# Optimization experiments

Measured on AMD Instinct MI355X. Metric: run time of the kernel, lower is better.

## Reference

```python
"""One inference step of a YOCO-style hybrid decoder trunk (DEPTH layers) for two request groups.

Layers 0..N_A-1: pre-RMSNorm Griffin recurrent block (GeLU gate branch x [width-4 causal depthwise conv -> RG-LRU] branch) + pre-RMSNorm gated ConvFFN.
After layer N_A-1 (incl. its ConvFFN) ONE shared K/V (GQA, QK-normed keys) is projected from the residual stream.
Layers N_A..DEPTH-1: pre-RMSNorm sliding-window (128) GQA with learned per-head sinks, per-head QK RMSNorm and a shared
T5 relative-position bias, attending to the shared K/V; + pre-RMSNorm gated ConvFFN.

Inputs: x_prompt (BATCH, SEQ, D_MODEL), x_sample (DEC_BATCH, DEC_SEQ, D_MODEL),
  state_lru_h (N_A, DEC_BATCH, D_RNN), state_lru_conv (N_A, DEC_BATCH, CONV_W-1, D_RNN),
  state_ffn_conv (DEPTH, DEC_BATCH, FFN_CONV_W-1, D_FF),
  cache_k_win / cache_v_win (DEC_BATCH, WINDOW, N_KV_HEADS, HEAD_DIM) = shared K/V of positions PAST_LEN-WINDOW..PAST_LEN-1,
  then weights.
Returns (y_prompt (BATCH,SEQ,D), y_sample (DEC_BATCH,DEC_SEQ,D),
  lru_h_p (N_A,BATCH,D_RNN), lru_conv_p (N_A,BATCH,CONV_W-1,D_RNN), ffn_conv_p (DEPTH,BATCH,FFN_CONV_W-1,D_FF),
  k_win_p (BATCH,WINDOW,N_KV_HEADS,HEAD_DIM), v_win_p (same),
  lru_h_s (N_A,DEC_BATCH,D_RNN), lru_conv_s (N_A,DEC_BATCH,CONV_W-1,D_RNN), ffn_conv_s (DEPTH,DEC_BATCH,FFN_CONV_W-1,D_FF),
  k_win_s (DEC_BATCH,WINDOW,N_KV_HEADS,HEAD_DIM), v_win_s (same)).
"""
import math
import jax, jax.numpy as jnp
from jax import lax


D_MODEL = 1024
BATCH = 4
SEQ = 4096
DEPTH = 4
DEC_BATCH = 128
DEC_SEQ = 8

N_A = DEPTH // 2
N_B = DEPTH - N_A
D_RNN = D_MODEL
N_LRU_BLOCKS = 4
LRU_BW = D_RNN // N_LRU_BLOCKS
CONV_W = 4
C_GATE = 8.0
N_HEADS = 16
N_KV_HEADS = 4
HEAD_DIM = 64
GROUP = N_HEADS // N_KV_HEADS
WINDOW = 128
ATTN_BLOCK = WINDOW
N_BUCKETS = 32
MAX_DISTANCE = 128
D_FF = 3 * D_MODEL
FFN_CONV_W = 3
EPS = 1e-6
NEG_INF = -1e30


def rmsnorm(x, g):
    xf = x.astype(jnp.float32)
    y = xf * lax.rsqrt(jnp.mean(xf * xf, axis=-1, keepdims=True) + EPS)
    return (y * g.astype(jnp.float32)).astype(x.dtype)


def causal_dwconv(x, buf, w, b):
    """x (B,T,C), buf (B,W-1,C) previous inputs, w (W,C), b (C,). Returns y (B,T,C), new buffer (B,W-1,C)."""
    T = x.shape[1]
    W = w.shape[0]
    xp = jnp.concatenate([buf.astype(x.dtype), x], axis=1)
    y = b
    for k in range(W):
        y = y + w[k] * xp[:, k:k + T]
    return y, xp[:, T:]


def lru_scan(a, b, h0):
    """h_t = a_t * h_{t-1} + b_t over positions. a, b (B,T,C) f32; h0 (B,C) f32."""
    def step(h, ab):
        a_t, b_t = ab
        h = a_t * h + b_t
        return h, h
    h_last, hs = lax.scan(step, h0, (jnp.swapaxes(a, 0, 1), jnp.swapaxes(b, 0, 1)))
    return jnp.swapaxes(hs, 0, 1), h_last


def rglru_block(xn, h0, conv_buf, w_in, conv_w, conv_b, gr_w, gr_b, gi_w, gi_b, lam, w_out):
    B, T, _ = xn.shape
    u = xn @ w_in
    gate, xb = u[..., :D_RNN], u[..., D_RNN:]
    xc, new_buf = causal_dwconv(xb, conv_buf, conv_w, conv_b)
    xblk = xc.reshape(B, T, N_LRU_BLOCKS, LRU_BW)
    r = jax.nn.sigmoid(jnp.einsum('btnc,ncd->btnd', xblk, gr_w).reshape(B, T, D_RNN) + gr_b)
    i = jax.nn.sigmoid(jnp.einsum('btnc,ncd->btnd', xblk, gi_w).reshape(B, T, D_RNN) + gi_b)
    log_a = -C_GATE * r.astype(jnp.float32) * jax.nn.softplus(-lam.astype(jnp.float32))
    a = jnp.exp(log_a)
    b = jnp.sqrt(-jnp.expm1(2.0 * log_a)) * (i * xc).astype(jnp.float32)
    hs, h_last = lru_scan(a, b, h0.astype(jnp.float32))
    y = (jax.nn.gelu(gate) * hs.astype(xn.dtype)) @ w_out
    return y, h_last.astype(h0.dtype), new_buf.astype(conv_buf.dtype)


def conv_ffn(xn, buf, w_up, conv_w, conv_b, w_down):
    u = xn @ w_up
    g, v = u[..., :D_FF], u[..., D_FF:]
    gc, new_buf = causal_dwconv(g, buf, conv_w, conv_b)
    return (jax.nn.gelu(gc) * v) @ w_down, new_buf.astype(buf.dtype)


def rel_bucket(dist):
    """T5 causal relative-position bucket of distance q_pos - k_pos (int32)."""
    max_exact = N_BUCKETS // 2
    d = jnp.maximum(dist, 0)
    df = jnp.maximum(d, 1).astype(jnp.float32)
    large = max_exact + (jnp.log(df / max_exact) / math.log(MAX_DISTANCE / max_exact)
                         * (N_BUCKETS - max_exact)).astype(jnp.int32)
    large = jnp.minimum(large, N_BUCKETS - 1)
    return jnp.where(d < max_exact, d, large)


def rel_bias_heads(rel_bias, dist):
    b = rel_bias.astype(jnp.float32)[rel_bucket(dist)]
    Q, S = dist.shape
    return jnp.moveaxis(b, -1, 0).reshape(N_KV_HEADS, GROUP, Q, S)


def sink_softmax(scores, sinks):
    """scores (...,KV,G,Q,S) f32; sinks (KV,G): softmax with one extra learned logit per head in the denominator."""
    s = sinks.astype(jnp.float32)[:, :, None]
    m = jnp.maximum(jnp.max(scores, axis=-1), s)
    p = jnp.exp(scores - m[..., None])
    denom = jnp.sum(p, axis=-1) + jnp.exp(s - m)
    return p / denom[..., None]


def swa_prompt(q, k, v, sinks, rel_bias):
    """Banded sliding-window attention. q (B,S,H,HD); k,v (B,S,KV,HD)."""
    B, S = q.shape[0], q.shape[1]
    nb = S // ATTN_BLOCK
    qb = q.reshape(B, nb, ATTN_BLOCK, N_KV_HEADS, GROUP, HEAD_DIM)
    kc = k.reshape(B, nb, ATTN_BLOCK, N_KV_HEADS, HEAD_DIM)
    vc = v.reshape(B, nb, ATTN_BLOCK, N_KV_HEADS, HEAD_DIM)
    kb = jnp.concatenate([jnp.concatenate([jnp.zeros_like(kc[:, :1]), kc[:, :-1]], axis=1), kc], axis=2)
    vb = jnp.concatenate([jnp.concatenate([jnp.zeros_like(vc[:, :1]), vc[:, :-1]], axis=1), vc], axis=2)
    scores = jnp.einsum('bnqkgd,bnskd->bnkgqs', qb, kb,
                        preferred_element_type=jnp.float32) * (HEAD_DIM ** -0.5)
    qi = jnp.arange(ATTN_BLOCK)[:, None]
    sj = jnp.arange(2 * ATTN_BLOCK)[None, :]
    dist = qi + ATTN_BLOCK - sj
    band = (dist >= 0) & (dist < WINDOW)
    has_prev = (jnp.arange(nb)[:, None, None] > 0) | (sj >= ATTN_BLOCK)[None]
    valid = band[None] & has_prev
    scores = jnp.where(valid[None, :, None, None], scores + rel_bias_heads(rel_bias, dist), NEG_INF)
    probs = sink_softmax(scores, sinks.reshape(N_KV_HEADS, GROUP))
    out = jnp.einsum('bnkgqs,bnskd->bnqkgd', probs.astype(v.dtype), vb)
    return out.reshape(B, S, N_HEADS * HEAD_DIM)


def swa_sample(q, k_all, v_all, sinks, rel_bias):
    """q (DB,T,H,HD); k_all,v_all (DB,WINDOW+T,KV,HD) = window buffer followed by the new rows."""
    DB, T = q.shape[0], q.shape[1]
    L = k_all.shape[1]
    W = L - T
    qg = q.reshape(DB, T, N_KV_HEADS, GROUP, HEAD_DIM)
    scores = jnp.einsum('btkgd,bskd->bkgts', qg, k_all,
                        preferred_element_type=jnp.float32) * (HEAD_DIM ** -0.5)
    dist = jnp.arange(T)[:, None] + W - jnp.arange(L)[None, :]
    valid = (dist >= 0) & (dist < WINDOW)
    scores = jnp.where(valid, scores + rel_bias_heads(rel_bias, dist), NEG_INF)
    probs = sink_softmax(scores, sinks.reshape(N_KV_HEADS, GROUP))
    out = jnp.einsum('bkgts,bskd->btkgd', probs.astype(v_all.dtype), v_all)
    return out.reshape(DB, T, N_HEADS * HEAD_DIM)


def shared_kv(x, kv_norm, w_kv, b_kv, k_norm):
    B, T, _ = x.shape
    kv = rmsnorm(x, kv_norm) @ w_kv + b_kv
    hkv = N_KV_HEADS * HEAD_DIM
    k = rmsnorm(kv[..., :hkv].reshape(B, T, N_KV_HEADS, HEAD_DIM), k_norm)
    v = kv[..., hkv:].reshape(B, T, N_KV_HEADS, HEAD_DIM)
    return k, v


def trunk(x, lru_h, lru_conv, ffn_conv, win_k, win_v, P, prompt):
    B, T, _ = x.shape
    new_h, new_c, new_f = [], [], []
    k = v = new_k = new_v = None
    for layer in range(DEPTH):
        if layer < N_A:
            i = layer
            y, h_i, c_i = rglru_block(rmsnorm(x, P['a_norm'][i]), lru_h[i], lru_conv[i],
                                      P['a_w_in'][i], P['a_conv_w'][i], P['a_conv_b'][i],
                                      P['a_gate_r_w'][i], P['a_gate_r_b'][i],
                                      P['a_gate_i_w'][i], P['a_gate_i_b'][i],
                                      P['a_lambda'][i], P['a_w_out'][i])
            new_h.append(h_i)
            new_c.append(c_i)
        else:
            j = layer - N_A
            q = rmsnorm(x, P['b_norm'][j]) @ P['w_q'][j] + P['b_q'][j]
            q = rmsnorm(q.reshape(B, T, N_HEADS, HEAD_DIM), P['q_norm'][j])
            if prompt:
                o = swa_prompt(q, k, v, P['sinks'][j], P['rel_bias'])
            else:
                o = swa_sample(q, k, v, P['sinks'][j], P['rel_bias'])
            y = o @ P['w_o'][j] + P['b_o'][j]
        x = x + y
        f, f_i = conv_ffn(rmsnorm(x, P['f_norm'][layer]), ffn_conv[layer], P['f_w_up'][layer],
                          P['f_conv_w'][layer], P['f_conv_b'][layer], P['f_w_down'][layer])
        new_f.append(f_i)
        x = x + f
        if layer == N_A - 1:
            k, v = shared_kv(x, P['kv_norm'], P['w_kv'], P['b_kv'], P['k_norm'])
            if not prompt:
                k = jnp.concatenate([win_k.astype(k.dtype), k], axis=1)
                v = jnp.concatenate([win_v.astype(v.dtype), v], axis=1)
            new_k = k[:, -WINDOW:]
            new_v = v[:, -WINDOW:]
    return x, jnp.stack(new_h), jnp.stack(new_c), jnp.stack(new_f), new_k, new_v


def setup_inputs(seed: int = 0) -> dict:
    key = jax.random.key(seed)
    ks = iter(jax.random.split(key, 48))

    def nrm(shape, scale):
        return scale * jax.random.normal(next(ks), shape, jnp.float32)

    def gain(shape):
        return 1.0 + nrm(shape, 0.05)

    HQ = N_HEADS * HEAD_DIM
    HKV = N_KV_HEADS * HEAD_DIM
    a_c = jax.random.uniform(next(ks), (N_A, D_RNN), jnp.float32, 0.9, 0.999)
    a_base = jnp.exp(jnp.log(a_c) / C_GATE)
    a_lambda = jnp.log(a_base) - jnp.log1p(-a_base)
    return {
        "x_prompt": nrm((BATCH, SEQ, D_MODEL), 1.0),
        "x_sample": nrm((DEC_BATCH, DEC_SEQ, D_MODEL), 1.0),
        "state_lru_h": nrm((N_A, DEC_BATCH, D_RNN), 0.5),
        "state_lru_conv": nrm((N_A, DEC_BATCH, CONV_W - 1, D_RNN), 0.5),
        "state_ffn_conv": nrm((DEPTH, DEC_BATCH, FFN_CONV_W - 1, D_FF), 0.5),
        "cache_k_win": nrm((DEC_BATCH, WINDOW, N_KV_HEADS, HEAD_DIM), 1.0),
        "cache_v_win": nrm((DEC_BATCH, WINDOW, N_KV_HEADS, HEAD_DIM), 1.0),
        "a_norm": gain((N_A, D_MODEL)),
        "a_w_in": nrm((N_A, D_MODEL, 2 * D_RNN), D_MODEL ** -0.5),
        "a_conv_w": nrm((N_A, CONV_W, D_RNN), CONV_W ** -0.5),
        "a_conv_b": nrm((N_A, D_RNN), 0.02),
        "a_gate_r_w": nrm((N_A, N_LRU_BLOCKS, LRU_BW, LRU_BW), LRU_BW ** -0.5),
        "a_gate_r_b": nrm((N_A, D_RNN), 0.02),
        "a_gate_i_w": nrm((N_A, N_LRU_BLOCKS, LRU_BW, LRU_BW), LRU_BW ** -0.5),
        "a_gate_i_b": nrm((N_A, D_RNN), 0.02),
        "a_lambda": a_lambda,
        "a_w_out": nrm((N_A, D_RNN, D_MODEL), D_RNN ** -0.5),
        "kv_norm": gain((D_MODEL,)),
        "w_kv": nrm((D_MODEL, 2 * HKV), D_MODEL ** -0.5),
        "b_kv": nrm((2 * HKV,), 0.02),
        "k_norm": gain((HEAD_DIM,)),
        "b_norm": gain((N_B, D_MODEL)),
        "w_q": nrm((N_B, D_MODEL, HQ), D_MODEL ** -0.5),
        "b_q": nrm((N_B, HQ), 0.02),
        "q_norm": gain((N_B, HEAD_DIM)),
        "sinks": nrm((N_B, N_HEADS), 0.5),
        "w_o": nrm((N_B, HQ, D_MODEL), HQ ** -0.5),
        "b_o": nrm((N_B, D_MODEL), 0.02),
        "rel_bias": nrm((N_BUCKETS, N_HEADS), 0.5),
        "f_norm": gain((DEPTH, D_MODEL)),
        "f_w_up": nrm((DEPTH, D_MODEL, 2 * D_FF), D_MODEL ** -0.5),
        "f_conv_w": nrm((DEPTH, FFN_CONV_W, D_FF), FFN_CONV_W ** -0.5),
        "f_conv_b": nrm((DEPTH, D_FF), 0.02),
        "f_w_down": nrm((DEPTH, D_FF, D_MODEL), D_FF ** -0.5),
    }


def reference(x_prompt, x_sample, state_lru_h, state_lru_conv, state_ffn_conv, cache_k_win, cache_v_win,
              a_norm, a_w_in, a_conv_w, a_conv_b, a_gate_r_w, a_gate_r_b, a_gate_i_w, a_gate_i_b,
              a_lambda, a_w_out, kv_norm, w_kv, b_kv, k_norm, b_norm, w_q, b_q, q_norm, sinks,
              w_o, b_o, rel_bias, f_norm, f_w_up, f_conv_w, f_conv_b, f_w_down):
    P = dict(a_norm=a_norm, a_w_in=a_w_in, a_conv_w=a_conv_w, a_conv_b=a_conv_b,
             a_gate_r_w=a_gate_r_w, a_gate_r_b=a_gate_r_b, a_gate_i_w=a_gate_i_w, a_gate_i_b=a_gate_i_b,
             a_lambda=a_lambda, a_w_out=a_w_out, kv_norm=kv_norm, w_kv=w_kv, b_kv=b_kv, k_norm=k_norm,
             b_norm=b_norm, w_q=w_q, b_q=b_q, q_norm=q_norm, sinks=sinks, w_o=w_o, b_o=b_o,
             rel_bias=rel_bias, f_norm=f_norm, f_w_up=f_w_up, f_conv_w=f_conv_w, f_conv_b=f_conv_b,
             f_w_down=f_w_down)
    B = x_prompt.shape[0]
    dt = x_prompt.dtype
    zero_h = jnp.zeros((N_A, B, D_RNN), dt)
    zero_c = jnp.zeros((N_A, B, CONV_W - 1, D_RNN), dt)
    zero_f = jnp.zeros((DEPTH, B, FFN_CONV_W - 1, D_FF), dt)
    y_prompt, h_p, c_p, f_p, k_p, v_p = trunk(x_prompt, zero_h, zero_c, zero_f, None, None, P, True)
    y_sample, h_s, c_s, f_s, k_s, v_s = trunk(x_sample, state_lru_h, state_lru_conv, state_ffn_conv,
                                              cache_k_win, cache_v_win, P, False)
    return (y_prompt, y_sample, h_p, c_p, f_p, k_p, v_p, h_s, c_s, f_s, k_s, v_s)
```

## Files before the change

### kernel.hip

```cpp
#include <hip/hip_runtime.h>
#include <cstdio>
#include <cstdint>

#ifndef MK_PER_PHASE
#define MK_PER_PHASE 0
#endif

#ifndef PROBE_KIND
#define PROBE_KIND -1
#endif
#ifndef PROBE_REP
#define PROBE_REP 1
#endif
#ifdef PROBE_NOSMALL
#define PROBE_SKIP_SMALL probe_extra
#else
#define PROBE_SKIP_SMALL false
#endif
#define LAS __attribute__((address_space(3)))
#define GAS __attribute__((address_space(1)))
typedef _Float16 f16;
typedef _Float16 f16x2 __attribute__((ext_vector_type(2)));
typedef _Float16 f16x4 __attribute__((ext_vector_type(4)));
typedef _Float16 f16x8 __attribute__((ext_vector_type(8)));
typedef float f32x2 __attribute__((ext_vector_type(2)));
typedef float f32x4 __attribute__((ext_vector_type(4)));
typedef float f32x16 __attribute__((ext_vector_type(16)));
typedef unsigned u32x2 __attribute__((ext_vector_type(2)));
typedef unsigned u32x4 __attribute__((ext_vector_type(4)));
typedef short s16x4 __attribute__((ext_vector_type(4)));
typedef GAS unsigned gu32;

constexpr int MP = 16384, MS = 1024, M = MP + MS, D = 1024, FF = 3072, SEQ = 4096, TS = 8, NDB = 128;
constexpr float EPS = 1e-6f;
constexpr float LOG2E = 1.4426950408889634f;
constexpr float QSCALE = 0.125f * LOG2E;

constexpr size_t O_Y = 0, O_HP = 17825792, O_CP = 17833984, O_FP = 17858560, O_KP = 17956864, O_VP = 18087936,
                 O_HS = 18219008, O_CS = 18481152, O_FS = 19267584, O_KS = 22413312, O_VS = 26607616, O_END = 30801920;

constexpr size_t MiB = 1u << 20;
constexpr size_t WS_CTL = 0, CTL_ZERO_BYTES = 65536;
constexpr size_t WS_WIN = 2 * MiB;
constexpr size_t WS_WG = 10 * MiB;
constexpr size_t WS_WOUT = 12 * MiB;
constexpr size_t WS_WUP = 16 * MiB;
constexpr size_t WS_WDN = 64 * MiB;
constexpr size_t WS_WKV = 88 * MiB;
constexpr size_t WS_WQ = 89 * MiB;
constexpr size_t WS_WO = 93 * MiB;
constexpr size_t WS_CONST = 97 * MiB;
constexpr size_t WS_SS = 98 * MiB;
constexpr size_t WS_PH = 100 * MiB;
constexpr size_t WS_X16 = 102 * MiB;
constexpr size_t WS_K16 = 136 * MiB, WS_V16 = 144 * MiB;
constexpr size_t WS_KS16 = 152 * MiB, WS_VS16 = 162 * MiB;
constexpr size_t WS_GF = 172 * MiB, WS_VF = 175 * MiB, WS_GL = 178 * MiB;
constexpr size_t WS_XF = WS_GF, WS_XL = WS_VF;
constexpr size_t WS_R1 = 182 * MiB;
constexpr size_t WS_GG = WS_R1, WS_XB = WS_R1 + 34 * MiB, WS_XC = WS_R1 + 68 * MiB, WS_LA = WS_R1 + 102 * MiB, WS_BB = WS_R1 + 136 * MiB;
constexpr size_t WS_Y16 = WS_XB;
constexpr size_t WS_Q16 = WS_R1, WS_O16 = WS_R1 + 34 * MiB;
constexpr size_t WS_H16 = WS_R1;
constexpr size_t WS_END = WS_R1 + 170 * MiB;

constexpr int C_SP2 = 0;
constexpr int C_BIAS2 = 2048;
constexpr int C_SINK2 = 4096;

constexpr int CW_BAR = 4096;

constexpr int RING_BYTES = 131072;
constexpr int LDS_BYTES = 155648;
constexpr int LDSCTL_OFF = LDS_BYTES - 1024, MISC_OFF = LDSCTL_OFF + 320;

__device__ __forceinline__ unsigned pk2h(float lo, float hi) { f32x2 v = {lo, hi}; f16x2 h = __builtin_convertvector(v, f16x2); return __builtin_bit_cast(unsigned, h); }
__device__ __forceinline__ void ld8(const f16* p, float (&o)[8]) { const f16x8 v = *(const f16x8*)p;
#pragma unroll
    for (int i = 0; i < 8; ++i) o[i] = (float)v[i]; }
__device__ __forceinline__ void st8(f16* p, const float (&v)[8]) { u32x4 w; w.x = pk2h(v[0], v[1]); w.y = pk2h(v[2], v[3]); w.z = pk2h(v[4], v[5]); w.w = pk2h(v[6], v[7]); *(u32x4*)p = w; }
__device__ __forceinline__ float gelu_t(float x) {
    const float e = __builtin_amdgcn_exp2f(x * (-2.302208198f - 0.10294324f * x * x));
    return x * __builtin_amdgcn_rcpf(1.0f + e);
}
__device__ __forceinline__ float sigmoid_f(float x) { return __builtin_amdgcn_rcpf(1.0f + __builtin_amdgcn_exp2f(-LOG2E * x)); }
template <int CTRL> __device__ __forceinline__ float dppf(float v) { return __builtin_bit_cast(float, __builtin_amdgcn_update_dpp(0, __builtin_bit_cast(int, v), CTRL, 0xf, 0xf, false)); }
#define SHR1 0x111
#define SHR2 0x112
#define SHR4 0x114
#define SHR8 0x118
template <int CTRL> __device__ __forceinline__ float dpp1(float v) { return __builtin_bit_cast(float, __builtin_amdgcn_update_dpp(0x3f800000, __builtin_bit_cast(int, v), CTRL, 0xf, 0xf, false)); }
template <int CTRL> __device__ __forceinline__ float dppz(float v) { return __builtin_bit_cast(float, __builtin_amdgcn_update_dpp(0, __builtin_bit_cast(int, v), CTRL, 0xf, 0xf, true)); }
__device__ __forceinline__ float xor16f(float v) { return __builtin_bit_cast(float, __builtin_amdgcn_ds_swizzle(__builtin_bit_cast(int, v), 0x401F)); }
__device__ __forceinline__ float other32f(float v) { const unsigned u = __builtin_bit_cast(unsigned, v); auto r = __builtin_amdgcn_permlane32_swap(u, u, false, false);
    return __builtin_bit_cast(float, r[0] ^ r[1] ^ u); }
__device__ __forceinline__ float sum16_32(float v) { v += xor16f(v); return v + other32f(v); }
__device__ __forceinline__ float sum8(float v) { v += dppf<0xB1>(v); v += dppf<0x4E>(v); return v + dppf<0x141>(v); }
#define ROR1 0x121
#define ROR2 0x122
#define ROR3 0x123

#ifndef PG8_SP2
#define PG8_SP2 1
#endif
#ifndef PG8_ALIGN
#define PG8_ALIGN 1
#endif
namespace pg8 {
constexpr int BM = 256, BK = 64, HALF = 128, HTB = HALF * BK * 2, STAGE_BYTES = 8 * HTB, NXCD = 8, WGM = 8;
__host__ __device__ __forceinline__ int lds_byte(int r, int c) { const int st = (r >> 4) * 2 + (c >> 5), rr = r & 15, cc = c & 31, ob = rr * 64 + cc * 2; return st * 1024 + (ob ^ (((ob >> 9) & 1) << 5)); }
__host__ __device__ __forceinline__ void stage_rc(int b, int& R, int& C) { const int st = b / 1024, sb = b % 1024, swz = sb ^ (((sb >> 9) & 1) << 5); R = (st >> 1) * 16 + swz / 64; C = (st & 1) * 32 + (swz % 64) / 2; }
__host__ __device__ __forceinline__ int perm32(int rho) { const int n = rho >> 4, i = rho & 15; return 8 * (i >> 2) + 4 * n + (i & 3); }

struct Unit { int pm, pn; };
struct Gemm { const f16* A; const f16* Bt; int M, N, K, lda, amode; };

struct StaticOrder {
    int nM, nN, nwg, G, c; bool lin;
    __device__ void init(int M_, int N_, int G_, int c_, bool lin_ = false) { nM = M_ / BM; nN = N_ / BM; nwg = nM * nN; G = G_; c = c_; lin = lin_; }
    __device__ bool next(int i, Unit& u) const {
        const long L = (long)i * G + c; if (L >= nwg) return false;
        if (lin) { u.pm = (int)(L % nM); u.pn = (int)(L / nM); return true; }
        int wgid = (int)L; { const int q = nwg / NXCD, r = nwg % NXCD, xcd = wgid % NXCD, off = wgid / NXCD; wgid = (xcd < r ? xcd * (q + 1) : r * (q + 1) + (xcd - r) * q) + off; }
        const int nig = WGM * nN, gid = wgid / nig, fm = gid * WGM, gsz = (nM - fm) < WGM ? (nM - fm) : WGM;
        u.pm = fm + ((wgid % nig) % gsz); u.pn = (wgid % nig) / gsz; return true;
    }
};

template <class Epi>
__device__ __forceinline__ void gemm_phase(LAS unsigned char* lds, const Gemm g, const StaticOrder& S, const Epi& E, const int tid) {
    const int wid = __builtin_amdgcn_readfirstlane(tid >> 6), lane = tid & 63, wr = wid >> 2, wc = wid & 3, fr = lane & 15, fq = lane >> 4;
    const int K = g.K, nt = K / BK, lda = g.lda;
    unsigned voffA[2], voffB[2];
#pragma unroll
    for (int i = 0; i < 2; ++i) { int R, C; stage_rc(tid * 16 + i * 8192, R, C); const int Rb = Epi::PERM ? ((R & ~31) + perm32(R & 31)) : R;
        const int Ra = (R & ~63) + 4 * (R & 15) + ((R >> 4) & 3);
        voffA[i] = (unsigned)(Ra * lda + C) * 2u; voffB[i] = (unsigned)(Rb * K + C) * 2u; }
    const size_t kstep = (size_t)(BK * 2);
    const size_t hstepA = (size_t)HALF * lda * 2, hstepB = (size_t)HALF * K * 2;
    const size_t tstepA = 2 * hstepA, tstepB = 2 * hstepB;
    const unsigned ldsw = (unsigned)wid * 1024u;
    const int aoff = lds_byte(wr * 64 + fr, fq * 8), boff = lds_byte(wc * 32 + fr, fq * 8);
#define PG8_SA(b, h) (((b) * 2 + (h)) * HTB)
#define PG8_SB(b, h) ((4 + (b) * 2 + (h)) * HTB)
#define PG8_STAGE(bufoff, gbase, voff) do { _Pragma("unroll") for (int _i = 0; _i < 2; ++_i) \
        __builtin_amdgcn_global_load_lds((const unsigned*)((const char*)(gbase) + (voff)[_i]), (LAS unsigned*)(lds + (bufoff) + ldsw + _i * 8192), 16, 0, 0); } while (0)
#define PG8_LDA(dst, b, h) do { _Pragma("unroll") for (int m = 0; m < 4; ++m) _Pragma("unroll") for (int k = 0; k < 2; ++k) dst[m][k] = *(const LAS f16x8*)(lds + PG8_SA(b, h) + aoff + m * 2048 + k * 1024); } while (0)
#define PG8_LDB(dst, b, h) do { _Pragma("unroll") for (int n = 0; n < 2; ++n) _Pragma("unroll") for (int k = 0; k < 2; ++k) dst[n][k] = *(const LAS f16x8*)(lds + PG8_SB(b, h) + boff + n * 2048 + k * 1024); } while (0)
#define PG8_MMA(ai, bj, At, Bt) do { __builtin_amdgcn_s_setprio(1); _Pragma("unroll") for (int m = 0; m < 4; ++m) _Pragma("unroll") for (int n = 0; n < 2; ++n) _Pragma("unroll") for (int k = 0; k < 2; ++k) \
        acc[ai][bj][m][n] = __builtin_amdgcn_mfma_f32_16x16x32_f16(Bt[n][k], At[m][k], acc[ai][bj][m][n], 0, 0, 0); __builtin_amdgcn_s_setprio(0); } while (0)
#define PG8_WAIT_V(n) asm volatile("s_waitcnt vmcnt(" #n ")" ::: "memory")
#define PG8_WAIT_L(n) asm volatile("s_waitcnt lgkmcnt(" #n ")" ::: "memory")
#define PG8_BAR __builtin_amdgcn_s_barrier()
#define PG8_SCHED __builtin_amdgcn_sched_barrier(0)
#define PG8_ACOL(u) ((size_t)(g.amode ? (((u).pn >> 1) * 256 * 2) : 0))
    Unit cur, nxt; int ui = 0;
    if (!S.next(0, cur)) return;
    f32x4 acc[2][2][4][2];
#pragma unroll
    for (int a = 0; a < 2; ++a)
#pragma unroll
        for (int b = 0; b < 2; ++b)
#pragma unroll
            for (int m = 0; m < 4; ++m)
#pragma unroll
                for (int n = 0; n < 2; ++n) acc[a][b][m][n] = (f32x4){0.f, 0.f, 0.f, 0.f};
    f16x8 At[4][2], B0[2][2], B1[2][2];
    const char* cA = (const char*)g.A + (size_t)cur.pm * tstepA + PG8_ACOL(cur); const char* cB = (const char*)g.Bt + (size_t)cur.pn * tstepB;
#if PG8_SP2
    PG8_STAGE(PG8_SB(0, 0), cB, voffB); PG8_STAGE(PG8_SB(0, 1), cB + hstepB, voffB); PG8_STAGE(PG8_SA(0, 0), cA, voffA); PG8_STAGE(PG8_SA(0, 1), cA + hstepA, voffA);
    if (wr == 1) PG8_BAR;
    PG8_WAIT_V(2); PG8_BAR;
    PG8_STAGE(PG8_SB(1, 0), cB + kstep, voffB); PG8_STAGE(PG8_SA(1, 0), cA + kstep, voffA); PG8_STAGE(PG8_SB(1, 1), cB + hstepB + kstep, voffB);
    PG8_WAIT_V(6); PG8_BAR;
#else
    PG8_STAGE(PG8_SB(0, 0), cB, voffB); PG8_STAGE(PG8_SA(0, 0), cA, voffA); PG8_STAGE(PG8_SB(0, 1), cB + hstepB, voffB); PG8_STAGE(PG8_SA(0, 1), cA + hstepA, voffA);
    if (wr == 1) PG8_BAR;
    PG8_WAIT_V(4); PG8_BAR;
    PG8_STAGE(PG8_SB(1, 0), cB + kstep, voffB); PG8_STAGE(PG8_SA(1, 0), cA + kstep, voffA); PG8_STAGE(PG8_SB(1, 1), cB + hstepB + kstep, voffB);
    PG8_WAIT_V(6); PG8_BAR;
#endif
    for (;;) {
        const bool has_next = S.next(ui + 1, nxt);
        const char* nA = has_next ? (const char*)g.A + (size_t)nxt.pm * tstepA + PG8_ACOL(nxt) : cA; const char* nB = has_next ? (const char*)g.Bt + (size_t)nxt.pn * tstepB : cB;
#pragma unroll 1
        for (int t = 0; t < nt; t += 2) {
            const bool last = (t == nt - 2);
            const char* a1 = cA + (size_t)(t + 1) * kstep;
            const char* a2 = last ? nA : cA + (size_t)(t + 2) * kstep; const char* b2 = last ? nB : cB + (size_t)(t + 2) * kstep;
            const char* a3 = a2 + kstep; const char* b3 = b2 + kstep;
#if PG8_SP2
            PG8_LDB(B0, 0, 0); PG8_LDB(B1, 0, 1); PG8_SCHED; PG8_LDA(At, 0, 0); PG8_STAGE(PG8_SA(1, 1), a1 + hstepA, voffA);
            PG8_WAIT_V(8); PG8_WAIT_L(0); PG8_BAR; PG8_MMA(0, 0, At, B0); PG8_MMA(0, 1, At, B1); PG8_BAR; PG8_SCHED;
            PG8_LDA(At, 0, 1); PG8_STAGE(PG8_SB(0, 0), b2, voffB); PG8_STAGE(PG8_SB(0, 1), b2 + hstepB, voffB); PG8_STAGE(PG8_SA(0, 0), a2, voffA);
            PG8_WAIT_V(8); PG8_WAIT_L(0); PG8_BAR; PG8_MMA(1, 0, At, B0); PG8_MMA(1, 1, At, B1); PG8_BAR; PG8_SCHED;
            PG8_LDB(B0, 1, 0); PG8_LDB(B1, 1, 1); PG8_SCHED; PG8_LDA(At, 1, 0); PG8_STAGE(PG8_SA(0, 1), a2 + hstepA, voffA);
            PG8_WAIT_V(8); PG8_WAIT_L(0); PG8_BAR; PG8_MMA(0, 0, At, B0); PG8_MMA(0, 1, At, B1); PG8_BAR; PG8_SCHED;
            PG8_LDA(At, 1, 1); PG8_STAGE(PG8_SB(1, 0), b3, voffB); PG8_STAGE(PG8_SB(1, 1), b3 + hstepB, voffB); PG8_STAGE(PG8_SA(1, 0), a3, voffA);
            PG8_WAIT_V(8); PG8_WAIT_L(0); PG8_BAR; PG8_MMA(1, 0, At, B0); PG8_MMA(1, 1, At, B1); PG8_BAR; PG8_SCHED;
        #else
            PG8_LDB(B0, 0, 0); PG8_SCHED; PG8_LDA(At, 0, 0); PG8_STAGE(PG8_SA(1, 1), a1 + hstepA, voffA);
            PG8_WAIT_L(8); PG8_BAR; PG8_WAIT_L(0); PG8_MMA(0, 0, At, B0); PG8_BAR; PG8_SCHED;
            PG8_LDB(B1, 0, 1); PG8_STAGE(PG8_SB(0, 0), b2, voffB);
            PG8_BAR; PG8_WAIT_L(0); PG8_MMA(0, 1, At, B1); PG8_BAR;
            PG8_LDA(At, 0, 1); PG8_STAGE(PG8_SA(0, 0), a2, voffA);
            PG8_BAR; PG8_WAIT_L(0); PG8_MMA(1, 0, At, B0); PG8_BAR; PG8_SCHED;
            PG8_STAGE(PG8_SB(0, 1), b2 + hstepB, voffB);
            PG8_WAIT_V(6); PG8_BAR; PG8_MMA(1, 1, At, B1); PG8_BAR;
            PG8_LDB(B0, 1, 0); PG8_SCHED; PG8_LDA(At, 1, 0); PG8_STAGE(PG8_SA(0, 1), a2 + hstepA, voffA);
            PG8_WAIT_L(8); PG8_BAR; PG8_WAIT_L(0); PG8_MMA(0, 0, At, B0); PG8_BAR; PG8_SCHED;
            PG8_LDB(B1, 1, 1); PG8_STAGE(PG8_SB(1, 0), b3, voffB);
            PG8_BAR; PG8_WAIT_L(0); PG8_MMA(0, 1, At, B1); PG8_BAR;
            PG8_LDA(At, 1, 1); PG8_STAGE(PG8_SA(1, 0), a3, voffA);
            PG8_BAR; PG8_WAIT_L(0); PG8_MMA(1, 0, At, B0); PG8_BAR; PG8_SCHED;
            PG8_STAGE(PG8_SB(1, 1), b3 + hstepB, voffB);
            PG8_WAIT_V(6); PG8_BAR; PG8_MMA(1, 1, At, B1); PG8_BAR;
#endif
        }
#if PG8_ALIGN
        if (wr == 0) PG8_BAR;
#endif
        { int z_ = 0; asm volatile("" : "+v"(z_));
          const int l2 = (int)__builtin_amdgcn_mbcnt_hi(~0u, __builtin_amdgcn_mbcnt_lo(~0u, (unsigned)z_));
          E(acc, cur, wr, wc, l2 & 15, l2 >> 4); }
        if (!has_next) break;
#pragma unroll
        for (int a = 0; a < 2; ++a)
#pragma unroll
            for (int b = 0; b < 2; ++b)
#pragma unroll
                for (int m = 0; m < 4; ++m)
#pragma unroll
                    for (int n = 0; n < 2; ++n) acc[a][b][m][n] = (f32x4){0.f, 0.f, 0.f, 0.f};
        cur = nxt; cA = nA; cB = nB; ++ui;
#if PG8_ALIGN
        if (wr == 1) PG8_BAR;
#endif
    }
    PG8_WAIT_V(0);
#if !PG8_ALIGN
    if (wr == 0) PG8_BAR;
#endif
    PG8_BAR;
#undef PG8_SA
#undef PG8_SB
#undef PG8_STAGE
#undef PG8_LDA
#undef PG8_LDB
#undef PG8_MMA
#undef PG8_WAIT_V
#undef PG8_WAIT_L
#undef PG8_BAR
#undef PG8_SCHED
#undef PG8_ACOL
}
}
using pg8::Unit;

__device__ __forceinline__ float row_rstd(const float* SS, int row, int fq) {
    const f32x4 s = *(const f32x4*)(SS + (size_t)row * 16 + fq * 4);
    float t = (s.x + s.y) + (s.z + s.w);
    t = sum16_32(t);
    return __builtin_amdgcn_rsqf(t * (1.0f / 1024.0f) + EPS);
}
#define ACC_T const f32x4 (&acc)[2][2][4][2]

__device__ __forceinline__ f16x2 h2(float a, float b) { f32x2 v = {a, b}; return __builtin_convertvector(v, f16x2); }
template <int CTRL> __device__ __forceinline__ f16x2 dpph2(f16x2 v) { return __builtin_bit_cast(f16x2, __builtin_amdgcn_mov_dpp(__builtin_bit_cast(int, v), CTRL, 0xf, 0xf, true)); }
__device__ __forceinline__ f16x2 exp2_h2(f16x2 t) { unsigned r; asm("v_exp_f16_e32 %0, %1\n\ts_nop 0\n\tv_exp_f16_sdwa %0, %1 dst_sel:WORD_1 dst_unused:UNUSED_PRESERVE src0_sel:WORD_1\n\ts_nop 0" : "=&v"(r) : "v"(t)); return __builtin_bit_cast(f16x2, r); }
__device__ __forceinline__ f16x2 rcp_h2(f16x2 t)  { unsigned r; asm("v_rcp_f16_e32 %0, %1\n\ts_nop 0\n\tv_rcp_f16_sdwa %0, %1 dst_sel:WORD_1 dst_unused:UNUSED_PRESERVE src0_sel:WORD_1\n\ts_nop 0" : "=&v"(r) : "v"(t)); return __builtin_bit_cast(f16x2, r); }
__device__ __forceinline__ f16x2 gelu_h2(f16x2 x) {
    const f16x2 c1 = {(f16)-2.302208198f, (f16)-2.302208198f}, c2 = {(f16)-0.10294324f, (f16)-0.10294324f}, one = {(f16)1.0f, (f16)1.0f};
    f16x2 t = x * x; t = t * c2 + c1; t = x * t;
    return x * rcp_h2(exp2_h2(t) + one);
}
#define SB_ __builtin_amdgcn_sched_barrier(0)
__device__ __forceinline__ void gelu4_h2(const f16x2 (&x)[4], f16x2 (&r)[4]) {
    const f16x2 c1 = {(f16)-2.302208198f, (f16)-2.302208198f}, c2 = {(f16)-0.10294324f, (f16)-0.10294324f}, one = {(f16)1.0f, (f16)1.0f};
    f16x2 t[4];
    SB_;
#pragma unroll
    for (int k = 0; k < 4; ++k) t[k] = x[k] * x[k];
    SB_;
#pragma unroll
    for (int k = 0; k < 4; ++k) t[k] = t[k] * c2 + c1;
    SB_;
#pragma unroll
    for (int k = 0; k < 4; ++k) t[k] = x[k] * t[k];
    SB_;
    unsigned e[4];
#pragma unroll
    for (int k = 0; k < 4; ++k) asm("v_exp_f16_e32 %0, %1" : "=&v"(e[k]) : "v"(t[k]));
    SB_;
#pragma unroll
    for (int k = 0; k < 4; ++k) asm("v_exp_f16_sdwa %0, %1 dst_sel:WORD_1 dst_unused:UNUSED_PRESERVE src0_sel:WORD_1" : "+v"(e[k]) : "v"(t[k]));
    SB_;
#pragma unroll
    for (int k = 0; k < 4; ++k) t[k] = __builtin_bit_cast(f16x2, e[k]) + one;
    SB_;
#pragma unroll
    for (int k = 0; k < 4; ++k) asm("v_rcp_f16_e32 %0, %1" : "=&v"(e[k]) : "v"(t[k]));
    SB_;
#pragma unroll
    for (int k = 0; k < 4; ++k) asm("v_rcp_f16_sdwa %0, %1 dst_sel:WORD_1 dst_unused:UNUSED_PRESERVE src0_sel:WORD_1" : "+v"(e[k]) : "v"(t[k]));
    SB_;
#pragma unroll
    for (int k = 0; k < 4; ++k) t[k] = __builtin_bit_cast(f16x2, e[k]);
    SB_;
#pragma unroll
    for (int k = 0; k < 4; ++k) r[k] = x[k] * t[k];
    SB_;
}
struct EpiIn {
    static constexpr bool PERM = true;
    const float* SS; f16* GG; f16* XC; f16* XF; f16* XL; const float* cw; const float* cb; float* conv_p;
    __device__ __forceinline__ void operator()(ACC_T, const Unit& u, int wr, int wc, int fr, int fq) const {
        const bool gate = u.pn < 4;
        const int col0 = (u.pn & 3) * 256 + wc * 32 + 8 * fq;
        if (gate) {
            float rsa[2][4];
#pragma unroll
            for (int ai = 0; ai < 2; ++ai)
#pragma unroll
                for (int m = 0; m < 4; ++m) rsa[ai][m] = row_rstd(SS, u.pm * 256 + ai * 128 + wr * 64 + 4 * fr + m, fq);
#pragma unroll
            for (int ai = 0; ai < 2; ++ai)
#pragma unroll
                for (int m = 0; m < 4; ++m) {
                    const int row = u.pm * 256 + ai * 128 + wr * 64 + 4 * fr + m;
                    const f16x2 rs2 = h2(rsa[ai][m], rsa[ai][m]);
#pragma unroll
                    for (int bj = 0; bj < 2; ++bj) {
                        u32x4 w;
#pragma unroll
                        for (int j = 0; j < 4; ++j) { const f16x2 x = h2(acc[ai][bj][m][j >> 1][2 * (j & 1)], acc[ai][bj][m][j >> 1][2 * (j & 1) + 1]) * rs2; w[j] = __builtin_bit_cast(unsigned, gelu_h2(x)); }
                        *(u32x4*)(GG + (size_t)row * 1024 + col0 + bj * 128) = w;
                    }
                }
        } else {
#pragma unroll
            for (int bj = 0; bj < 2; ++bj) {
                const int col = col0 + bj * 128;
                f16x2 w0[4], w1[4], w2[4], w3[4], b0[4];
#pragma unroll
                for (int j = 0; j < 4; ++j) { w0[j] = h2(cw[col + 2 * j], cw[col + 2 * j + 1]); w1[j] = h2(cw[1024 + col + 2 * j], cw[1024 + col + 2 * j + 1]); w2[j] = h2(cw[2048 + col + 2 * j], cw[2048 + col + 2 * j + 1]);
                                              w3[j] = h2(cw[3072 + col + 2 * j], cw[3072 + col + 2 * j + 1]); b0[j] = h2(cb[col + 2 * j], cb[col + 2 * j + 1]); }
#pragma unroll
                for (int ai = 0; ai < 2; ++ai) {
                    const int cidx = u.pm * 4 + ai * 2 + wr, rowb = u.pm * 256 + ai * 128 + wr * 64 + 4 * fr;
                    float rs4[4];
#pragma unroll
                    for (int m = 0; m < 4; ++m) rs4[m] = row_rstd(SS, rowb + m, fq);
                    f16x2 x[4][4];
#pragma unroll
                    for (int m = 0; m < 4; ++m) { const f16x2 rs2 = h2(rs4[m], rs4[m]);
#pragma unroll
                        for (int j = 0; j < 4; ++j) x[m][j] = h2(acc[ai][bj][m][j >> 1][2 * (j & 1)], acc[ai][bj][m][j >> 1][2 * (j & 1) + 1]) * rs2; }
                    u32x4 xc[4];
#pragma unroll
                    for (int j = 0; j < 4; ++j) {
                        const f16x2 p3 = dpph2<SHR1>(x[3][j]), p2 = dpph2<SHR1>(x[2][j]), p1 = dpph2<SHR1>(x[1][j]);
                        xc[0][j] = __builtin_bit_cast(unsigned, b0[j] + w0[j] * p1 + w1[j] * p2 + w2[j] * p3 + w3[j] * x[0][j]);
                        xc[1][j] = __builtin_bit_cast(unsigned, b0[j] + w0[j] * p2 + w1[j] * p3 + w2[j] * x[0][j] + w3[j] * x[1][j]);
                        xc[2][j] = __builtin_bit_cast(unsigned, b0[j] + w0[j] * p3 + w1[j] * x[0][j] + w2[j] * x[1][j] + w3[j] * x[2][j]);
                        xc[3][j] = __builtin_bit_cast(unsigned, b0[j] + w0[j] * x[0][j] + w1[j] * x[1][j] + w2[j] * x[2][j] + w3[j] * x[3][j]);
                    }
#pragma unroll
                    for (int m = 0; m < 4; ++m) {
                        *(u32x4*)(XC + (size_t)(rowb + m) * 1024 + col) = xc[m];
#define XR_ (u32x4){__builtin_bit_cast(unsigned, x[m][0]), __builtin_bit_cast(unsigned, x[m][1]), __builtin_bit_cast(unsigned, x[m][2]), __builtin_bit_cast(unsigned, x[m][3])}
                        if (m < 3 && fr == 0) *(u32x4*)(XF + ((size_t)cidx * 3 + m) * 1024 + col) = XR_;
                        if (m >= 1 && fr == 15) {
                            *(u32x4*)(XL + ((size_t)cidx * 3 + (m - 1)) * 1024 + col) = XR_;
                            const int t = (rowb + m) & 4095;
                            if (t >= 4093) { float* dst = conv_p + ((size_t)((rowb + m) >> 12) * 3 + (t - 4093)) * 1024 + col; *(f32x4*)dst = acc[ai][bj][m][0] * rs4[m]; *(f32x4*)(dst + 4) = acc[ai][bj][m][1] * rs4[m]; }
                        }
#undef XR_
                    }
                }
            }
        }
    }
};

__device__ __forceinline__ void gate_ab(float ar, float ai_, float cbr, float cbi, float csp, float xc, float& a, float& b) {
    const float r = __builtin_amdgcn_rcpf(1.0f + __builtin_amdgcn_exp2f(ar * -LOG2E + cbr)), ig = __builtin_amdgcn_rcpf(1.0f + __builtin_amdgcn_exp2f(ai_ * -LOG2E + cbi));
    a = __builtin_amdgcn_exp2f(-r * csp);
    b = __builtin_amdgcn_sqrtf(__builtin_fmaf(-a, a, 1.0f)) * ig * xc;
}
constexpr int GL_TOT = 131072, GL_AGL = GL_TOT + 4096, GL_CAR = GL_AGL + 16384;
constexpr int CW_GFLAG = 8192;
__device__ __forceinline__ unsigned flag_ld(unsigned* p) { return __hip_atomic_load(p, __ATOMIC_RELAXED, __HIP_MEMORY_SCOPE_AGENT); }
struct EpiGate {
    static constexpr bool PERM = true;
    const f16* XC; const f16* GG; f16* Y; float* AGG; unsigned* FLG; float* hp; const float* br; const float* bi; const float* sp2; LAS unsigned char* lds;
    __device__ __forceinline__ void operator()(const f32x4 (&acc)[2][2][4][2], const Unit& u, int wr, int wc, int fr, int fq) const {
        const int cl = 32 * wc + 8 * fq, ch0 = 128 * u.pn + cl;
        const f16* xcp = XC + (size_t)(u.pm * 256 + wr * 64 + 4 * fr) * 1024 + ch0;
        LAS float* TOT = (LAS float*)(lds + GL_TOT);
        u32x2 hlp[2][2][4], acp[2][2][4];
        u32x2 xhi[2][4];
#pragma unroll
        for (int n = 0; n < 2; ++n) {
            float cbr[4], cbi[4], csp[4];
#pragma unroll
            for (int j = 0; j < 4; ++j) { cbr[j] = br[ch0 + 4 * n + j] * -LOG2E; cbi[j] = bi[ch0 + 4 * n + j] * -LOG2E; csp[j] = sp2[ch0 + 4 * n + j]; }
#pragma unroll
            for (int ai = 0; ai < 2; ++ai) {
                float a[4][4], b[4][4];
#pragma unroll
                for (int m = 0; m < 4; ++m) {
                    f16x4 xc;
                    if (n == 0) { const u32x4 x8 = *(const u32x4*)(xcp + (size_t)(ai * 128 + m) * 1024); xc = __builtin_bit_cast(f16x4, (u32x2){x8.x, x8.y}); xhi[ai][m] = (u32x2){x8.z, x8.w}; }
                    else xc = __builtin_bit_cast(f16x4, xhi[ai][m]);
#pragma unroll
                    for (int j = 0; j < 4; ++j) gate_ab(acc[ai][0][m][n][j], acc[ai][1][m][n][j], cbr[j], cbi[j], csp[j], (float)xc[j], a[m][j], b[m][j]);
                }
#pragma unroll
                for (int m = 1; m < 4; ++m)
#pragma unroll
                    for (int j = 0; j < 4; ++j) { b[m][j] = a[m][j] * b[m - 1][j] + b[m][j]; a[m][j] = a[m][j] * a[m - 1][j]; }
                float A[4], B[4];
#pragma unroll
                for (int j = 0; j < 4; ++j) { A[j] = a[3][j]; B[j] = b[3][j]; }
#define SCAN_STEP(CTRL, D) _Pragma("unroll") for (int j = 0; j < 4; ++j) { const float ap = dpp1<CTRL>(A[j]), bp = dppz<CTRL>(B[j]); B[j] = A[j] * bp + B[j]; A[j] = A[j] * ap; }
                SCAN_STEP(SHR1, 1) SCAN_STEP(SHR2, 2) SCAN_STEP(SHR4, 4) SCAN_STEP(SHR8, 8)
#undef SCAN_STEP
                float Ae[4], Be[4];
#pragma unroll
                for (int j = 0; j < 4; ++j) { Ae[j] = dpp1<SHR1>(A[j]); Be[j] = dppz<SHR1>(B[j]); }
#pragma unroll
                for (int m = 0; m < 4; ++m) {
                    hlp[n][ai][m] = (u32x2){pk2h(a[m][0] * Be[0] + b[m][0], a[m][1] * Be[1] + b[m][1]), pk2h(a[m][2] * Be[2] + b[m][2], a[m][3] * Be[3] + b[m][3])};
                    acp[n][ai][m] = (u32x2){pk2h(a[m][0] * Ae[0], a[m][1] * Ae[1]), pk2h(a[m][2] * Ae[2], a[m][3] * Ae[3])};
                    asm volatile("" : "+v"(hlp[n][ai][m]), "+v"(acp[n][ai][m]));
                }
                if (fr == 15) {
                    LAS float* t = TOT + ((ai * 2 + wr) * 128 + cl + 4 * n) * 2;
                    *(LAS f32x4*)t = (f32x4){A[0], B[0], A[1], B[1]}; *(LAS f32x4*)(t + 4) = (f32x4){A[2], B[2], A[3], B[3]};
                }
            }
            __builtin_amdgcn_sched_barrier(0);
        }
        asm volatile("" ::: "memory");
        int frg = fr; asm volatile("" : "+v"(frg));
        u32x4 ggv[2][4];
#pragma unroll
        for (int ai = 0; ai < 2; ++ai)
#pragma unroll
            for (int m = 0; m < 4; ++m) ggv[ai][m] = *(const u32x4*)(GG + (size_t)(u.pm * 256 + ai * 128 + wr * 64 + 4 * frg + m) * 1024 + 128 * u.pn + 32 * wc + 8 * (frg - fr + fq));
        asm volatile("s_waitcnt lgkmcnt(0)" ::: "memory"); __builtin_amdgcn_s_barrier(); asm volatile("" ::: "memory");
        const int wid = wr * 4 + wc, lane = fq * 16 + fr, tid = wid * 64 + lane, sp = u.pm & 15;
        float* aggb = AGG + (size_t)(u.pn * 64) * 256;
        unsigned* flg = FLG + u.pn * 64;
        if (wid == 0) {
#pragma unroll
            for (int hh = 0; hh < 2; ++hh) {
                const int c = lane + 64 * hh; float P = 1.f, H = 0.f;
#pragma unroll
                for (int k = 0; k < 4; ++k) { const f32x2 t = *(const LAS f32x2*)(TOT + (k * 128 + c) * 2); H = t.x * H + t.y; P *= t.x; }
                __hip_atomic_store((GAS unsigned long long*)(aggb + (size_t)u.pm * 256 + 2 * c), ((unsigned long long)__builtin_bit_cast(unsigned, H) << 32) | __builtin_bit_cast(unsigned, P), __ATOMIC_RELAXED, __HIP_MEMORY_SCOPE_AGENT);
            }
            asm volatile("s_waitcnt vmcnt(0)" ::: "memory");
            if (lane == 0) __hip_atomic_store(flg + u.pm, 1u, __ATOMIC_RELAXED, __HIP_MEMORY_SCOPE_AGENT);
            if (lane < sp) { unsigned* f = flg + u.pm - 1 - lane; unsigned spn = 0; while (flag_ld(f) == 0u) { __builtin_amdgcn_s_sleep(1); if (++spn > (1u << 20)) break; } }
            __builtin_amdgcn_fence(__ATOMIC_ACQUIRE, "agent");
            asm volatile("s_waitcnt vmcnt(0)" ::: "memory");
        }
        asm volatile("" ::: "memory"); __builtin_amdgcn_s_barrier(); asm volatile("" ::: "memory");
        {   LAS float* AGL = (LAS float*)(lds + GL_AGL);
            for (int it = tid; it < sp * 64; it += 512) { const int k = 1 + (it >> 6), q = it & 63;
                const f32x4 v = *(const f32x4*)(aggb + (size_t)(u.pm - k) * 256 + q * 4); *(LAS f32x4*)(AGL + k * 256 + q * 4) = v; }
        }
        asm volatile("s_waitcnt vmcnt(0) lgkmcnt(0)" ::: "memory"); __builtin_amdgcn_s_barrier(); asm volatile("" ::: "memory");
        if (tid < 128) {
            const LAS float* AGL = (const LAS float*)(lds + GL_AGL); LAS float* CAR = (LAS float*)(lds + GL_CAR);
            float carry = 0.f;
            for (int k = sp; k >= 1; --k) { const f32x2 t = *(const LAS f32x2*)(AGL + k * 256 + 2 * tid); carry = t.x * carry + t.y; }
#pragma unroll
            for (int k = 0; k < 4; ++k) { CAR[k * 128 + tid] = carry; const f32x2 t = *(const LAS f32x2*)(TOT + (k * 128 + tid) * 2); carry = t.x * carry + t.y; }
            if (sp == 15) hp[(size_t)(u.pm >> 4) * 1024 + 128 * u.pn + tid] = carry;
        }
        asm volatile("s_waitcnt lgkmcnt(0)" ::: "memory"); __builtin_amdgcn_s_barrier(); asm volatile("" ::: "memory");
        int fry = fr; asm volatile("" : "+v"(fry));
#pragma unroll
        for (int ai = 0; ai < 2; ++ai) {
            const LAS float* cp = (const LAS float*)(lds + GL_CAR) + (ai * 2 + wr) * 128 + cl;
            const f32x4 c0 = *(const LAS f32x4*)cp, c1 = *(const LAS f32x4*)(cp + 4);
            const f16x2 cpk[4] = {h2(c0[0], c0[1]), h2(c0[2], c0[3]), h2(c1[0], c1[1]), h2(c1[2], c1[3])};
#pragma unroll
            for (int m = 0; m < 4; ++m) {
                const int row = u.pm * 256 + ai * 128 + wr * 64 + 4 * fry + m;
                const u32x4 gw = ggv[ai][m];
                u32x4 o;
#pragma unroll
                for (int n = 0; n < 2; ++n)
#pragma unroll
                    for (int k = 0; k < 2; ++k) {
                        const unsigned h_ = hlp[n][ai][m][k], a_ = acp[n][ai][m][k], g_ = gw[2 * n + k];
                        const f16x2 hl = __builtin_bit_cast(f16x2, h_), ac = __builtin_bit_cast(f16x2, a_), gg = __builtin_bit_cast(f16x2, g_);
                        o[2 * n + k] = __builtin_bit_cast(unsigned, (hl + ac * cpk[2 * n + k]) * gg);
                    }
                *(u32x4*)(Y + (size_t)row * 1024 + 128 * u.pn + 32 * wc + 8 * (fry - fr + fq)) = o;
            }
        }
    }
};

struct EpiRes {
    static constexpr bool PERM = true;
    const float* xin;
    float* yout;
    f16* X16; float* SS; const float* bias; bool dry;
    __device__ __forceinline__ void fin(const f32x4 (&acc)[2][2][4][2], const f32x4 (&bv)[2][2], const f32x4& x0, const f32x4& x1, int ai, int bj, int m, int row, int col, float& ss) const {
        const f32x4 v0 = x0 + acc[ai][bj][m][0] + bv[bj][0], v1 = x1 + acc[ai][bj][m][1] + bv[bj][1];
        u32x4 h; h.x = pk2h(v0[0], v0[1]); h.y = pk2h(v0[2], v0[3]); h.z = pk2h(v1[0], v1[1]); h.w = pk2h(v1[2], v1[3]);
        if (!dry && !yout) *(u32x4*)(X16 + (size_t)row * 1024 + col) = h;
        if (yout) { float* y = yout + (size_t)row * 1024 + col; *(f32x4*)y = v0; *(f32x4*)(y + 4) = v1; }
        ss += ((v0[0] * v0[0] + v0[1] * v0[1]) + (v0[2] * v0[2] + v0[3] * v0[3])) + ((v1[0] * v1[0] + v1[1] * v1[1]) + (v1[2] * v1[2] + v1[3] * v1[3]));
    }
    __device__ __forceinline__ void operator()(const f32x4 (&acc)[2][2][4][2], const Unit& u, int wr, int wc, int fr, int fq) const {
        const int col0 = u.pn * 256 + wc * 32 + 8 * fq;
        f32x4 bv[2][2];
#pragma unroll
        for (int bj = 0; bj < 2; ++bj)
#pragma unroll
            for (int n = 0; n < 2; ++n) bv[bj][n] = bias ? *(const f32x4*)(bias + col0 + bj * 128 + n * 4) : (f32x4){0.f, 0.f, 0.f, 0.f};
#pragma unroll
        for (int ai = 0; ai < 2; ++ai) {
            const int rowb = u.pm * 256 + ai * 128 + wr * 64 + 4 * fr;
            if (xin) {
                f32x4 xa[4][2][2];
#pragma unroll
                for (int m = 0; m < 4; ++m)
#pragma unroll
                    for (int bj = 0; bj < 2; ++bj) { const float* p = xin + (size_t)(rowb + m) * 1024 + col0 + bj * 128; xa[m][bj][0] = *(const f32x4*)p; xa[m][bj][1] = *(const f32x4*)(p + 4); }
                asm volatile("" ::: "memory");
#pragma unroll
                for (int m = 0; m < 4; ++m) { float ss = 0.f;
#pragma unroll
                    for (int bj = 0; bj < 2; ++bj) fin(acc, bv, xa[m][bj][0], xa[m][bj][1], ai, bj, m, rowb + m, col0 + bj * 128, ss);
                    ss = sum16_32(ss);
                    if (fq == 0 && !dry && !yout) SS[(size_t)(rowb + m) * 16 + u.pn * 4 + wc] = ss; }
            } else {
                f16x8 xa[4][2];
#pragma unroll
                for (int m = 0; m < 4; ++m)
#pragma unroll
                    for (int bj = 0; bj < 2; ++bj) xa[m][bj] = *(const f16x8*)(X16 + (size_t)(rowb + m) * 1024 + col0 + bj * 128);
                asm volatile("" ::: "memory");
#pragma unroll
                for (int m = 0; m < 4; ++m) { float ss = 0.f;
#pragma unroll
                    for (int bj = 0; bj < 2; ++bj) { const f16x8 q = xa[m][bj]; const f32x4 x0 = {(float)q[0], (float)q[1], (float)q[2], (float)q[3]}, x1 = {(float)q[4], (float)q[5], (float)q[6], (float)q[7]};
                        fin(acc, bv, x0, x1, ai, bj, m, rowb + m, col0 + bj * 128, ss); }
                    ss = sum16_32(ss);
                    if (fq == 0 && !dry && !yout) SS[(size_t)(rowb + m) * 16 + u.pn * 4 + wc] = ss; }
            }
            asm volatile("" ::: "memory");
        }
    }
};

struct EpiUp {
    static constexpr bool PERM = true;
    const float* SS; f16* H; f16* GF; f16* VF; f16* GL; const float* cw; const float* cb; const float* st; float* fp; float* fs;
    __device__ __forceinline__ void operator()(const f32x4 (&acc)[2][2][4][2], const Unit& u, int wr, int wc, int fr, int fq) const {
        const int ch0 = 128 * u.pn + 32 * wc + 8 * fq;
        f16x2 w0[4], w1[4], w2[4], b0[4];
#pragma unroll
        for (int j = 0; j < 4; ++j) { w0[j] = h2(cw[ch0 + 2 * j], cw[ch0 + 2 * j + 1]); w1[j] = h2(cw[FF + ch0 + 2 * j], cw[FF + ch0 + 2 * j + 1]);
                                      w2[j] = h2(cw[2 * FF + ch0 + 2 * j], cw[2 * FF + ch0 + 2 * j + 1]); b0[j] = h2(cb[ch0 + 2 * j], cb[ch0 + 2 * j + 1]); }
#pragma unroll
        for (int ai = 0; ai < 2; ++ai) {
            const int cidx = u.pm * 4 + ai * 2 + wr, rowb = u.pm * 256 + ai * 128 + wr * 64 + 4 * fr;
            float rsa[4];
#pragma unroll
            for (int m = 0; m < 4; ++m) rsa[m] = row_rstd(SS, rowb + m, fq);
            f16x2 g[4][4], v[4][4];
#pragma unroll
            for (int m = 0; m < 4; ++m) { const f16x2 rs2 = h2(rsa[m], rsa[m]);
#pragma unroll
                for (int j = 0; j < 4; ++j) { g[m][j] = h2(acc[ai][0][m][j >> 1][2 * (j & 1)], acc[ai][0][m][j >> 1][2 * (j & 1) + 1]) * rs2;
                                              v[m][j] = h2(acc[ai][1][m][j >> 1][2 * (j & 1)], acc[ai][1][m][j >> 1][2 * (j & 1) + 1]) * rs2; } }
            u32x4 hw[4];
#pragma unroll
            for (int j = 0; j < 4; ++j) {
                const f16x2 p3 = dpph2<SHR1>(g[3][j]), p2 = dpph2<SHR1>(g[2][j]);
                const f16x2 gc[4] = {b0[j] + w0[j] * p2 + w1[j] * p3 + w2[j] * g[0][j], b0[j] + w0[j] * p3 + w1[j] * g[0][j] + w2[j] * g[1][j],
                                     b0[j] + w0[j] * g[0][j] + w1[j] * g[1][j] + w2[j] * g[2][j], b0[j] + w0[j] * g[1][j] + w1[j] * g[2][j] + w2[j] * g[3][j]};
                f16x2 ge[4]; gelu4_h2(gc, ge);
#pragma unroll
                for (int m = 0; m < 4; ++m) hw[m][j] = __builtin_bit_cast(unsigned, ge[m] * v[m][j]);
            }
#pragma unroll
            for (int m = 0; m < 4; ++m) {
                *(u32x4*)(H + (size_t)(rowb + m) * FF + ch0) = hw[m];
#define GR_ (u32x4){__builtin_bit_cast(unsigned, g[m][0]), __builtin_bit_cast(unsigned, g[m][1]), __builtin_bit_cast(unsigned, g[m][2]), __builtin_bit_cast(unsigned, g[m][3])}
                if (m < 2 && fr == 0) {
                    *(u32x4*)(GF + ((size_t)cidx * 2 + m) * FF + ch0) = GR_;
                    *(u32x4*)(VF + ((size_t)cidx * 2 + m) * FF + ch0) = (u32x4){__builtin_bit_cast(unsigned, v[m][0]), __builtin_bit_cast(unsigned, v[m][1]), __builtin_bit_cast(unsigned, v[m][2]), __builtin_bit_cast(unsigned, v[m][3])};
                }
                if (m >= 2 && fr == 15) {
                    *(u32x4*)(GL + ((size_t)cidx * 2 + (m - 2)) * FF + ch0) = GR_;
                    const int t = (rowb + m) & 4095;
                    if (t >= 4094) { float* dst = fp + ((size_t)((rowb + m) >> 12) * 2 + (t - 4094)) * FF + ch0;
                        *(f32x4*)dst = acc[ai][0][m][0] * rsa[m]; *(f32x4*)(dst + 4) = acc[ai][0][m][1] * rsa[m]; }
                }
#undef GR_
            }
        }
    }
};

struct EpiKV {
    static constexpr bool PERM = true;
    const float* SS; const float* bkv; const float* knorm; f16* K16; f16* V16; f16* KS16; f16* VS16; float* out;
    __device__ __forceinline__ void operator()(ACC_T, const Unit& u, int wr, int wc, int fr, int fq) const {
        const bool isv = u.pn == 1;
        f32x4 bv[2][2], gn[2][2];
#pragma unroll
        for (int bj = 0; bj < 2; ++bj)
#pragma unroll
            for (int n = 0; n < 2; ++n) { const int d = 32 * bj + 8 * fq + 4 * n; bv[bj][n] = *(const f32x4*)(bkv + u.pn * 256 + 64 * wc + d); gn[bj][n] = *(const f32x4*)(knorm + d); }
        float rsa[2][4];
#pragma unroll
        for (int ai = 0; ai < 2; ++ai)
#pragma unroll
            for (int m = 0; m < 4; ++m) rsa[ai][m] = row_rstd(SS, u.pm * 256 + ai * 128 + wr * 64 + 4 * fr + m, fq);
#pragma unroll
        for (int ai = 0; ai < 2; ++ai)
#pragma unroll
            for (int m = 0; m < 4; ++m) {
                const int row = u.pm * 256 + ai * 128 + wr * 64 + 4 * fr + m;
                const float rs = rsa[ai][m];
                f32x4 v[2][2]; float ss = 0.f;
#pragma unroll
                for (int bj = 0; bj < 2; ++bj)
#pragma unroll
                    for (int n = 0; n < 2; ++n) { v[bj][n] = acc[ai][bj][m][n] * rs + bv[bj][n]; const f32x4 q = v[bj][n]; ss += (q[0] * q[0] + q[1] * q[1]) + (q[2] * q[2] + q[3] * q[3]); }
                ss = sum16_32(ss);
                const float ri = __builtin_amdgcn_rsqf(ss * (1.0f / 64.0f) + EPS);
                f16* d16 = (isv ? V16 : K16) + (size_t)row * 256 + 64 * wc; float* d32 = nullptr;
                { const int t = row & 4095; if (t >= 3968) d32 = out + (isv ? O_VP : O_KP) + ((size_t)(row >> 12) * 128 + (t - 3968)) * 256 + 64 * wc; }
#pragma unroll
                for (int bj = 0; bj < 2; ++bj) {
                    const int d = 32 * bj + 8 * fq;
                    f32x4 o0 = v[bj][0], o1 = v[bj][1]; if (!isv) { o0 = o0 * ri * gn[bj][0]; o1 = o1 * ri * gn[bj][1]; }
                    u32x4 h; h.x = pk2h(o0[0], o0[1]); h.y = pk2h(o0[2], o0[3]); h.z = pk2h(o1[0], o1[1]); h.w = pk2h(o1[2], o1[3]);
                    *(u32x4*)(d16 + d) = h;
                    if (d32) { *(f32x4*)(d32 + d) = o0; *(f32x4*)(d32 + d + 4) = o1; }
                }
            }
    }
};

struct EpiQ {
    static constexpr bool PERM = true;
    const float* SS; const float* bq; const float* qnorm; f16* Q16;
    __device__ __forceinline__ void operator()(ACC_T, const Unit& u, int wr, int wc, int fr, int fq) const {
        f32x4 bv[2][2], gn[2][2];
        const int hc = u.pn * 256 + 64 * wc;
#pragma unroll
        for (int bj = 0; bj < 2; ++bj)
#pragma unroll
            for (int n = 0; n < 2; ++n) { const int d = 32 * bj + 8 * fq + 4 * n; bv[bj][n] = *(const f32x4*)(bq + hc + d); gn[bj][n] = *(const f32x4*)(qnorm + d) * QSCALE; }
        float rsa[2][4];
#pragma unroll
        for (int ai = 0; ai < 2; ++ai)
#pragma unroll
            for (int m = 0; m < 4; ++m) rsa[ai][m] = row_rstd(SS, u.pm * 256 + ai * 128 + wr * 64 + 4 * fr + m, fq);
#pragma unroll
        for (int ai = 0; ai < 2; ++ai)
#pragma unroll
            for (int m = 0; m < 4; ++m) {
                const int row = u.pm * 256 + ai * 128 + wr * 64 + 4 * fr + m;
                const float rs = rsa[ai][m];
                f32x4 v[2][2]; float ss = 0.f;
#pragma unroll
                for (int bj = 0; bj < 2; ++bj)
#pragma unroll
                    for (int n = 0; n < 2; ++n) { v[bj][n] = acc[ai][bj][m][n] * rs + bv[bj][n]; const f32x4 q = v[bj][n]; ss += (q[0] * q[0] + q[1] * q[1]) + (q[2] * q[2] + q[3] * q[3]); }
                ss = sum16_32(ss);
                const float ri = __builtin_amdgcn_rsqf(ss * (1.0f / 64.0f) + EPS);
#pragma unroll
                for (int bj = 0; bj < 2; ++bj) {
                    const int d = 32 * bj + 8 * fq;
                    const f32x4 o0 = v[bj][0] * ri * gn[bj][0], o1 = v[bj][1] * ri * gn[bj][1];
                    u32x4 h; h.x = pk2h(o0[0], o0[1]); h.y = pk2h(o0[2], o0[3]); h.z = pk2h(o1[0], o1[1]); h.w = pk2h(o1[2], o1[3]);
                    *(u32x4*)(Q16 + (size_t)row * 1024 + hc + d) = h;
                }
            }
    }
};
#undef ACC_T


__device__ __forceinline__ float rstd_row(const float* SS, int row) {
    const f32x4* p = (const f32x4*)(SS + (size_t)row * 16);
    const f32x4 a = p[0], b = p[1], c = p[2], d = p[3];
    const float t = ((a.x + a.y) + (a.z + a.w)) + ((b.x + b.y) + (b.z + b.w)) + ((c.x + c.y) + (c.z + c.w)) + ((d.x + d.y) + (d.z + d.w));
    return __builtin_amdgcn_rsqf(t * (1.0f / 1024.0f) + EPS);
}
namespace sg {
constexpr int TST = 68;
constexpr int PT_BYTES = 64 * TST * 4;
struct SGemm { const f16* A; int lda; const f16* Bt; int K; };
template <class EPI>
__device__ __forceinline__ void stile_finish(LAS unsigned char* lds, const f32x4 (&acc)[4][4], const EPI& E, int rt, int ct, int wave) {
    int z_ = 0; asm volatile("" : "+v"(z_));
    const int lane_ = (int)__builtin_amdgcn_mbcnt_hi(~0u, __builtin_amdgcn_mbcnt_lo(~0u, (unsigned)z_)), tid = wave * 64 + lane_, fr = lane_ & 15, fq = lane_ >> 4;
    LAS float* P = (LAS float*)(lds + wave * PT_BYTES);
#pragma unroll
    for (int mb = 0; mb < 4; ++mb)
#pragma unroll
        for (int nb = 0; nb < 4; ++nb) *(LAS f32x4*)(P + (16 * mb + fr) * TST + 16 * nb + 4 * fq) = acc[mb][nb];
    __syncthreads();
    {   const int r = tid >> 3, c8 = (tid & 7) * 8;
        LAS float* T0 = (LAS float*)lds + r * TST + c8;
        f32x4 s0 = *(LAS f32x4*)T0, s1 = *(LAS f32x4*)(T0 + 4);
#pragma unroll
        for (int w = 1; w < 8; ++w) { const LAS float* Tw = (const LAS float*)(lds + w * PT_BYTES) + r * TST + c8; s0 += *(const LAS f32x4*)Tw; s1 += *(const LAS f32x4*)(Tw + 4); }
        if constexpr (EPI::ROWSCALE) { const float rs = rstd_row(E.SS, MP + 64 * rt + r); s0 = s0 * rs; s1 = s1 * rs; }
        *(LAS f32x4*)T0 = s0; *(LAS f32x4*)(T0 + 4) = s1;
    }
    __syncthreads();
    E.tile((LAS float*)lds, rt, ct, tid);
    __syncthreads();
}
template <int NSTEP, class EPI>
__device__ __forceinline__ void sgemm_phase(LAS unsigned char* lds, const SGemm g, const int nct, const EPI& E, const int vcu, const int G, const int tid) {
    const int lane = tid & 63, wave = __builtin_amdgcn_readfirstlane(tid >> 6), fr = lane & 15, fq = lane >> 4;
    constexpr int kw = NSTEP * 32;
    const int nunits = 16 * nct;
    if constexpr (NSTEP == 4) {
        int su = vcu; if (su >= nunits) return;
        f16x8 af[4][4], bf[4][4]; int rt_have = -1;
        {   const int ct = su >> 4;
#pragma unroll
            for (int nb = 0; nb < 4; ++nb) { const f16* Bb = g.Bt + (size_t)(E.brow(ct, nb) + fr) * g.K + wave * kw + 8 * fq;
#pragma unroll
                for (int s = 0; s < 4; ++s) bf[s][nb] = *(const f16x8*)(Bb + 32 * s); } }
        for (; su < nunits; su += G) {
            const int rt = su & 15, ct = su >> 4;
            if (rt != rt_have) { rt_have = rt; const f16* Ab = g.A + (size_t)(MP + 64 * rt + fr) * g.lda + E.acol(ct) + wave * kw + 8 * fq;
#pragma unroll
                for (int mb = 0; mb < 4; ++mb)
#pragma unroll
                    for (int s = 0; s < 4; ++s) af[s][mb] = *(const f16x8*)(Ab + (size_t)mb * 16 * g.lda + 32 * s); }
            f32x4 acc[4][4];
#pragma unroll
            for (int a = 0; a < 4; ++a)
#pragma unroll
                for (int b = 0; b < 4; ++b) acc[a][b] = (f32x4){0.f, 0.f, 0.f, 0.f};
#pragma unroll
            for (int s = 0; s < 4; ++s)
#pragma unroll
                for (int mb = 0; mb < 4; ++mb)
#pragma unroll
                    for (int nb = 0; nb < 4; ++nb) acc[mb][nb] = __builtin_amdgcn_mfma_f32_16x16x32_f16(bf[s][nb], af[s][mb], acc[mb][nb], 0, 0, 0);
            if (su + G < nunits) { const int ctn = (su + G) >> 4;
#pragma unroll
                for (int nb = 0; nb < 4; ++nb) { const f16* Bb = g.Bt + (size_t)(E.brow(ctn, nb) + fr) * g.K + wave * kw + 8 * fq;
#pragma unroll
                    for (int s = 0; s < 4; ++s) bf[s][nb] = *(const f16x8*)(Bb + 32 * s); } }
            stile_finish(lds, acc, E, rt, ct, wave);
        }
    } else {
        constexpr int CH = NSTEP >= 2 ? 2 : 1, NCH = NSTEP / CH;
        for (int su = vcu; su < nunits; su += G) {
            const int rt = su & 15, ct = su >> 4;
            f32x4 acc[4][4];
#pragma unroll
            for (int a = 0; a < 4; ++a)
#pragma unroll
                for (int b = 0; b < 4; ++b) acc[a][b] = (f32x4){0.f, 0.f, 0.f, 0.f};
            const f16* Ab = g.A + (size_t)(MP + 64 * rt + fr) * g.lda + E.acol(ct) + wave * kw + 8 * fq;
            const f16* Bb[4];
#pragma unroll
            for (int nb = 0; nb < 4; ++nb) Bb[nb] = g.Bt + (size_t)(E.brow(ct, nb) + fr) * g.K + wave * kw + 8 * fq;
            f16x8 a0[CH][4], b0[CH][4], a1[CH][4], b1[CH][4];
#define SG_LOAD(A_, B_, c) do { _Pragma("unroll") for (int s = 0; s < CH; ++s) { _Pragma("unroll") for (int mb = 0; mb < 4; ++mb) A_[s][mb] = *(const f16x8*)(Ab + (size_t)mb * 16 * g.lda + 32 * ((c) * CH + s)); \
                _Pragma("unroll") for (int nb = 0; nb < 4; ++nb) B_[s][nb] = *(const f16x8*)(Bb[nb] + 32 * ((c) * CH + s)); } } while (0)
#define SG_MMA(A_, B_) do { _Pragma("unroll") for (int s = 0; s < CH; ++s) _Pragma("unroll") for (int mb = 0; mb < 4; ++mb) _Pragma("unroll") for (int nb = 0; nb < 4; ++nb) \
                acc[mb][nb] = __builtin_amdgcn_mfma_f32_16x16x32_f16(B_[s][nb], A_[s][mb], acc[mb][nb], 0, 0, 0); } while (0)
            SG_LOAD(a0, b0, 0);
            if constexpr (NCH == 1) { SG_MMA(a0, b0); }
            else {
#pragma unroll 1
                for (int c = 0; c < NCH; c += 2) {
                    SG_LOAD(a1, b1, c + 1);
                    SG_MMA(a0, b0);
                    if (c + 2 < NCH) SG_LOAD(a0, b0, c + 2);
                    SG_MMA(a1, b1);
                }
            }
#undef SG_LOAD
#undef SG_MMA
            stile_finish(lds, acc, E, rt, ct, wave);
        }
    }
}
template <class EPI>
__device__ __forceinline__ void sgemm_staged(LAS unsigned char* lds, const SGemm g, const int nct, const EPI& E, const int vcu, const int G, const int tid) {
    const int lane = tid & 63, wave = __builtin_amdgcn_readfirstlane(tid >> 6), fr = lane & 15, fq = lane >> 4;
    const int nunits = 16 * nct, nch = g.K >> 8;
    int R, C; pg8::stage_rc(tid * 16, R, C);
    const unsigned ldsw = (unsigned)wave * 1024u;
    const int rdoff = (wave >> 1) * 8192 + pg8::lds_byte(fr, 32 * (wave & 1) + 8 * fq);
    for (int su = vcu; su < nunits; su += G) {
        const int rt = su & 15, ct = su >> 4;
        const char* Ap = (const char*)(g.A + (size_t)(MP + 64 * rt + R) * g.lda + E.acol(ct) + C);
        const char* Bp = (const char*)(g.Bt + (size_t)(E.brow(ct, R >> 4) + (R & 15)) * g.K + C);
#define SGS_STAGE(buf, kc) do { _Pragma("unroll") for (int s_ = 0; s_ < 4; ++s_) { \
            __builtin_amdgcn_global_load_lds((const unsigned*)(Ap + (size_t)(kc) * 512 + s_ * 128), (LAS unsigned*)(lds + (buf) * 65536 + s_ * 8192 + ldsw), 16, 0, 0); \
            __builtin_amdgcn_global_load_lds((const unsigned*)(Bp + (size_t)(kc) * 512 + s_ * 128), (LAS unsigned*)(lds + (buf) * 65536 + 32768 + s_ * 8192 + ldsw), 16, 0, 0); } } while (0)
        f32x4 acc[4][4];
#pragma unroll
        for (int a = 0; a < 4; ++a)
#pragma unroll
            for (int b = 0; b < 4; ++b) acc[a][b] = (f32x4){0.f, 0.f, 0.f, 0.f};
        SGS_STAGE(0, 0); if (nch > 1) SGS_STAGE(1, 1);
#pragma unroll 1
        for (int kc = 0; kc < nch; ++kc) {
            const int buf = kc & 1;
            if (kc + 1 < nch) asm volatile("s_waitcnt vmcnt(8)" ::: "memory"); else asm volatile("s_waitcnt vmcnt(0)" ::: "memory");
            __builtin_amdgcn_s_barrier(); asm volatile("" ::: "memory");
            f16x8 af[4], bf[4];
#pragma unroll
            for (int mb = 0; mb < 4; ++mb) af[mb] = *(const LAS f16x8*)(lds + buf * 65536 + rdoff + mb * 2048);
#pragma unroll
            for (int nb = 0; nb < 4; ++nb) bf[nb] = *(const LAS f16x8*)(lds + buf * 65536 + 32768 + rdoff + nb * 2048);
            asm volatile("s_waitcnt lgkmcnt(0)" ::: "memory");
            __builtin_amdgcn_s_barrier(); asm volatile("" ::: "memory");
            if (kc + 2 < nch) SGS_STAGE(buf, kc + 2);
            __builtin_amdgcn_sched_barrier(0);
#pragma unroll
            for (int mb = 0; mb < 4; ++mb)
#pragma unroll
                for (int nb = 0; nb < 4; ++nb) acc[mb][nb] = __builtin_amdgcn_mfma_f32_16x16x32_f16(bf[nb], af[mb], acc[mb][nb], 0, 0, 0);
        }
#undef SGS_STAGE
        stile_finish(lds, acc, E, rt, ct, wave);
    }
}
}

#define STILE(r, c) T[(r) * sg::TST + (c)]
struct SEpiIn {
    static constexpr bool ROWSCALE = true;
    const float* SS; f16* GG; f16* XC; const float* cw; const float* cb; const float* st  ; float* conv_s;
    __device__ __forceinline__ int acol(int) const { return 0; }
    __device__ __forceinline__ int brow(int ct, int nb) const { return 64 * ct + 16 * nb; }
    __device__ __forceinline__ void tile(LAS float* T, int rt, int ct, int tid) const {
        const int r = tid >> 3, c8 = (tid & 7) * 8, row = MP + 64 * rt + r;
        float v[8];
#pragma unroll
        for (int i = 0; i < 8; ++i) v[i] = STILE(r, c8 + i);
        if (ct < 16) {
#pragma unroll
            for (int i = 0; i < 8; ++i) v[i] = gelu_t(v[i]);
            st8(GG + (size_t)row * 1024 + 64 * ct + c8, v);
        } else {
            const int col = 64 * (ct - 16) + c8, t = row & 7, db = (row - MP) >> 3;
            float o[8];
#pragma unroll
            for (int i = 0; i < 8; ++i) {
                float acc_ = cb[col + i] + cw[3072 + col + i] * v[i];
#pragma unroll
                for (int k = 1; k <= 3; ++k) { const float xk = t >= k ? STILE(t >= k ? r - k : r, c8 + i) : st[((size_t)db * 3 + (3 + t - k)) * 1024 + col + i]; acc_ += cw[(3 - k) * 1024 + col + i] * xk; }
                o[i] = acc_;
            }
            st8(XC + (size_t)row * 1024 + col, o);
            if (t >= 5) { float* dst = conv_s + ((size_t)db * 3 + (t - 5)) * 1024 + col; *(f32x4*)dst = (f32x4){v[0], v[1], v[2], v[3]}; *(f32x4*)(dst + 4) = (f32x4){v[4], v[5], v[6], v[7]}; }
        }
    }
};
struct SEpiGate {
    static constexpr bool ROWSCALE = false; const float* SS = nullptr;
    const f16* XC; const f16* GG; f16* Y; const float* hst  ; float* hs  ; const float* br; const float* bi; const float* sp2;
    __device__ __forceinline__ int acol(int ct) const { return (ct >> 3) * 256; }
    __device__ __forceinline__ int brow(int ct, int nb) const { return 256 * (ct >> 2) + 32 * (ct & 3) + 16 * (nb & 1) + 128 * (nb >> 1); }
    __device__ __forceinline__ void tile(LAS float* T, int rt, int ct, int tid) const {
        const int r = tid >> 3, c4 = (tid & 7) * 4, row = MP + 64 * rt + r, ch = 32 * ct + c4;
        const f16x4 xc = *(const f16x4*)(XC + (size_t)row * 1024 + ch);
#pragma unroll
        for (int j = 0; j < 4; ++j) { float a, b; gate_ab(STILE(r, c4 + j), STILE(r, 32 + c4 + j), br[ch + j] * -LOG2E, bi[ch + j] * -LOG2E, sp2[ch + j], (float)xc[j], a, b); STILE(r, c4 + j) = a; STILE(r, 32 + c4 + j) = b; }
        __syncthreads();
        const int t = r & 7, db = (row - MP) >> 3;
        const f32x4 h0 = *(const f32x4*)(hst + (size_t)db * 1024 + ch);
        const f16x4 gg = *(const f16x4*)(GG + (size_t)row * 1024 + ch);
        float y[4], hf[4];
#pragma unroll
        for (int j = 0; j < 4; ++j) { float h = h0[j];
            for (int s = 0; s <= t; ++s) { const float a = STILE(r - t + s, c4 + j), b = STILE(r - t + s, 32 + c4 + j); h = a * h + b; }
            hf[j] = h; y[j] = (float)gg[j] * h; }
        u32x2 x; x.x = pk2h(y[0], y[1]); x.y = pk2h(y[2], y[3]); *(u32x2*)(Y + (size_t)row * 1024 + ch) = x;
        if (t == 7) *(f32x4*)(hs + (size_t)db * 1024 + ch) = (f32x4){hf[0], hf[1], hf[2], hf[3]};
    }
};
struct SEpiRes {
    static constexpr bool ROWSCALE = false;
    const float* xin;
    float* yout;
    f16* X16; float* SS; const float* bias; bool dry;
    __device__ __forceinline__ int acol(int) const { return 0; }
    __device__ __forceinline__ int brow(int ct, int nb) const { return 64 * ct + 16 * nb; }
    __device__ __forceinline__ void tile(LAS float* T, int rt, int ct, int tid) const {
        const int r = tid >> 3, c8 = (tid & 7) * 8, row = MP + 64 * rt + r, col = 64 * ct + c8;
        float x[8];
        if (xin) { const float* xo = xin + (size_t)(row - MP) * 1024 + col; const f32x4 x0 = *(const f32x4*)xo, x1 = *(const f32x4*)(xo + 4);
#pragma unroll
            for (int i = 0; i < 4; ++i) { x[i] = x0[i]; x[4 + i] = x1[i]; } }
        else ld8(X16 + (size_t)row * 1024 + col, x);
        float v[8]; float ss = 0.f;
#pragma unroll
        for (int i = 0; i < 8; ++i) { v[i] = STILE(r, c8 + i) + x[i] + (bias ? bias[col + i] : 0.f); ss += v[i] * v[i]; }
        if (yout) { float* xd = yout + (size_t)(row - MP) * 1024 + col; *(f32x4*)xd = (f32x4){v[0], v[1], v[2], v[3]}; *(f32x4*)(xd + 4) = (f32x4){v[4], v[5], v[6], v[7]}; }
        ss = sum8(ss);
        if (!dry && !yout) { st8(X16 + (size_t)row * 1024 + col, v); if ((tid & 7) == 0) SS[(size_t)row * 16 + ct] = ss; }
    }
};
struct SEpiUp {
    static constexpr bool ROWSCALE = true;
    const float* SS; f16* H; const float* cw; const float* cb; const float* st; float* fs;
    __device__ __forceinline__ int acol(int) const { return 0; }
    __device__ __forceinline__ int brow(int ct, int nb) const { return 256 * (ct >> 2) + 32 * (ct & 3) + 16 * (nb & 1) + 128 * (nb >> 1); }
    __device__ __forceinline__ void tile(LAS float* T, int rt, int ct, int tid) const {
        const int r = tid >> 3, c4 = (tid & 7) * 4, row = MP + 64 * rt + r, t = r & 7, db = (64 * rt + r) >> 3, ch = 128 * (ct >> 2) + 32 * (ct & 3) + c4;
        float h[4], g0[4];
#pragma unroll
        for (int j = 0; j < 4; ++j) {
            g0[j] = STILE(r, c4 + j); const float vv = STILE(r, 32 + c4 + j);
            const float s1 = st[((size_t)db * 2 + 1) * FF + ch + j], s0 = st[((size_t)db * 2) * FF + ch + j];
            const float gm1 = t >= 1 ? STILE(t >= 1 ? r - 1 : r, c4 + j) : s1;
            const float gm2 = t >= 2 ? STILE(t >= 2 ? r - 2 : r, c4 + j) : (t == 1 ? s1 : s0);
            const float gc = cb[ch + j] + cw[ch + j] * gm2 + cw[FF + ch + j] * gm1 + cw[2 * FF + ch + j] * g0[j];
            h[j] = gelu_t(gc) * vv;
        }
        u32x2 a; a.x = pk2h(h[0], h[1]); a.y = pk2h(h[2], h[3]); *(u32x2*)(H + (size_t)row * FF + ch) = a;
        if (t >= 6) *(f32x4*)(fs + ((size_t)db * 2 + (t - 6)) * FF + ch) = (f32x4){g0[0], g0[1], g0[2], g0[3]};
    }
};
struct SEpiKV {
    static constexpr bool ROWSCALE = true;
    const float* SS; const float* bkv; const float* knorm; f16* KS16; f16* VS16; float* out;
    __device__ __forceinline__ int acol(int) const { return 0; }
    __device__ __forceinline__ int brow(int ct, int nb) const { return 256 * (ct >> 2) + 128 * (nb >> 1) + 32 * (ct & 3) + 16 * (nb & 1); }
    __device__ __forceinline__ void tile(LAS float* T, int rt, int ct, int tid) const {
        const int r = tid >> 3, c8 = (tid & 7) * 8, row = MP + 64 * rt + r; const bool isv = ct >= 4; const int hd = ct & 3;
        float v[8]; float ss = 0.f;
#pragma unroll
        for (int i = 0; i < 8; ++i) { v[i] = STILE(r, c8 + i) + bkv[64 * ct + c8 + i]; ss += v[i] * v[i]; }
        ss = sum8(ss);
        if (!isv) { const float ri = __builtin_amdgcn_rsqf(ss * (1.0f / 64.0f) + EPS);
#pragma unroll
            for (int i = 0; i < 8; ++i) v[i] = v[i] * ri * knorm[c8 + i]; }
        const int db = (row - MP) >> 3, t = row & 7;
        st8((isv ? VS16 : KS16) + ((size_t)db * 160 + 128 + t) * 256 + 64 * hd + c8, v);
        float* d32 = out + (isv ? O_VS : O_KS) + ((size_t)db * 128 + 120 + t) * 256 + 64 * hd + c8;
        *(f32x4*)d32 = (f32x4){v[0], v[1], v[2], v[3]}; *(f32x4*)(d32 + 4) = (f32x4){v[4], v[5], v[6], v[7]};
    }
};
struct SEpiQ {
    static constexpr bool ROWSCALE = true;
    const float* SS; const float* bq; const float* qnorm; f16* Q16;
    __device__ __forceinline__ int acol(int) const { return 0; }
    __device__ __forceinline__ int brow(int ct, int nb) const { return 256 * (ct >> 2) + 128 * (nb >> 1) + 32 * (ct & 3) + 16 * (nb & 1); }
    __device__ __forceinline__ void tile(LAS float* T, int rt, int ct, int tid) const {
        const int r = tid >> 3, c8 = (tid & 7) * 8, row = MP + 64 * rt + r;
        float v[8]; float ss = 0.f;
#pragma unroll
        for (int i = 0; i < 8; ++i) { v[i] = STILE(r, c8 + i) + bq[64 * ct + c8 + i]; ss += v[i] * v[i]; }
        ss = sum8(ss);
        const float ri = __builtin_amdgcn_rsqf(ss * (1.0f / 64.0f) + EPS) * QSCALE;
#pragma unroll
        for (int i = 0; i < 8; ++i) v[i] = v[i] * ri * qnorm[c8 + i];
        st8(Q16 + (size_t)row * 1024 + 64 * ct + c8, v);
    }
};
#undef STILE

struct EpiNull {
    static constexpr bool PERM = true; float* sink;
    __device__ __forceinline__ void operator()(const f32x4 (&acc)[2][2][4][2], const Unit& u, int wr, int wc, int fr, int fq) const {
        float s = 0.f;
#pragma unroll
        for (int ai = 0; ai < 2; ++ai)
#pragma unroll
            for (int bj = 0; bj < 2; ++bj)
#pragma unroll
                for (int m = 0; m < 4; ++m)
#pragma unroll
                    for (int n = 0; n < 2; ++n) s += (acc[ai][bj][m][n][0] + acc[ai][bj][m][n][1]) + (acc[ai][bj][m][n][2] + acc[ai][bj][m][n][3]);
        if (s == 123.456f) sink[fr] = s;
    }
};
struct EpiKVQ {
    static constexpr bool PERM = true; EpiKV kv; EpiQ q;
    __device__ __forceinline__ void operator()(const f32x4 (&acc)[2][2][4][2], const Unit& u, int wr, int wc, int fr, int fq) const {
        if (u.pn < 2) kv(acc, u, wr, wc, fr, fq); else { const Unit u2{u.pm, u.pn - 2}; q(acc, u2, wr, wc, fr, fq); }
    }
};
struct SEpiKVQ {
    static constexpr bool ROWSCALE = true; SEpiKV kv; SEpiQ q; const float* SS;
    __device__ __forceinline__ int acol(int) const { return 0; }
    __device__ __forceinline__ int brow(int ct, int nb) const { return 256 * (ct >> 2) + 128 * (nb >> 1) + 32 * (ct & 3) + 16 * (nb & 1); }
    __device__ __forceinline__ void tile(LAS float* T, int rt, int ct, int tid) const { if (ct < 8) kv.tile(T, rt, ct, tid); else q.tile(T, rt, ct - 8, tid); }
};

__device__ __forceinline__ void sup_phase(LAS unsigned char* lds, const f16* X16, const f16* Wt, const float* SS, f16* H, const float* cw, const float* cb, const float* st, float* fs,
                                          const int vcu, const int G, const int tid) {
    if (vcu >= 8 * 24) return;
    const int lane = tid & 63, wave = __builtin_amdgcn_readfirstlane(tid >> 6), fr = lane & 15, fq = lane >> 4;
    constexpr int SA = 0, SB = 49152, SBUF_A = 16384, SBUF_B = 32768;
    unsigned voffA[2], voffB[4];
    { int R, C;
#pragma unroll
      for (int i = 0; i < 2; ++i) { pg8::stage_rc(tid * 16 + i * 8192, R, C); voffA[i] = (unsigned)(R * 1024 + C) * 2u; }
#pragma unroll
      for (int p = 0; p < 4; ++p) { pg8::stage_rc(tid * 16 + (p & 1) * 8192, R, C); const int rho = 128 * (p >> 1) + R;
          voffB[p] = (unsigned)((128 * ((rho >> 4) & 1) + 16 * (rho >> 5) + (rho & 15)) * 1024 + C) * 2u; } }
    const unsigned ldsw = (unsigned)wave * 1024u;
    const int aoff = pg8::lds_byte(fr, fq * 8), boff = (wave >> 2) * 16384 + pg8::lds_byte((wave & 3) * 32 + fr, fq * 8);
#define SUP_STAGE(buf, kc) do { \
        _Pragma("unroll") for (int i_ = 0; i_ < 2; ++i_) __builtin_amdgcn_global_load_lds((const unsigned*)(Ag + voffA[i_] + (size_t)(kc) * 128), (LAS unsigned*)(lds + SA + (buf) * SBUF_A + i_ * 8192 + ldsw), 16, 0, 0); \
        _Pragma("unroll") for (int p_ = 0; p_ < 4; ++p_) __builtin_amdgcn_global_load_lds((const unsigned*)(Bgp + voffB[p_] + (size_t)(kc) * 128), (LAS unsigned*)(lds + SB + (buf) * SBUF_B + p_ * 8192 + ldsw), 16, 0, 0); } while (0)
    for (int su = vcu; su < 8 * 24; su += G) {
        const int rt = su & 7, ct = su >> 3;
        const char* Ag = (const char*)(X16 + (size_t)(MP + 128 * rt) * 1024); const char* Bgp = (const char*)(Wt + (size_t)(256 * ct) * 1024);
        const int c0 = 128 * ct + 16 * wave + 4 * fq, t = fr & 7;
        float rs[8];
#pragma unroll
        for (int mb = 0; mb < 8; ++mb) rs[mb] = row_rstd(SS, MP + 128 * rt + 16 * mb + fr, fq);
        const f32x4 w0 = *(const f32x4*)(cw + c0), w1 = *(const f32x4*)(cw + FF + c0), w2 = *(const f32x4*)(cw + 2 * FF + c0), b0 = *(const f32x4*)(cb + c0);
        asm volatile("s_waitcnt vmcnt(0)" ::: "memory");
        f32x4 acc[2][8];
#pragma unroll
        for (int a = 0; a < 2; ++a)
#pragma unroll
            for (int b = 0; b < 8; ++b) acc[a][b] = (f32x4){0.f, 0.f, 0.f, 0.f};
        SUP_STAGE(0, 0); SUP_STAGE(1, 1);
        int buf = 0;
#pragma unroll 1
        for (int kc = 0; kc < 16; ++kc) {
            if (kc + 1 < 16) asm volatile("s_waitcnt vmcnt(6)" ::: "memory"); else asm volatile("s_waitcnt vmcnt(0)" ::: "memory");
            __builtin_amdgcn_s_barrier(); asm volatile("" ::: "memory");
            if (kc + 2 < 16) { const int b2 = buf == 0 ? 2 : buf - 1; SUP_STAGE(b2, kc + 2); }
            f16x8 bf[2][2];
#pragma unroll
            for (int n = 0; n < 2; ++n)
#pragma unroll
                for (int k = 0; k < 2; ++k) bf[n][k] = *(const LAS f16x8*)(lds + SB + buf * SBUF_B + boff + n * 2048 + k * 1024);
#pragma unroll
            for (int hm = 0; hm < 2; ++hm) {
                f16x8 af[4][2];
#pragma unroll
                for (int mb = 0; mb < 4; ++mb)
#pragma unroll
                    for (int k = 0; k < 2; ++k) af[mb][k] = *(const LAS f16x8*)(lds + SA + buf * SBUF_A + aoff + (4 * hm + mb) * 2048 + k * 1024);
                asm volatile("s_waitcnt lgkmcnt(0)" ::: "memory");
                __builtin_amdgcn_sched_barrier(0);
#pragma unroll
                for (int mb = 0; mb < 4; ++mb)
#pragma unroll
                    for (int n = 0; n < 2; ++n)
#pragma unroll
                        for (int k = 0; k < 2; ++k) acc[n][4 * hm + mb] = __builtin_amdgcn_mfma_f32_16x16x32_f16(bf[n][k], af[mb][k], acc[n][4 * hm + mb], 0, 0, 0);
                __builtin_amdgcn_sched_barrier(0);
            }
            buf = buf == 2 ? 0 : buf + 1;
        }
        __builtin_amdgcn_s_barrier(); asm volatile("" ::: "memory");
        f32x4 s1a[8], s0a[8];
#pragma unroll
        for (int mb = 0; mb < 8; ++mb) { const int db = (128 * rt + 16 * mb + fr) >> 3; const int tt = t < 2 ? 1 : 0;
            s1a[mb] = *(const f32x4*)(st + ((size_t)db * 2 + tt) * FF + c0); s0a[mb] = *(const f32x4*)(st + ((size_t)db * 2) * FF + c0); }
#pragma unroll
        for (int mb = 0; mb < 8; ++mb) {
            const int rl = 128 * rt + 16 * mb + fr, db = rl >> 3; const size_t row = (size_t)MP + rl;
            const f32x4 g = acc[0][mb] * rs[mb], v = acc[1][mb] * rs[mb];
            const f32x4 s1 = s1a[mb], s0 = s0a[mb];
            float h[4];
#pragma unroll
            for (int j = 0; j < 4; ++j) {
                const float p1 = dppz<SHR1>(g[j]), p2 = dppz<SHR2>(g[j]);
                const float gm1 = t >= 1 ? p1 : s1[j], gm2 = t >= 2 ? p2 : (t == 1 ? s1[j] : s0[j]);
                const float gc = b0[j] + w0[j] * gm2 + w1[j] * gm1 + w2[j] * g[j];
                h[j] = gelu_t(gc) * v[j];
            }
            u32x2 o; o.x = pk2h(h[0], h[1]); o.y = pk2h(h[2], h[3]);
            *(u32x2*)(H + row * FF + c0) = o;
            if (t >= 6) *(f32x4*)(fs + ((size_t)db * 2 + (t - 6)) * FF + c0) = g;
        }
    }
#undef SUP_STAGE
}

#define XB_TMO      128
#define XB_XCNT(j)  (256  + 64 * (j))
#define XB_XSUB(j)  (1280 + 64 * (j))
#define XB_XGEN(j)  (2304 + 64 * (j))
#define XB_TOP      3328
#define XB_TOPGEN   3392
#define XCD_BAR_WORDS 3456
#define XB_SPIN_CAP (1u << 18)
__device__ __forceinline__ unsigned xb_ld(unsigned* p)              { return __hip_atomic_load(p, __ATOMIC_RELAXED, __HIP_MEMORY_SCOPE_AGENT); }
__device__ __forceinline__ unsigned xb_add(unsigned* p, unsigned v) { return __hip_atomic_fetch_add(p, v, __ATOMIC_RELAXED, __HIP_MEMORY_SCOPE_AGENT); }
__device__ __forceinline__ unsigned xb_xcc_id() { return (unsigned)__builtin_amdgcn_s_getreg((3 << 11) | 20) & 0xFu; }
#define XB_SPIN(cond, bar) do { unsigned _sp = 0; while (cond) { __builtin_amdgcn_s_sleep(1); \
    if ((++_sp & 255u) == 0u) { if (xb_ld(&(bar)[XB_TMO])) break; if (_sp > XB_SPIN_CAP) { atomicAdd(&(bar)[XB_TMO], 1u); break; } } } } while (0)
struct XcdBarrier { unsigned* bar; unsigned x; volatile LAS unsigned* st; };
__device__ __forceinline__ XcdBarrier xcd_barrier_post(unsigned* bar, volatile LAS unsigned* st) {
    XcdBarrier b; b.bar = bar; b.x = xb_xcc_id(); b.st = st;
    if (threadIdx.x == 0) (void)xb_add(&bar[XB_XCNT(b.x)], 1u);
    return b;
}
__device__ __forceinline__ void xcd_barrier_complete(unsigned* bar, unsigned x, unsigned& nloc, unsigned& nx) {
    const unsigned G = gridDim.x * gridDim.y * gridDim.z;
    unsigned sum, cnt, mine, sp = 0u;
    for (;;) {
        sum = 0u; cnt = 0u; mine = 0u;
#pragma unroll
        for (unsigned j = 0; j < 16; ++j) { const unsigned c = xb_ld(&bar[XB_XCNT(j)]); sum += c; cnt += (c > 0u) ? 1u : 0u; mine = (j == x) ? c : mine; }
        if (sum == G) break;
        __builtin_amdgcn_s_sleep(1);
        if ((++sp & 255u) == 0u) { if (xb_ld(&bar[XB_TMO])) break; if (sp > XB_SPIN_CAP) { atomicAdd(&bar[XB_TMO], 1u); break; } }
    }
    nloc = mine > 0u ? mine : 1u; nx = cnt > 0u ? cnt : 1u;
}
__device__ __forceinline__ void xcd_barrier(const XcdBarrier& b) {
    asm volatile("s_waitcnt vmcnt(0)" ::: "memory");
    __syncthreads();
    if (threadIdx.x == 0) {
        unsigned* bar = b.bar;
        __builtin_amdgcn_s_waitcnt(0);
        unsigned nloc = b.st[0], nx = b.st[1];
        if (nloc == 0u) { xcd_barrier_complete(bar, b.x, nloc, nx); b.st[0] = nloc; b.st[1] = nx; }
        const unsigned old = xb_add(&bar[XB_XSUB(b.x)], 1u);
        const unsigned gen = old / nloc;
        if (old + 1u == (gen + 1u) * nloc) {
            __builtin_amdgcn_fence(__ATOMIC_RELEASE, "agent");
            asm volatile("s_waitcnt vmcnt(0)" ::: "memory");
            const unsigned og = xb_add(&bar[XB_TOP], 1u);
            const unsigned tg = og / nx;
            if (og + 1u == (tg + 1u) * nx) xb_add(&bar[XB_TOPGEN], 1u);
            else XB_SPIN(xb_ld(&bar[XB_TOPGEN]) == tg, bar);
            __builtin_amdgcn_fence(__ATOMIC_ACQUIRE, "agent");
            asm volatile("s_waitcnt vmcnt(0)" ::: "memory");
        } else {
            XB_SPIN(xb_ld(&bar[XB_TOPGEN]) == gen, bar);
            __builtin_amdgcn_fence(__ATOMIC_ACQUIRE, "agent");
            asm volatile("s_waitcnt vmcnt(0)" ::: "memory");
        }
    }
    __syncthreads();
}

struct Args { const float* in[34]; float* out; unsigned char* ws; int ph_lo, ph_hi; unsigned char tab[64]; };
typedef const __attribute__((address_space(4))) Args* ArgsP;
#define IN(k) ((const float*)(const GAS float*)(Ap->in[k]))

__device__ __forceinline__ float wave_sum(float v) {
    v = sum8(v); v += dppf<0x140>(v);
    return sum16_32(v);
}
__device__ __forceinline__ void tr_item(const float* W, int ldw, int c0, const float* gain, f16* Wt, int K, int n0, int k0, LAS float* scr, int lane) {
    f32x4 ld[8];
#pragma unroll
    for (int i = 0; i < 8; ++i) ld[i] = *(const f32x4*)(W + (size_t)(k0 + 8 * i + (lane >> 3)) * ldw + c0 + 4 * (lane & 7));
#pragma unroll
    for (int i = 0; i < 8; ++i) { const int kk = 8 * i + (lane >> 3); f32x4 w = ld[i]; if (gain) w = w * gain[k0 + kk];
        LAS float* d = scr + kk * 33 + 4 * (lane & 7); d[0] = w[0]; d[1] = w[1]; d[2] = w[2]; d[3] = w[3]; }
    asm volatile("s_waitcnt lgkmcnt(0)" ::: "memory");
    const int c = lane & 7;
#pragma unroll
    for (int j = 0; j < 4; ++j) { const int n = (lane >> 3) + 8 * j; const LAS float* s = scr + (8 * c) * 33 + n;
        u32x4 o; o.x = pk2h(s[0 * 33], s[1 * 33]); o.y = pk2h(s[2 * 33], s[3 * 33]); o.z = pk2h(s[4 * 33], s[5 * 33]); o.w = pk2h(s[6 * 33], s[7 * 33]);
        *(u32x4*)(Wt + (size_t)(n0 + n) * K + k0 + 8 * c) = o; }
    asm volatile("s_waitcnt lgkmcnt(0)" ::: "memory");
}
__device__ const unsigned char REL_BUCKET[128] = {0,1,2,3,4,5,6,7,8,9,10,11,12,13,14,15,16,16,16,17,17,18,18,18,19,19,19,20,20,20,20,21,21,21,21,22,22,22,22,22,23,23,23,23,23,23,24,24,24,24,24,24,25,25,25,25,25,25,25,26,26,26,26,26,26,26,26,27,27,27,27,27,27,27,27,27,27,28,28,28,28,28,28,28,28,28,28,29,29,29,29,29,29,29,29,29,29,29,29,30,30,30,30,30,30,30,30,30,30,30,30,30,30,31,31,31,31,31,31,31,31,31,31,31,31,31,31,31};

constexpr int KVC_ITEMS = 2 * NDB * 128 * 32, KVC_SPLIT = KVC_ITEMS / 8 * 5;
__device__ __forceinline__ void kvcache_items(ArgsP Ap, unsigned char* ws, float* out, int lo, int hi, int gt, int NT) {
    for (int id0 = lo + gt; id0 < hi; id0 += 4 * NT) {
        f32x4 a[4], b[4];
#pragma unroll
        for (int k = 0; k < 4; ++k) { const int id = id0 + k * NT; if (id < hi) { const int isv = id >= NDB * 128 * 32; const int r = isv ? id - NDB * 128 * 32 : id;
            const float* src = IN(isv ? 6 : 5) + (size_t)r * 8; a[k] = *(const f32x4*)src; b[k] = *(const f32x4*)(src + 4); } }
#pragma unroll
        for (int k = 0; k < 4; ++k) { const int id = id0 + k * NT; if (id < hi) { const int isv = id >= NDB * 128 * 32; const int r = isv ? id - NDB * 128 * 32 : id;
            const int c8 = r & 31, key = (r >> 5) & 127, db = r >> 12;
            u32x4 h; h.x = pk2h(a[k].x, a[k].y); h.y = pk2h(a[k].z, a[k].w); h.z = pk2h(b[k].x, b[k].y); h.w = pk2h(b[k].z, b[k].w);
            *(u32x4*)((f16*)(ws + (isv ? WS_VS16 : WS_KS16)) + ((size_t)db * 160 + key) * 256 + c8 * 8) = h;
            if (key >= 8) { float* o = out + (isv ? O_VS : O_KS) + ((size_t)db * 128 + key - 8) * 256 + c8 * 8; *(f32x4*)o = a[k]; *(f32x4*)(o + 4) = b[k]; } } }
    }
}
__device__ __forceinline__ void kvcache_zero(unsigned char* ws, int gt, int NT) {
    for (int id = gt; id < 2 * NDB * 24 * 32; id += NT) {
        const int isv = id >= NDB * 24 * 32; const int r = isv ? id - NDB * 24 * 32 : id; const int c8 = r & 31, key = 136 + (r >> 5) % 24, db = (r >> 5) / 24;
        unsigned z0 = 0u; asm volatile("" : "+v"(z0));
        *(u32x4*)((f16*)(ws + (isv ? WS_VS16 : WS_KS16)) + ((size_t)db * 160 + key) * 256 + c8 * 8) = (u32x4){z0, z0, z0, z0};
    }
}

__device__ __forceinline__ void phase_prep(ArgsP Ap, unsigned char* ws, float* out, LAS unsigned char* lds, int vcu, int G, int tid, int lane, int wave) {
    LAS float* scr = (LAS float*)(lds + wave * 16384);
    const int gw = vcu * 8 + wave, NGW = G * 8;
    constexpr int I_IN = 16 * 64, I_G = 4 * 64, I_OUT = 16 * 32, I_UP = 16 * 192, I_DN = 48 * 32, I_Q = 16 * 32, I_O = 16 * 32, I_KV = 16 * 16;
    constexpr int NITEMS = 2 * I_IN + 2 * I_G + 2 * I_OUT + 4 * I_UP + 4 * I_DN + 2 * I_Q + 2 * I_O + I_KV;
    for (int it = gw; it < NITEMS; it += NGW) {
        int r = it;
        if (r < 2 * I_IN) { const int l = r / I_IN; r %= I_IN; const int kb = r / 64, nb = r % 64;
            tr_item(IN(8) + (size_t)l * 1024 * 2048, 2048, 32 * nb, IN(7) + l * 1024, (f16*)(ws + WS_WIN + l * 4 * MiB), 1024, 32 * nb, 64 * kb, scr, lane); continue; } r -= 2 * I_IN;
        if (r < 2 * I_G) { const int l = r / I_G; r %= I_G; const int kb = r / 64, nb = r % 64;
            const int pn = nb >> 3, bj = (nb >> 2) & 1, blk = pn >> 1, dcol = 128 * (pn & 1) + 32 * (nb & 3);
            const float* W = (bj ? IN(13) : IN(11)) + ((size_t)l * 4 + blk) * 65536;
            tr_item(W, 256, dcol, nullptr, (f16*)(ws + WS_WG + l * 1 * MiB), 256, 32 * nb, 64 * kb, scr, lane); continue; } r -= 2 * I_G;
        if (r < 2 * I_OUT) { const int l = r / I_OUT; r %= I_OUT; const int kb = r / 32, nb = r % 32;
            tr_item(IN(16) + (size_t)l * 1024 * 1024, 1024, 32 * nb, nullptr, (f16*)(ws + WS_WOUT + l * 2 * MiB), 1024, 32 * nb, 64 * kb, scr, lane); continue; } r -= 2 * I_OUT;
        if (r < 4 * I_UP) { const int l = r / I_UP; r %= I_UP; const int kb = r / 192, nb = r % 192;
            const int pn = nb >> 3, bj = (nb >> 2) & 1, c0 = (bj ? FF : 0) + 128 * pn + 32 * (nb & 3);
            tr_item(IN(30) + (size_t)l * 1024 * 6144, 6144, c0, IN(29) + l * 1024, (f16*)(ws + WS_WUP + l * 12 * MiB), 1024, 32 * nb, 64 * kb, scr, lane); continue; } r -= 4 * I_UP;
        if (r < 4 * I_DN) { const int l = r / I_DN; r %= I_DN; const int kb = r / 32, nb = r % 32;
            tr_item(IN(33) + (size_t)l * 3072 * 1024, 1024, 32 * nb, nullptr, (f16*)(ws + WS_WDN + l * 6 * MiB), 3072, 32 * nb, 64 * kb, scr, lane); continue; } r -= 4 * I_DN;
        if (r < 2 * I_Q) { const int l = r / I_Q; r %= I_Q; const int kb = r / 32, nb = r % 32;
            const int c0 = 32 * (8 * (nb >> 3) + 2 * (nb & 3) + ((nb >> 2) & 1));
            tr_item(IN(22) + (size_t)l * 1024 * 1024, 1024, c0, IN(21) + l * 1024, (f16*)(ws + WS_WQ + l * 2 * MiB), 1024, 32 * nb, 64 * kb, scr, lane); continue; } r -= 2 * I_Q;
        if (r < 2 * I_O) { const int l = r / I_O; r %= I_O; const int kb = r / 32, nb = r % 32;
            tr_item(IN(26) + (size_t)l * 1024 * 1024, 1024, 32 * nb, nullptr, (f16*)(ws + WS_WO + l * 2 * MiB), 1024, 32 * nb, 64 * kb, scr, lane); continue; } r -= 2 * I_O;
        { const int kb = r / 16, nb = r % 16; const int c0 = 32 * (8 * (nb >> 3) + 2 * (nb & 3) + ((nb >> 2) & 1));
            tr_item(IN(18), 512, c0, IN(17), (f16*)(ws + WS_WKV), 1024, 32 * nb, 64 * kb, scr, lane); }
    }
    f16* X16 = (f16*)(ws + WS_X16); float* SS = (float*)(ws + WS_SS);
    for (int m = gw; m < M; m += NGW) {
        const float* xrow = m < MP ? IN(0) + (size_t)m * 1024 : IN(1) + (size_t)(m - MP) * 1024;
        const f32x4* xr = (const f32x4*)xrow + lane; float s = 0.f;
        u32x2* o8 = (u32x2*)(X16 + (size_t)m * 1024) + lane;
#pragma unroll
        for (int j = 0; j < 4; ++j) { const f32x4 v = xr[64 * j]; s += (v.x * v.x + v.y * v.y) + (v.z * v.z + v.w * v.w); u32x2 h; h.x = pk2h(v.x, v.y); h.y = pk2h(v.z, v.w); o8[64 * j] = h; }
        s = wave_sum(s);
        if (lane < 16) SS[(size_t)m * 16 + lane] = lane == 0 ? s : 0.f;
    }
    const int gt = vcu * 512 + tid, NT = G * 512;
    kvcache_items(Ap, ws, out, KVC_SPLIT, KVC_ITEMS, gt, NT); kvcache_zero(ws, gt, NT);
    float* CST = (float*)(ws + WS_CONST);
    for (int id = gt; id < 2048; id += NT) { const float lam = IN(15)[id]; const float e = __builtin_amdgcn_exp2f(-lam * LOG2E);
        const float ser = e * (1.0f + e * (-0.5f + e * (0.33333334f + e * (-0.25f + e * 0.2f))));
        const float sp = e < 0.05f ? ser : __builtin_amdgcn_logf(1.0f + e) * 0.6931471806f;
        CST[C_SP2 + id] = 8.0f * sp * LOG2E; }
    for (int id = gt; id < 2048; id += NT) { const int h = id >> 7, dist = id & 127; CST[C_BIAS2 + id] = IN(28)[REL_BUCKET[dist] * 16 + h] * LOG2E; }
    for (int id = gt; id < 32; id += NT) CST[C_SINK2 + id] = IN(25)[id] * LOG2E;
}


__device__ __forceinline__ void convfix_block(const f16* XF, const f16* XL, f16* XC, const float* cw, const float* cb, int pm, int col0, int first, int nthr) {
    for (int id = first; id < 4 * 3 * 32; id += nthr) {
        const int c0 = col0 + (id & 31) * 8, cr = id >> 5, r = cr % 3, cidx = 4 * pm + cr / 3;
        const bool seq0 = (cidx & 63) == 0;
        float x[4][8];
#pragma unroll
        for (int k = 0; k < 4; ++k) {
            const int p = r - k;
            if (p >= 0) ld8(XF + ((size_t)cidx * 3 + p) * 1024 + c0, x[k]);
            else if (!seq0) ld8(XL + ((size_t)(cidx - 1) * 3 + (3 + p)) * 1024 + c0, x[k]);
            else {
#pragma unroll
                for (int i = 0; i < 8; ++i) x[k][i] = 0.f; }
        }
        float o[8];
#pragma unroll
        for (int i = 0; i < 8; ++i) o[i] = cb[c0 + i] + cw[3072 + c0 + i] * x[0][i] + cw[2048 + c0 + i] * x[1][i] + cw[1024 + c0 + i] * x[2][i] + cw[c0 + i] * x[3][i];
        st8(XC + ((size_t)cidx * 64 + r) * 1024 + c0, o);
    }
}

__device__ __forceinline__ void phase_scan2(const f16* HL, const f16* AC, const f16* GG, f16* Y, const float* P, const float* Hl, const float* hst  , float* hp  , float* hs  , int gt, int NT) {
    for (int id = gt; id < 4 * 64 * 512 + NDB * 128; id += NT) {
        float c[8]; size_t row0; int nstep; float* fin = nullptr; int cg;
        if (id < 4 * 64 * 512) {
            cg = id & 127; const int rq = (id >> 7) & 3, bc = id >> 9, ch = bc & 63, b = bc >> 6;
#pragma unroll
            for (int i = 0; i < 8; ++i) c[i] = 0.f;
            const float* Pb = P + (size_t)(b * 64) * 1024 + cg * 8; const float* Hb = Hl + (size_t)(b * 64) * 1024 + cg * 8;
            int j = 0;
            for (; j + 4 <= ch; j += 4) {
                f32x4 p[4][2], q[4][2];
#pragma unroll
                for (int k = 0; k < 4; ++k) { p[k][0] = *(const f32x4*)(Pb + (size_t)(j + k) * 1024); p[k][1] = *(const f32x4*)(Pb + (size_t)(j + k) * 1024 + 4);
                                              q[k][0] = *(const f32x4*)(Hb + (size_t)(j + k) * 1024); q[k][1] = *(const f32x4*)(Hb + (size_t)(j + k) * 1024 + 4); }
#pragma unroll
                for (int k = 0; k < 4; ++k)
#pragma unroll
                    for (int i = 0; i < 8; ++i) c[i] = p[k][i >> 2][i & 3] * c[i] + q[k][i >> 2][i & 3];
            }
            for (; j < ch; ++j) { const f32x4 p0 = *(const f32x4*)(Pb + (size_t)j * 1024), p1 = *(const f32x4*)(Pb + (size_t)j * 1024 + 4), q0 = *(const f32x4*)(Hb + (size_t)j * 1024), q1 = *(const f32x4*)(Hb + (size_t)j * 1024 + 4);
#pragma unroll
                for (int i = 0; i < 4; ++i) { c[i] = p0[i] * c[i] + q0[i]; c[4 + i] = p1[i] * c[4 + i] + q1[i]; } }
            row0 = (size_t)bc * 64 + rq * 16; nstep = 16; if (ch == 63 && rq == 3) fin = hp + b * 1024 + cg * 8;
        } else {
            const int r = id - 4 * 64 * 512; cg = r & 127; const int db = r >> 7;
            const f32x4 q0 = *(const f32x4*)(hst + (size_t)db * 1024 + cg * 8), q1 = *(const f32x4*)(hst + (size_t)db * 1024 + cg * 8 + 4);
#pragma unroll
            for (int i = 0; i < 4; ++i) { c[i] = q0[i]; c[4 + i] = q1[i]; }
            row0 = (size_t)MP + db * 8; nstep = 8; fin = hs + (size_t)db * 1024 + cg * 8;
        }
        const f16* hl = HL + row0 * 1024 + cg * 8; const f16* ac = AC + row0 * 1024 + cg * 8; const f16* gg = GG + row0 * 1024 + cg * 8; f16* y = Y + row0 * 1024 + cg * 8;
        float h[8];
#pragma unroll
        for (int i = 0; i < 8; ++i) h[i] = 0.f;
#pragma unroll 4
        for (int s = 0; s < nstep; ++s) {
            const f16x8 l = *(const f16x8*)(hl + (size_t)s * 1024), a = *(const f16x8*)(ac + (size_t)s * 1024), g = *(const f16x8*)(gg + (size_t)s * 1024);
            float o[8];
#pragma unroll
            for (int i = 0; i < 8; ++i) { h[i] = (float)l[i] + (float)a[i] * c[i]; o[i] = (float)g[i] * h[i]; }
            st8(y + (size_t)s * 1024, o);
        }
        if (fin) { *(f32x4*)fin = (f32x4){h[0], h[1], h[2], h[3]}; *(f32x4*)(fin + 4) = (f32x4){h[4], h[5], h[6], h[7]}; }
    }
}

__device__ __forceinline__ void fix_panel(const f16* GF, const f16* VF, const f16* GL, f16* H, const float* cw, const float* cb, int pm, int first, int nthr) {
    for (int id = first; id < 4 * 2 * 384; id += nthr) {
        const int cg = id % 384, cr = id / 384, r = cr & 1, cidx = 4 * pm + (cr >> 1), c0 = cg * 8;
        float g0[8], v[8], gm1[8], gm2[8];
        ld8(GF + ((size_t)cidx * 2 + r) * FF + c0, g0); ld8(VF + ((size_t)cidx * 2 + r) * FF + c0, v);
        const bool first = (cidx & 63) == 0;
#pragma unroll
        for (int i = 0; i < 8; ++i) { gm1[i] = 0.f; gm2[i] = 0.f; }
        if (r == 1) { ld8(GF + ((size_t)cidx * 2) * FF + c0, gm1); if (!first) ld8(GL + ((size_t)(cidx - 1) * 2 + 1) * FF + c0, gm2); }
        else if (!first) { ld8(GL + ((size_t)(cidx - 1) * 2 + 1) * FF + c0, gm1); ld8(GL + ((size_t)(cidx - 1) * 2) * FF + c0, gm2); }
        float h[8];
#pragma unroll
        for (int i = 0; i < 8; ++i) { const float gc = cb[c0 + i] + cw[c0 + i] * gm2[i] + cw[FF + c0 + i] * gm1[i] + cw[2 * FF + c0 + i] * g0[i]; h[i] = gelu_t(gc) * v[i]; }
        st8(H + ((size_t)cidx * 64 + r) * FF + c0, h);
    }
}

__device__ __forceinline__ int crow(int r, int hi) { return (r & 3) + 8 * (r >> 2) + 4 * hi; }
constexpr int ATT_K = 0, ATT_V = 32768, ATT_BIAS = 81920, ATT_STG = 106496;
constexpr int ATT_SK = 20480, ATT_SV = 40960;
__device__ __forceinline__ void attn_group(LAS unsigned char* lds, const f16* Q, f16* O, int qrow, int head, int qoff, int sjmin, int tile0, float sink2, int lane, int wave, int omode, int orow0, int ohead0, int koff, int voff) {
    const int q31 = lane & 31, hi = lane >> 5;
    f16x8 qf[4];
#pragma unroll
    for (int ds = 0; ds < 4; ++ds) qf[ds] = *(const f16x8*)(Q + (size_t)qrow * 1024 + head * 64 + ds * 16 + hi * 8);
    f32x16 s[5];
#pragma unroll
    for (int kt = 0; kt < 5; ++kt) {
        const int key = (tile0 + kt) * 32 + q31;
        f32x16 a = {};
#pragma unroll
        for (int ds = 0; ds < 4; ++ds) {
            const f16x8 kf = *(const LAS f16x8*)(lds + koff + key * 128 + (((ds * 2 + hi) ^ (key & 7)) << 4));
            a = __builtin_amdgcn_mfma_f32_32x32x16_f16(kf, qf[ds], a, 0, 0, 0);
        }
        s[kt] = a;
    }
    float mx = sink2;
    if (sjmin == 0) {
        const LAS float* tb = (const LAS float*)(lds + ATT_BIAS) + head * 384 + 128 + (qoff - 32 * tile0 - 4 * hi);
#pragma unroll
        for (int kt = 0; kt < 5; ++kt)
#pragma unroll
            for (int r = 0; r < 16; ++r) { const float sc = s[kt][r] + tb[-(32 * kt + (r & 3) + 8 * (r >> 2))]; s[kt][r] = sc; mx = fmaxf(mx, sc); }
    } else {
        const LAS float* tb = (const LAS float*)(lds + ATT_BIAS) + head * 384 + 128;
#pragma unroll
        for (int kt = 0; kt < 5; ++kt)
#pragma unroll
            for (int r = 0; r < 16; ++r) {
                const int sj = (tile0 + kt) * 32 + crow(r, hi); const int dist = qoff - sj;
                const float sc = (sj >= sjmin) ? s[kt][r] + tb[dist] : -1e30f;
                s[kt][r] = sc; mx = fmaxf(mx, sc);
            }
    }
    mx = fmaxf(mx, other32f(mx));
    float l = 0.f;
#pragma unroll
    for (int kt = 0; kt < 5; ++kt)
#pragma unroll
        for (int r = 0; r < 16; ++r) { const float p = __builtin_amdgcn_exp2f(s[kt][r] - mx); s[kt][r] = p; l += p; }
    l += other32f(l);
    const float rden = __builtin_amdgcn_rcpf(l + __builtin_amdgcn_exp2f(sink2 - mx));
    f32x16 o[2]; o[0] = (f32x16){}; o[1] = (f32x16){};
#pragma unroll
    for (int kt = 0; kt < 5; ++kt)
#pragma unroll
        for (int s2 = 0; s2 < 2; ++s2) {
            u32x4 pw; pw.x = pk2h(s[kt][8 * s2 + 0], s[kt][8 * s2 + 1]); pw.y = pk2h(s[kt][8 * s2 + 2], s[kt][8 * s2 + 3]); pw.z = pk2h(s[kt][8 * s2 + 4], s[kt][8 * s2 + 5]); pw.w = pk2h(s[kt][8 * s2 + 6], s[kt][8 * s2 + 7]);
            const f16x8 pb = __builtin_bit_cast(f16x8, pw);
            const int ka = (tile0 + kt) * 32 + 16 * s2 + 4 * hi + ((lane & 15) >> 2), kb = ka + 8;
#pragma unroll
            for (int db = 0; db < 2; ++db) {
                const int col = 32 * db + 16 * ((lane >> 4) & 1) + 4 * (lane & 3);
                const s16x4 lo = __builtin_amdgcn_ds_read_tr16_b64_v4i16((LAS s16x4*)(lds + voff + ka * 128 + ((((col >> 3) ^ (ka & 7)) << 4) | ((col & 7) * 2))));
                const s16x4 hh = __builtin_amdgcn_ds_read_tr16_b64_v4i16((LAS s16x4*)(lds + voff + kb * 128 + ((((col >> 3) ^ (kb & 7)) << 4) | ((col & 7) * 2))));
                typedef short s16x8 __attribute__((ext_vector_type(8)));
                const s16x8 vv = {lo[0], lo[1], lo[2], lo[3], hh[0], hh[1], hh[2], hh[3]};
                o[db] = __builtin_amdgcn_mfma_f32_32x32x16_f16(__builtin_bit_cast(f16x8, vv), pb, o[db], 0, 0, 0);
            }
        }
    LAS unsigned char* stg = lds + ATT_STG + wave * 4608;
#pragma unroll
    for (int db = 0; db < 2; ++db)
#pragma unroll
        for (int c = 0; c < 4; ++c) {
            u32x2 h; h.x = pk2h(o[db][4 * c] * rden, o[db][4 * c + 1] * rden); h.y = pk2h(o[db][4 * c + 2] * rden, o[db][4 * c + 3] * rden);
            *(LAS u32x2*)(stg + q31 * 144 + (32 * db + 8 * c + 4 * hi) * 2) = h;
        }
#pragma unroll
    for (int i = 0; i < 4; ++i) {
        const int r = 8 * i + (lane >> 3), ch = lane & 7;
        const u32x4 v = *(const LAS u32x4*)(stg + r * 144 + ch * 16);
        const int grow = omode ? orow0 + (r & 7) : orow0 + r, ghead = omode ? ohead0 + (r >> 3) : ohead0;
        *(u32x4*)(O + (size_t)grow * 1024 + ghead * 64 + ch * 8) = v;
    }
}
__device__ __forceinline__ void phase_attn(LAS unsigned char* lds, const f16* Q, f16* O, const f16* K16, const f16* V16, const f16* KS16, const f16* VS16, const float* bias2, const float* sink2,
                                           int vcu, int G, int tid, int lane, int wave) {
    LAS float* bt = (LAS float*)(lds + ATT_BIAS);
    {   float bv[4];
#pragma unroll
        for (int k = 0; k < 4; ++k) bv[k] = bias2[tid + 512 * k];
#pragma unroll
        for (int k = 0; k < 8; ++k) { const int i = tid + 512 * k, h = i >> 8, r = i & 255; bt[h * 384 + (r < 128 ? r : r + 128)] = -1e30f; }
#pragma unroll
        for (int k = 0; k < 4; ++k) { const int i = tid + 512 * k; bt[(i >> 7) * 384 + 128 + (i & 127)] = bv[k]; }
    }
    for (int unit = vcu; unit < 768; unit += G) {
        __syncthreads();
        const bool samp = unit >= 512;
        int b = 0, kvh = 0, j = 0, db = 0;
        if (!samp) {
            b = unit >> 7; kvh = (unit >> 5) & 3; j = unit & 31;
#pragma unroll
            for (int i = 0; i < 4; ++i) {
                const int c = tid + 512 * i, key = c >> 3, ch = c & 7;
                u32x4 kv = {0u, 0u, 0u, 0u}, vv = {0u, 0u, 0u, 0u};
                if (j > 0 || key >= 128) { const size_t row = (size_t)(b * 4096 + (j - 1) * 128 + key); kv = *(const u32x4*)(K16 + row * 256 + kvh * 64 + ch * 8); vv = *(const u32x4*)(V16 + row * 256 + kvh * 64 + ch * 8); }
                const int off = key * 128 + ((ch ^ (key & 7)) << 4);
                *(LAS u32x4*)(lds + ATT_K + off) = kv; *(LAS u32x4*)(lds + ATT_V + off) = vv;
            }
        } else {
            const int p = unit - 512; db = p >> 1; kvh = 2 * (p & 1);
#pragma unroll
            for (int i = 0; i < 5; ++i) {
                const int c = tid + 512 * i, key = c >> 4, c16 = c & 15, ub = c16 >> 3, ch = c16 & 7;
                const size_t g = ((size_t)db * 160 + key) * 256 + kvh * 64 + c16 * 8;
                const u32x4 kv = *(const u32x4*)(KS16 + g), vv = *(const u32x4*)(VS16 + g);
                const int off = ub * ATT_SK + key * 128 + ((ch ^ (key & 7)) << 4);
                *(LAS u32x4*)(lds + off) = kv; *(LAS u32x4*)(lds + ATT_SV + off) = vv;
            }
        }
        __syncthreads();
        if (!samp) {
            const int g = wave >> 1, half = wave & 1, head = kvh * 4 + g;
            const float sk = sink2[head];
#pragma unroll 1
            for (int grp = 0; grp < 2; ++grp) {
                const int qi = 64 * half + 32 * grp + (lane & 31);
                attn_group(lds, Q, O, b * 4096 + j * 128 + qi, head, qi + 128, j == 0 ? 128 : 0, 2 * half + grp, sk, lane, wave, 0, b * 4096 + j * 128 + 64 * half + 32 * grp, head, ATT_K, ATT_V);
            }
        } else if (wave < 2) {
            const int q = lane & 31, g = q >> 3, t = q & 7, head = (kvh + wave) * 4 + g;
            attn_group(lds, Q, O, MP + db * 8 + t, head, t + 128, 0, 0, sink2[head], lane, wave, 1, MP + db * 8, (kvh + wave) * 4, wave * ATT_SK, ATT_SV + wave * ATT_SK);
        }
    }
    __syncthreads();
}

enum PhaseKind { PK_PREP, PK_IN, PK_GATE, PK_SCAN2, PK_OUT, PK_UP, PK_DOWN, PK_KV, PK_Q, PK_ATTN, PK_WO };
constexpr int NPHASE = 21;
__host__ __device__ __forceinline__ int base_kind(int b) {
    if (b == 0) return PK_PREP;
    if (b <= 10) { const int p = (b - 1) % 5; return p == 0 ? PK_IN : p == 1 ? PK_GATE : p == 2 ? PK_OUT : p == 3 ? PK_UP : PK_DOWN; }
    if (b == 11) return PK_KV;
    const int p = b <= 15 ? b - 11 : b - 16; return p == 0 ? PK_Q : p == 1 ? PK_ATTN : p == 2 ? PK_WO : p == 3 ? PK_UP : PK_DOWN; }
__device__ __forceinline__ void phase_decode(int ph, int& kind, int& layer) {
    kind = base_kind(ph);
    layer = ph == 0 ? 0 : ph <= 10 ? (ph - 1) / 5 : ph == 11 ? 1 : ph <= 15 ? 2 : 3;
}
__host__ __device__ __forceinline__ int nphase_total() { int n = 0; for (int b = 0; b < NPHASE; ++b) n += (base_kind(b) == PROBE_KIND) ? PROBE_REP : 1; return n; }
__device__ __forceinline__ void phase_decode_x(int ph, int& kind, int& layer, bool& dry, bool& probe_extra) {
#if PROBE_KIND >= 0
    const int code = ((const __attribute__((address_space(4))) unsigned char*)__builtin_amdgcn_kernarg_segment_ptr())[__builtin_offsetof(Args, tab) + ph];
    const int b = code & 63;
    probe_extra = (code >> 6) != 0;
#if PROBE_KIND == 4 || PROBE_KIND == 6 || PROBE_KIND == 10
    dry = probe_extra;
#else
    dry = false;
#endif
    phase_decode(b, kind, layer);
#else
    dry = false; probe_extra = false; phase_decode(ph, kind, layer);
#endif
}
__global__ void __launch_bounds__(512, 2) yoco_fwd(Args A) {
    extern __shared__ __attribute__((aligned(16))) unsigned char lds_raw[];
    LAS unsigned char* lds = (LAS unsigned char*)lds_raw;
    const int tid0 = threadIdx.x;
    const int wave0 = __builtin_amdgcn_readfirstlane(tid0 >> 6);
    const int G = gridDim.x; const int bx = blockIdx.x; const int vcu = (G % 8 == 0) ? (bx % 8) * (G / 8) + bx / 8 : bx;
    volatile LAS unsigned* MISC = (volatile LAS unsigned*)(lds + MISC_OFF);
    for (int u = tid0; u < (LDS_BYTES - LDSCTL_OFF) / 4; u += 512) ((LAS unsigned*)(lds + LDSCTL_OFF))[u] = 0u;
    __syncthreads();
    XcdBarrier bar; bar.bar = (unsigned*)(A.ws + WS_CTL) + CW_BAR; bar.x = 0; bar.st = nullptr;
    const bool multi = (A.ph_hi - A.ph_lo) > 1;
    if (multi) bar = xcd_barrier_post((unsigned*)(A.ws + WS_CTL) + CW_BAR, MISC + 8);

    for (int ph = A.ph_lo; ph < A.ph_hi; ++ph) {
#define FRESH_TID(name) int name; { int z_ = 0; asm volatile("" : "+v"(z_)); name = wave0 * 64 + (int)__builtin_amdgcn_mbcnt_hi(~0u, __builtin_amdgcn_mbcnt_lo(~0u, (unsigned)z_)); }
#define FRESH_ARGS ArgsP Ap = (ArgsP)__builtin_amdgcn_kernarg_segment_ptr(); asm volatile("" : "+s"(Ap)); \
        unsigned char* ws = (unsigned char*)(GAS unsigned char*)Ap->ws; float* out = (float*)(GAS float*)Ap->out; (void)out; \
        float* CST = (float*)(ws + WS_CONST); float* SS = (float*)(ws + WS_SS); f16* X16 = (f16*)(ws + WS_X16); (void)CST; (void)SS; (void)X16;
        const int NT = G * 512; const int wave = wave0;
        const bool small_first = (bx >> 3) & 1;
        int kind, L; bool dry, probe_extra; phase_decode_x(ph, kind, L, dry, probe_extra); (void)probe_extra;
        pg8::StaticOrder S;
        switch (kind) {
        case PK_PREP: { FRESH_ARGS; FRESH_TID(tid); phase_prep(Ap, ws, out, lds, vcu, G, tid, tid & 63, wave); } break;
        case PK_IN: { FRESH_ARGS; FRESH_TID(tid);
            pg8::Gemm g{X16, (const f16*)(ws + WS_WIN + L * 4 * MiB), MP, 2048, 1024, 1024, 0}; S.init(MP, 2048, G, bx);
            EpiIn E{SS, (f16*)(ws + WS_GG), (f16*)(ws + WS_XC), (f16*)(ws + WS_XF), (f16*)(ws + WS_XL), IN(9) + L * 4 * 1024, IN(10) + L * 1024, out + O_CP + (size_t)L * 4 * 3 * 1024};
            sg::SGemm sgm{X16, 1024, g.Bt, 1024}; SEpiIn SE{SS, E.GG, E.XC, E.cw, E.cb, IN(3) + (size_t)L * NDB * 3 * 1024, out + O_CS + (size_t)L * NDB * 3 * 1024};
#pragma unroll 1
            for (int pass = 0; pass < 2; ++pass) {
                if ((pass == 0) != small_first) { FRESH_TID(tidb); pg8::gemm_phase<EpiIn>(lds, g, S, E, tidb); }
                else if (!PROBE_SKIP_SMALL) { FRESH_TID(tid2); sg::sgemm_staged<SEpiIn>(lds, sgm, 32, SE, vcu, G, tid2); }
            } } break;
        case PK_GATE: { FRESH_ARGS;
            pg8::Gemm g{(const f16*)(ws + WS_XC), (const f16*)(ws + WS_WG + L * MiB), MP, 2048, 256, 1024, 1}; S.init(MP, 2048, G, bx, true);
            EpiGate E{(const f16*)(ws + WS_XC), (const f16*)(ws + WS_GG), (f16*)(ws + WS_Y16), (float*)(ws + WS_PH + L * MiB), (unsigned*)(ws + WS_CTL) + CW_GFLAG + L * 512, out + O_HP + (size_t)L * 4 * 1024,
                      IN(12) + L * 1024, IN(14) + L * 1024, CST + C_SP2 + L * 1024, lds};
            {
                FRESH_TID(tp);
                pg8::Unit uu; for (int i = 0; S.next(i, uu); ++i) convfix_block((const f16*)(ws + WS_XF), (const f16*)(ws + WS_XL), (f16*)(ws + WS_XC), IN(9) + L * 4 * 1024, IN(10) + L * 1024, uu.pm, (uu.pn >> 1) * 256, tp, 512);
                asm volatile("s_waitcnt vmcnt(0)" ::: "memory"); __syncthreads();
            }
            FRESH_TID(tid);
            pg8::gemm_phase<EpiGate>(lds, g, S, E, tid);
            sg::SGemm sgm{g.A, 1024, g.Bt, 256}; SEpiGate SE{nullptr, E.XC, E.GG, E.Y, IN(2) + (size_t)L * NDB * 1024, out + O_HS + (size_t)L * NDB * 1024, E.br, E.bi, E.sp2};
            if (!PROBE_SKIP_SMALL) { FRESH_TID(tid2); sg::sgemm_staged<SEpiGate>(lds, sgm, 32, SE, vcu, G, tid2); } } break;
        case PK_OUT: case PK_WO: case PK_DOWN: { FRESH_ARGS;
            pg8::Gemm g; const float* bias = nullptr; const float* xp = nullptr; const float* xs = nullptr; float* yp = nullptr; float* ys = nullptr;
            if (kind == PK_OUT) { g = pg8::Gemm{(const f16*)(ws + WS_Y16), (const f16*)(ws + WS_WOUT + L * 2 * MiB), MP, 1024, 1024, 1024, 0}; }
            else if (kind == PK_WO) { g = pg8::Gemm{(const f16*)(ws + WS_O16), (const f16*)(ws + WS_WO + (L - 2) * 2 * MiB), MP, 1024, 1024, 1024, 0}; bias = IN(27) + (L - 2) * 1024; }
            else { g = pg8::Gemm{(const f16*)(ws + WS_H16), (const f16*)(ws + WS_WDN + L * 6 * MiB), MP, 1024, 3072, 3072, 0}; if (L == 3) { yp = out; ys = out + (size_t)MP * 1024; } }
            S.init(MP, 1024, G, bx);
            if (kind == PK_DOWN) {
                FRESH_TID(tp);
                pg8::Unit uu; for (int i = 0; S.next(i, uu); ++i) fix_panel((const f16*)(ws + WS_GF), (const f16*)(ws + WS_VF), (const f16*)(ws + WS_GL), (f16*)(ws + WS_H16), IN(31) + (size_t)L * 3 * FF, IN(32) + (size_t)L * FF, uu.pm, tp, 512);
                asm volatile("s_waitcnt vmcnt(0)" ::: "memory"); __syncthreads();
            }
            EpiRes E{xp, yp, X16, SS, bias, dry};
            sg::SGemm sgm{g.A, g.lda, g.Bt, g.K}; SEpiRes SE{xs, ys, X16, SS, bias, dry};
#pragma unroll 1
            for (int pass = 0; pass < 2; ++pass) {
                if ((pass == 0) != small_first) { FRESH_TID(tidb); pg8::gemm_phase<EpiRes>(lds, g, S, E, tidb); }
                else if (!PROBE_SKIP_SMALL) { FRESH_TID(tid2); sg::sgemm_staged<SEpiRes>(lds, sgm, 16, SE, vcu, G, tid2); }
            } } break;
        case PK_UP: { FRESH_ARGS; FRESH_TID(tid);
            pg8::Gemm g{X16, (const f16*)(ws + WS_WUP + L * 12 * MiB), MP, 6144, 1024, 1024, 0}; S.init(MP, 6144, G, bx);
            EpiUp E{SS, (f16*)(ws + WS_H16), (f16*)(ws + WS_GF), (f16*)(ws + WS_VF), (f16*)(ws + WS_GL), IN(31) + (size_t)L * 3 * FF, IN(32) + (size_t)L * FF,
                    IN(4) + (size_t)L * NDB * 2 * FF, out + O_FP + (size_t)L * 4 * 2 * FF, out + O_FS + (size_t)L * NDB * 2 * FF};
#if PROBE_KIND == 5 && defined(PROBE_NULLEPI)
            if (probe_extra) { EpiNull EN{(float*)(ws + WS_GF)}; pg8::gemm_phase<EpiNull>(lds, g, S, EN, tid); break; }
#endif
#pragma unroll 1
            for (int pass = 0; pass < 2; ++pass) {
                if ((pass == 0) != small_first) { FRESH_TID(tidb); pg8::gemm_phase<EpiUp>(lds, g, S, E, tidb); }
                else if (!PROBE_SKIP_SMALL) { FRESH_TID(tid2); sup_phase(lds, X16, g.Bt, SS, E.H, E.cw, E.cb, E.st, E.fs, vcu, G, tid2); }
            } } break;
        case PK_KV: { FRESH_ARGS; FRESH_TID(tid);
            pg8::Gemm g{X16, (const f16*)(ws + WS_WKV), MP, 1536, 1024, 1024, 0}; S.init(MP, 1536, G, bx);
            EpiKVQ E{EpiKV{SS, IN(19), IN(20), (f16*)(ws + WS_K16), (f16*)(ws + WS_V16), (f16*)(ws + WS_KS16), (f16*)(ws + WS_VS16), out}, EpiQ{SS, IN(23), IN(24), (f16*)(ws + WS_Q16)}};
            pg8::gemm_phase<EpiKVQ>(lds, g, S, E, tid);
            sg::SGemm sgm{X16, 1024, g.Bt, 1024}; SEpiKVQ SE{SEpiKV{SS, E.kv.bkv, E.kv.knorm, E.kv.KS16, E.kv.VS16, out}, SEpiQ{SS, E.q.bq, E.q.qnorm, E.q.Q16}, SS};
            const int hidx = bx - G / 2, hcnt = G - G / 2;
            if (!PROBE_SKIP_SMALL) { FRESH_TID(tid2); sg::sgemm_staged<SEpiKVQ>(lds, sgm, 24, SE, hidx >= 0 ? hidx : (1 << 20), hcnt, tid2); }
            if (hidx >= 0) { FRESH_TID(tid3); kvcache_items(Ap, ws, out, 0, KVC_SPLIT, hidx * 512 + tid3, hcnt * 512); } } break;
        case PK_Q: { FRESH_ARGS; FRESH_TID(tid);
            pg8::Gemm g{X16, (const f16*)(ws + WS_WQ + (L - 2) * 2 * MiB), MP, 1024, 1024, 1024, 0}; S.init(MP, 1024, G, bx);
            EpiQ E{SS, IN(23) + (L - 2) * 1024, IN(24) + (L - 2) * 64, (f16*)(ws + WS_Q16)};
            sg::SGemm sgm{X16, 1024, g.Bt, 1024}; SEpiQ SE{SS, E.bq, E.qnorm, E.Q16};
#pragma unroll 1
            for (int pass = 0; pass < 2; ++pass) {
                if ((pass == 0) != small_first) { FRESH_TID(tidb); pg8::gemm_phase<EpiQ>(lds, g, S, E, tidb); }
                else if (!PROBE_SKIP_SMALL) { FRESH_TID(tid2); sg::sgemm_staged<SEpiQ>(lds, sgm, 16, SE, vcu, G, tid2); }
            } } break;
        case PK_ATTN: { FRESH_ARGS; FRESH_TID(tid);
            phase_attn(lds, (const f16*)(ws + WS_Q16), (f16*)(ws + WS_O16), (const f16*)(ws + WS_K16), (const f16*)(ws + WS_V16), (const f16*)(ws + WS_KS16), (const f16*)(ws + WS_VS16),
                       CST + C_BIAS2, CST + C_SINK2 + (L - 2) * 16, vcu, G, tid, tid & 63, wave); } break;
        }
        if (ph + 1 < A.ph_hi) xcd_barrier(bar);
    }
}

extern "C" void kernel_launch(void* const* d_in, const int* in_sizes, int n_in, void* d_out, int out_size, void* d_ws, size_t ws_size, hipStream_t stream) {
    static int grid = 0;
    if (grid == 0) {
        if (n_in != 34 || out_size != (int)O_END || ws_size < WS_END) { fprintf(stderr, "kernel_launch: unexpected shapes: n_in %d out %d ws %zu (need %zu)\n", n_in, out_size, ws_size, (size_t)WS_END); grid = -1; return; }
        int dev = 0, cus = 0;
        if (hipGetDevice(&dev) != hipSuccess || hipDeviceGetAttribute(&cus, hipDeviceAttributeMultiprocessorCount, dev) != hipSuccess) { grid = -1; return; }
        if (hipFuncSetAttribute((const void*)yoco_fwd, hipFuncAttributeMaxDynamicSharedMemorySize, LDS_BYTES) != hipSuccess) { fprintf(stderr, "kernel_launch: hipFuncSetAttribute failed\n"); grid = -1; return; }
        int per_cu = 0;
        if (hipOccupancyMaxActiveBlocksPerMultiprocessor(&per_cu, (const void*)yoco_fwd, 512, LDS_BYTES) != hipSuccess || per_cu < 1) fprintf(stderr, "kernel_launch: occupancy query says %d blocks per CU\n", per_cu);
        (void)hipGetLastError();
        grid = cus;
    }
    if (grid < 0) return;
    (void)hipMemsetAsync((char*)d_ws + WS_CTL, 0, CTL_ZERO_BYTES, stream);
    Args a{};
    for (int i = 0; i < 34; ++i) a.in[i] = (const float*)d_in[i];
    a.out = (float*)d_out; a.ws = (unsigned char*)d_ws;
#if MK_PER_PHASE
    for (int ph = 0; ph < NPHASE; ++ph) { a.ph_lo = ph; a.ph_hi = ph + 1; hipLaunchKernelGGL(yoco_fwd, dim3(grid), dim3(512), LDS_BYTES, stream, a); }
#else
    a.ph_lo = 0; a.ph_hi = nphase_total();
#if PROBE_KIND >= 0
    { int n = 0; for (int b = 0; b < NPHASE; ++b) { const int r = (base_kind(b) == PROBE_KIND) ? PROBE_REP : 1; for (int k = 0; k < r; ++k) a.tab[n++] = (unsigned char)(b | (k > 0 ? 64 : 0)); } }
#endif
    hipLaunchKernelGGL(yoco_fwd, dim3(grid), dim3(512), LDS_BYTES, stream, a);
#endif
}
```

Measured before the change: 2.188 ms.

## Apply many epilogue and scheduling tweaks across GEMM, LRU, FFN and attention phases

Bundles several unrelated changes. Epilogue stores switch to write-through global stores with sc1, and the FFN up-projection epilogue reads conv weights and per-row rstd that are preloaded into LDS. The RG-LRU epilogue hoists the gate load and gate multiply ahead of the cross-block scan wait, the residual epilogue issues all X16 loads up front, and a new 96-wide small-GEMM path is used when G==256. In attention, Q fragments are prefetched before the K/V staging and the score and PV MFMA chains are split into independent accumulators. The KV phase now runs the small GEMM before the big one. Each piece targets latency hiding or fewer global loads, at the cost of more register pressure, extra LDS use and some added complexity.

```diff
diff --git a/kernel.hip b/kernel.hip
--- a/kernel.hip
+++ b/kernel.hip
@@ -78,6 +78,8 @@
 __device__ __forceinline__ void ld8(const f16* p, float (&o)[8]) { const f16x8 v = *(const f16x8*)p;
 #pragma unroll
     for (int i = 0; i < 8; ++i) o[i] = (float)v[i]; }
+__device__ __forceinline__ void st16_wt(void* p, u32x4 v) { asm volatile("global_store_dwordx4 %0, %1, off sc1\n\ts_nop 3" :: "v"((GAS unsigned*)p), "v"(v) : "memory"); }
+__device__ __forceinline__ void st8w(f16* p, const float (&v)[8]) { u32x4 w; w.x = pk2h(v[0], v[1]); w.y = pk2h(v[2], v[3]); w.z = pk2h(v[4], v[5]); w.w = pk2h(v[6], v[7]); st16_wt(p, w); }
 __device__ __forceinline__ void st8(f16* p, const float (&v)[8]) { u32x4 w; w.x = pk2h(v[0], v[1]); w.y = pk2h(v[2], v[3]); w.z = pk2h(v[4], v[5]); w.w = pk2h(v[6], v[7]); *(u32x4*)p = w; }
 __device__ __forceinline__ float gelu_t(float x) {
     const float e = __builtin_amdgcn_exp2f(x * (-2.302208198f - 0.10294324f * x * x));
@@ -112,13 +114,14 @@
 __host__ __device__ __forceinline__ void stage_rc(int b, int& R, int& C) { const int st = b / 1024, sb = b % 1024, swz = sb ^ (((sb >> 9) & 1) << 5); R = (st >> 1) * 16 + swz / 64; C = (st & 1) * 32 + (swz % 64) / 2; }
 __host__ __device__ __forceinline__ int perm32(int rho) { const int n = rho >> 4, i = rho & 15; return 8 * (i >> 2) + 4 * n + (i & 3); }
 
-struct Unit { int pm, pn; };
+struct Unit { int pm, pn, idx; };
 struct Gemm { const f16* A; const f16* Bt; int M, N, K, lda, amode; };
 
 struct StaticOrder {
     int nM, nN, nwg, G, c; bool lin;
-    __device__ void init(int M_, int N_, int G_, int c_, bool lin_ = false) { nM = M_ / BM; nN = N_ / BM; nwg = nM * nN; G = G_; c = c_; lin = lin_; }
-    __device__ bool next(int i, Unit& u) const {
+    __device__ __forceinline__ void init(int M_, int N_, int G_, int c_, bool lin_ = false) { nM = M_ / BM; nN = N_ / BM; nwg = nM * nN; G = G_; c = c_; lin = lin_; }
+    __device__ __forceinline__ bool next(int i, Unit& u) const {
+        u.idx = i;
         const long L = (long)i * G + c; if (L >= nwg) return false;
         if (lin) { u.pm = (int)(L % nM); u.pn = (int)(L / nM); return true; }
         int wgid = (int)L; { const int q = nwg / NXCD, r = nwg % NXCD, xcd = wgid % NXCD, off = wgid / NXCD; wgid = (xcd < r ? xcd * (q + 1) : r * (q + 1) + (xcd - r) * q) + off; }
@@ -277,7 +280,7 @@
 #define SB_ __builtin_amdgcn_sched_barrier(0)
 __device__ __forceinline__ void gelu4_h2(const f16x2 (&x)[4], f16x2 (&r)[4]) {
     const f16x2 c1 = {(f16)-2.302208198f, (f16)-2.302208198f}, c2 = {(f16)-0.10294324f, (f16)-0.10294324f}, one = {(f16)1.0f, (f16)1.0f};
-    f16x2 t[4];
+    f16x2 t[4]; unsigned e[4];
     SB_;
 #pragma unroll
     for (int k = 0; k < 4; ++k) t[k] = x[k] * x[k];
@@ -288,7 +291,6 @@
 #pragma unroll
     for (int k = 0; k < 4; ++k) t[k] = x[k] * t[k];
     SB_;
-    unsigned e[4];
 #pragma unroll
     for (int k = 0; k < 4; ++k) asm("v_exp_f16_e32 %0, %1" : "=&v"(e[k]) : "v"(t[k]));
     SB_;
@@ -305,10 +307,7 @@
     for (int k = 0; k < 4; ++k) asm("v_rcp_f16_sdwa %0, %1 dst_sel:WORD_1 dst_unused:UNUSED_PRESERVE src0_sel:WORD_1" : "+v"(e[k]) : "v"(t[k]));
     SB_;
 #pragma unroll
-    for (int k = 0; k < 4; ++k) t[k] = __builtin_bit_cast(f16x2, e[k]);
-    SB_;
-#pragma unroll
-    for (int k = 0; k < 4; ++k) r[k] = x[k] * t[k];
+    for (int k = 0; k < 4; ++k) r[k] = x[k] * __builtin_bit_cast(f16x2, e[k]);
     SB_;
 }
 struct EpiIn {
@@ -331,10 +330,13 @@
                     const f16x2 rs2 = h2(rsa[ai][m], rsa[ai][m]);
 #pragma unroll
                     for (int bj = 0; bj < 2; ++bj) {
-                        u32x4 w;
-#pragma unroll
-                        for (int j = 0; j < 4; ++j) { const f16x2 x = h2(acc[ai][bj][m][j >> 1][2 * (j & 1)], acc[ai][bj][m][j >> 1][2 * (j & 1) + 1]) * rs2; w[j] = __builtin_bit_cast(unsigned, gelu_h2(x)); }
-                        *(u32x4*)(GG + (size_t)row * 1024 + col0 + bj * 128) = w;
+                        u32x4 w; f16x2 xg[4], yg[4];
+#pragma unroll
+                        for (int j = 0; j < 4; ++j) xg[j] = h2(acc[ai][bj][m][j >> 1][2 * (j & 1)], acc[ai][bj][m][j >> 1][2 * (j & 1) + 1]) * rs2;
+                        gelu4_h2(xg, yg);
+#pragma unroll
+                        for (int j = 0; j < 4; ++j) w[j] = __builtin_bit_cast(unsigned, yg[j]);
+                        st16_wt(GG + (size_t)row * 1024 + col0 + bj * 128, w);
                     }
                 }
         } else {
@@ -367,7 +369,7 @@
                     }
 #pragma unroll
                     for (int m = 0; m < 4; ++m) {
-                        *(u32x4*)(XC + (size_t)(rowb + m) * 1024 + col) = xc[m];
+                        st16_wt(XC + (size_t)(rowb + m) * 1024 + col, xc[m]);
 #define XR_ (u32x4){__builtin_bit_cast(unsigned, x[m][0]), __builtin_bit_cast(unsigned, x[m][1]), __builtin_bit_cast(unsigned, x[m][2]), __builtin_bit_cast(unsigned, x[m][3])}
                         if (m < 3 && fr == 0) *(u32x4*)(XF + ((size_t)cidx * 3 + m) * 1024 + col) = XR_;
                         if (m >= 1 && fr == 15) {
@@ -400,11 +402,14 @@
         LAS float* TOT = (LAS float*)(lds + GL_TOT);
         u32x2 hlp[2][2][4], acp[2][2][4];
         u32x2 xhi[2][4];
+        f32x4 cq[2][3];
+#pragma unroll
+        for (int n = 0; n < 2; ++n) { cq[n][0] = *(const f32x4*)(br + ch0 + 4 * n); cq[n][1] = *(const f32x4*)(bi + ch0 + 4 * n); cq[n][2] = *(const f32x4*)(sp2 + ch0 + 4 * n); }
 #pragma unroll
         for (int n = 0; n < 2; ++n) {
             float cbr[4], cbi[4], csp[4];
 #pragma unroll
-            for (int j = 0; j < 4; ++j) { cbr[j] = br[ch0 + 4 * n + j] * -LOG2E; cbi[j] = bi[ch0 + 4 * n + j] * -LOG2E; csp[j] = sp2[ch0 + 4 * n + j]; }
+            for (int j = 0; j < 4; ++j) { cbr[j] = cq[n][0][j] * -LOG2E; cbi[j] = cq[n][1][j] * -LOG2E; csp[j] = cq[n][2][j]; }
 #pragma unroll
             for (int ai = 0; ai < 2; ++ai) {
                 float a[4][4], b[4][4];
@@ -444,15 +449,20 @@
         }
         asm volatile("" ::: "memory");
         int frg = fr; asm volatile("" : "+v"(frg));
+        const int wid = wr * 4 + wc, lane = fq * 16 + fr, tid = wid * 64 + lane, sp = u.pm & 15;
         u32x4 ggv[2][4];
-#pragma unroll
-        for (int ai = 0; ai < 2; ++ai)
-#pragma unroll
-            for (int m = 0; m < 4; ++m) ggv[ai][m] = *(const u32x4*)(GG + (size_t)(u.pm * 256 + ai * 128 + wr * 64 + 4 * frg + m) * 1024 + 128 * u.pn + 32 * wc + 8 * (frg - fr + fq));
+#define GG_LOAD_ _Pragma("unroll") for (int ai = 0; ai < 2; ++ai) _Pragma("unroll") for (int m = 0; m < 4; ++m) \
+            ggv[ai][m] = *(const u32x4*)(GG + (size_t)(u.pm * 256 + ai * 128 + wr * 64 + 4 * frg + m) * 1024 + 128 * u.pn + 32 * wc + 8 * (frg - fr + fq));
+        if (wid != 0) { GG_LOAD_ }
         asm volatile("s_waitcnt lgkmcnt(0)" ::: "memory"); __builtin_amdgcn_s_barrier(); asm volatile("" ::: "memory");
-        const int wid = wr * 4 + wc, lane = fq * 16 + fr, tid = wid * 64 + lane, sp = u.pm & 15;
         float* aggb = AGG + (size_t)(u.pn * 64) * 256;
         unsigned* flg = FLG + u.pn * 64;
+#define PQ_PRE_ _Pragma("unroll") for (int ai = 0; ai < 2; ++ai) _Pragma("unroll") for (int m = 0; m < 4; ++m) { const u32x4 gw = ggv[ai][m]; _Pragma("unroll") for (int n = 0; n < 2; ++n) { \
+            const unsigned h0_ = hlp[n][ai][m][0], h1_ = hlp[n][ai][m][1], a0_ = acp[n][ai][m][0], a1_ = acp[n][ai][m][1], g0_ = gw[2 * n], g1_ = gw[2 * n + 1]; \
+            const f16x2 gg0 = __builtin_bit_cast(f16x2, g0_), gg1 = __builtin_bit_cast(f16x2, g1_); \
+            hlp[n][ai][m] = (u32x2){__builtin_bit_cast(unsigned, __builtin_bit_cast(f16x2, h0_) * gg0), __builtin_bit_cast(unsigned, __builtin_bit_cast(f16x2, h1_) * gg1)}; \
+            acp[n][ai][m] = (u32x2){__builtin_bit_cast(unsigned, __builtin_bit_cast(f16x2, a0_) * gg0), __builtin_bit_cast(unsigned, __builtin_bit_cast(f16x2, a1_) * gg1)}; } }
+        if (wid != 0) { PQ_PRE_ }
         if (wid == 0) {
 #pragma unroll
             for (int hh = 0; hh < 2; ++hh) {
@@ -463,9 +473,11 @@
             }
             asm volatile("s_waitcnt vmcnt(0)" ::: "memory");
             if (lane == 0) __hip_atomic_store(flg + u.pm, 1u, __ATOMIC_RELAXED, __HIP_MEMORY_SCOPE_AGENT);
+            GG_LOAD_
             if (lane < sp) { unsigned* f = flg + u.pm - 1 - lane; unsigned spn = 0; while (flag_ld(f) == 0u) { __builtin_amdgcn_s_sleep(1); if (++spn > (1u << 20)) break; } }
             __builtin_amdgcn_fence(__ATOMIC_ACQUIRE, "agent");
             asm volatile("s_waitcnt vmcnt(0)" ::: "memory");
+            PQ_PRE_
         }
         asm volatile("" ::: "memory"); __builtin_amdgcn_s_barrier(); asm volatile("" ::: "memory");
         {   LAS float* AGL = (LAS float*)(lds + GL_AGL);
@@ -491,22 +503,22 @@
 #pragma unroll
             for (int m = 0; m < 4; ++m) {
                 const int row = u.pm * 256 + ai * 128 + wr * 64 + 4 * fry + m;
-                const u32x4 gw = ggv[ai][m];
                 u32x4 o;
 #pragma unroll
                 for (int n = 0; n < 2; ++n)
 #pragma unroll
                     for (int k = 0; k < 2; ++k) {
-                        const unsigned h_ = hlp[n][ai][m][k], a_ = acp[n][ai][m][k], g_ = gw[2 * n + k];
-                        const f16x2 hl = __builtin_bit_cast(f16x2, h_), ac = __builtin_bit_cast(f16x2, a_), gg = __builtin_bit_cast(f16x2, g_);
-                        o[2 * n + k] = __builtin_bit_cast(unsigned, (hl + ac * cpk[2 * n + k]) * gg);
+                        const unsigned h_ = hlp[n][ai][m][k], a_ = acp[n][ai][m][k];
+                        o[2 * n + k] = __builtin_bit_cast(unsigned, __builtin_bit_cast(f16x2, h_) + __builtin_bit_cast(f16x2, a_) * cpk[2 * n + k]);
                     }
-                *(u32x4*)(Y + (size_t)row * 1024 + 128 * u.pn + 32 * wc + 8 * (fry - fr + fq)) = o;
+                st16_wt(Y + (size_t)row * 1024 + 128 * u.pn + 32 * wc + 8 * (fry - fr + fq), o);
             }
         }
     }
 };
 
+#undef PQ_PRE_
+#undef GG_LOAD_
 struct EpiRes {
     static constexpr bool PERM = true;
     const float* xin;
@@ -515,7 +527,7 @@
     __device__ __forceinline__ void fin(const f32x4 (&acc)[2][2][4][2], const f32x4 (&bv)[2][2], const f32x4& x0, const f32x4& x1, int ai, int bj, int m, int row, int col, float& ss) const {
         const f32x4 v0 = x0 + acc[ai][bj][m][0] + bv[bj][0], v1 = x1 + acc[ai][bj][m][1] + bv[bj][1];
         u32x4 h; h.x = pk2h(v0[0], v0[1]); h.y = pk2h(v0[2], v0[3]); h.z = pk2h(v1[0], v1[1]); h.w = pk2h(v1[2], v1[3]);
-        if (!dry && !yout) *(u32x4*)(X16 + (size_t)row * 1024 + col) = h;
+        if (!dry && !yout) st16_wt(X16 + (size_t)row * 1024 + col, h);
         if (yout) { float* y = yout + (size_t)row * 1024 + col; *(f32x4*)y = v0; *(f32x4*)(y + 4) = v1; }
         ss += ((v0[0] * v0[0] + v0[1] * v0[1]) + (v0[2] * v0[2] + v0[3] * v0[3])) + ((v1[0] * v1[0] + v1[1] * v1[1]) + (v1[2] * v1[2] + v1[3] * v1[3]));
     }
@@ -526,57 +538,75 @@
         for (int bj = 0; bj < 2; ++bj)
 #pragma unroll
             for (int n = 0; n < 2; ++n) bv[bj][n] = bias ? *(const f32x4*)(bias + col0 + bj * 128 + n * 4) : (f32x4){0.f, 0.f, 0.f, 0.f};
+        f16x8 xa[2][4][2];
+#pragma unroll
+        for (int ai = 0; ai < 2; ++ai)
+#pragma unroll
+            for (int m = 0; m < 4; ++m)
+#pragma unroll
+                for (int bj = 0; bj < 2; ++bj) xa[ai][m][bj] = *(const f16x8*)(X16 + (size_t)(u.pm * 256 + ai * 128 + wr * 64 + 4 * fr + m) * 1024 + col0 + bj * 128);
+        asm volatile("" ::: "memory");
 #pragma unroll
         for (int ai = 0; ai < 2; ++ai) {
             const int rowb = u.pm * 256 + ai * 128 + wr * 64 + 4 * fr;
-            if (xin) {
-                f32x4 xa[4][2][2];
-#pragma unroll
-                for (int m = 0; m < 4; ++m)
-#pragma unroll
-                    for (int bj = 0; bj < 2; ++bj) { const float* p = xin + (size_t)(rowb + m) * 1024 + col0 + bj * 128; xa[m][bj][0] = *(const f32x4*)p; xa[m][bj][1] = *(const f32x4*)(p + 4); }
-                asm volatile("" ::: "memory");
-#pragma unroll
-                for (int m = 0; m < 4; ++m) { float ss = 0.f;
-#pragma unroll
-                    for (int bj = 0; bj < 2; ++bj) fin(acc, bv, xa[m][bj][0], xa[m][bj][1], ai, bj, m, rowb + m, col0 + bj * 128, ss);
-                    ss = sum16_32(ss);
-                    if (fq == 0 && !dry && !yout) SS[(size_t)(rowb + m) * 16 + u.pn * 4 + wc] = ss; }
-            } else {
-                f16x8 xa[4][2];
-#pragma unroll
-                for (int m = 0; m < 4; ++m)
-#pragma unroll
-                    for (int bj = 0; bj < 2; ++bj) xa[m][bj] = *(const f16x8*)(X16 + (size_t)(rowb + m) * 1024 + col0 + bj * 128);
-                asm volatile("" ::: "memory");
-#pragma unroll
-                for (int m = 0; m < 4; ++m) { float ss = 0.f;
-#pragma unroll
-                    for (int bj = 0; bj < 2; ++bj) { const f16x8 q = xa[m][bj]; const f32x4 x0 = {(float)q[0], (float)q[1], (float)q[2], (float)q[3]}, x1 = {(float)q[4], (float)q[5], (float)q[6], (float)q[7]};
-                        fin(acc, bv, x0, x1, ai, bj, m, rowb + m, col0 + bj * 128, ss); }
-                    ss = sum16_32(ss);
-                    if (fq == 0 && !dry && !yout) SS[(size_t)(rowb + m) * 16 + u.pn * 4 + wc] = ss; }
-            }
-            asm volatile("" ::: "memory");
+#pragma unroll
+            for (int m = 0; m < 4; ++m) { float ss = 0.f;
+#pragma unroll
+                for (int bj = 0; bj < 2; ++bj) { const f16x8 q = xa[ai][m][bj]; const f32x4 x0 = {(float)q[0], (float)q[1], (float)q[2], (float)q[3]}, x1 = {(float)q[4], (float)q[5], (float)q[6], (float)q[7]};
+                    fin(acc, bv, x0, x1, ai, bj, m, rowb + m, col0 + bj * 128, ss); }
+                ss = sum16_32(ss);
+                if (fq == 0 && !dry && !yout) SS[(size_t)(rowb + m) * 16 + u.pn * 4 + wc] = ss; }
         }
     }
 };
 
+__device__ __forceinline__ float rstd_row(const float* SS, int row);
+constexpr int UPC_CONST = 131072, UPC_RSTD = UPC_CONST + 8192, UPC_MAXT = 8;
+__device__ __forceinline__ bool up_preload(LAS unsigned char* lds, const pg8::StaticOrder& S, const float* SS, const float* cw, const float* cb, int tid) {
+    pg8::Unit uu;
+    float cv[UPC_MAXT]; f32x4 sv[4][4]; bool okc[UPC_MAXT], okr[4];
+    const int arr = tid >> 7, c = tid & 127;
+#pragma unroll
+    for (int i = 0; i < UPC_MAXT; ++i) { okc[i] = S.next(i, uu); if (okc[i]) { const int ch = 128 * uu.pn + c; cv[i] = arr == 0 ? cb[ch] : cw[(arr - 1) * FF + ch]; } }
+#pragma unroll
+    for (int k = 0; k < 4; ++k) { const int e = tid + 512 * k, i = e >> 8; okr[k] = S.next(i, uu);
+        if (okr[k]) { const f32x4* p = (const f32x4*)(SS + (size_t)(uu.pm * 256 + (e & 255)) * 16); sv[k][0] = p[0]; sv[k][1] = p[1]; sv[k][2] = p[2]; sv[k][3] = p[3]; } }
+#pragma unroll
+    for (int i = 0; i < UPC_MAXT; ++i) if (okc[i]) ((LAS f16*)(lds + UPC_CONST + i * 1024))[arr * 128 + c] = (f16)cv[i];
+#pragma unroll
+    for (int k = 0; k < 4; ++k) if (okr[k]) { const int e = tid + 512 * k; const f32x4 a = sv[k][0], b = sv[k][1], cc = sv[k][2], d = sv[k][3];
+        const float t = ((a.x + a.y) + (a.z + a.w)) + ((b.x + b.y) + (b.z + b.w)) + ((cc.x + cc.y) + (cc.z + cc.w)) + ((d.x + d.y) + (d.z + d.w));
+        ((LAS float*)(lds + UPC_RSTD + (e >> 8) * 1024))[e & 255] = __builtin_amdgcn_rsqf(t * (1.0f / 1024.0f) + EPS); }
+    const bool fits = !S.next(UPC_MAXT, uu);
+    __syncthreads();
+    return fits;
+}
 struct EpiUp {
     static constexpr bool PERM = true;
-    const float* SS; f16* H; f16* GF; f16* VF; f16* GL; const float* cw; const float* cb; const float* st; float* fp; float* fs;
+    const float* SS; f16* H; f16* GF; f16* VF; f16* GL; const float* cw; const float* cb; const float* st; float* fp; float* fs; LAS unsigned char* lds; bool pre;
     __device__ __forceinline__ void operator()(const f32x4 (&acc)[2][2][4][2], const Unit& u, int wr, int wc, int fr, int fq) const {
         const int ch0 = 128 * u.pn + 32 * wc + 8 * fq;
         f16x2 w0[4], w1[4], w2[4], b0[4];
-#pragma unroll
-        for (int j = 0; j < 4; ++j) { w0[j] = h2(cw[ch0 + 2 * j], cw[ch0 + 2 * j + 1]); w1[j] = h2(cw[FF + ch0 + 2 * j], cw[FF + ch0 + 2 * j + 1]);
-                                      w2[j] = h2(cw[2 * FF + ch0 + 2 * j], cw[2 * FF + ch0 + 2 * j + 1]); b0[j] = h2(cb[ch0 + 2 * j], cb[ch0 + 2 * j + 1]); }
+        if (pre) {
+            const LAS unsigned char* cl = lds + UPC_CONST + u.idx * 1024 + (32 * wc + 8 * fq) * 2;
+            const u32x4 q0 = *(const LAS u32x4*)cl, q1 = *(const LAS u32x4*)(cl + 256), q2 = *(const LAS u32x4*)(cl + 512), q3 = *(const LAS u32x4*)(cl + 768);
+#pragma unroll
+            for (int j = 0; j < 4; ++j) { const unsigned a_ = q0[j], b_ = q1[j], c_ = q2[j], d_ = q3[j];
+                b0[j] = __builtin_bit_cast(f16x2, a_); w0[j] = __builtin_bit_cast(f16x2, b_); w1[j] = __builtin_bit_cast(f16x2, c_); w2[j] = __builtin_bit_cast(f16x2, d_); }
+        } else {
+#pragma unroll
+            for (int j = 0; j < 4; ++j) { w0[j] = h2(cw[ch0 + 2 * j], cw[ch0 + 2 * j + 1]); w1[j] = h2(cw[FF + ch0 + 2 * j], cw[FF + ch0 + 2 * j + 1]);
+                                          w2[j] = h2(cw[2 * FF + ch0 + 2 * j], cw[2 * FF + ch0 + 2 * j + 1]); b0[j] = h2(cb[ch0 + 2 * j], cb[ch0 + 2 * j + 1]); }
+        }
 #pragma unroll
         for (int ai = 0; ai < 2; ++ai) {
             const int cidx = u.pm * 4 + ai * 2 + wr, rowb = u.pm * 256 + ai * 128 + wr * 64 + 4 * fr;
             float rsa[4];
-#pragma unroll
-            for (int m = 0; m < 4; ++m) rsa[m] = row_rstd(SS, rowb + m, fq);
+            if (pre) { const f32x4 r4 = *(const LAS f32x4*)(lds + UPC_RSTD + u.idx * 1024 + (ai * 128 + wr * 64 + 4 * fr) * 4); rsa[0] = r4[0]; rsa[1] = r4[1]; rsa[2] = r4[2]; rsa[3] = r4[3]; }
+            else {
+#pragma unroll
+                for (int m = 0; m < 4; ++m) rsa[m] = row_rstd(SS, rowb + m, fq);
+            }
             f16x2 g[4][4], v[4][4];
 #pragma unroll
             for (int m = 0; m < 4; ++m) { const f16x2 rs2 = h2(rsa[m], rsa[m]);
@@ -595,7 +625,7 @@
             }
 #pragma unroll
             for (int m = 0; m < 4; ++m) {
-                *(u32x4*)(H + (size_t)(rowb + m) * FF + ch0) = hw[m];
+                st16_wt(H + (size_t)(rowb + m) * FF + ch0, hw[m]);
 #define GR_ (u32x4){__builtin_bit_cast(unsigned, g[m][0]), __builtin_bit_cast(unsigned, g[m][1]), __builtin_bit_cast(unsigned, g[m][2]), __builtin_bit_cast(unsigned, g[m][3])}
                 if (m < 2 && fr == 0) {
                     *(u32x4*)(GF + ((size_t)cidx * 2 + m) * FF + ch0) = GR_;
@@ -648,7 +678,7 @@
                     const int d = 32 * bj + 8 * fq;
                     f32x4 o0 = v[bj][0], o1 = v[bj][1]; if (!isv) { o0 = o0 * ri * gn[bj][0]; o1 = o1 * ri * gn[bj][1]; }
                     u32x4 h; h.x = pk2h(o0[0], o0[1]); h.y = pk2h(o0[2], o0[3]); h.z = pk2h(o1[0], o1[1]); h.w = pk2h(o1[2], o1[3]);
-                    *(u32x4*)(d16 + d) = h;
+                    st16_wt(d16 + d, h);
                     if (d32) { *(f32x4*)(d32 + d) = o0; *(f32x4*)(d32 + d + 4) = o1; }
                 }
             }
@@ -688,7 +718,7 @@
                     const int d = 32 * bj + 8 * fq;
                     const f32x4 o0 = v[bj][0] * ri * gn[bj][0], o1 = v[bj][1] * ri * gn[bj][1];
                     u32x4 h; h.x = pk2h(o0[0], o0[1]); h.y = pk2h(o0[2], o0[3]); h.z = pk2h(o1[0], o1[1]); h.w = pk2h(o1[2], o1[3]);
-                    *(u32x4*)(Q16 + (size_t)row * 1024 + hc + d) = h;
+                    st16_wt(Q16 + (size_t)row * 1024 + hc + d, h);
                 }
             }
     }
@@ -707,7 +737,7 @@
 constexpr int PT_BYTES = 64 * TST * 4;
 struct SGemm { const f16* A; int lda; const f16* Bt; int K; };
 template <class EPI>
-__device__ __forceinline__ void stile_finish(LAS unsigned char* lds, const f32x4 (&acc)[4][4], const EPI& E, int rt, int ct, int wave) {
+__device__ __forceinline__ void stile_finish(LAS unsigned char* lds, const f32x4 (&acc)[4][4], const EPI& E, int rt, int ct, int wave, const f32x4 (&ssr)[4]) {
     int z_ = 0; asm volatile("" : "+v"(z_));
     const int lane_ = (int)__builtin_amdgcn_mbcnt_hi(~0u, __builtin_amdgcn_mbcnt_lo(~0u, (unsigned)z_)), tid = wave * 64 + lane_, fr = lane_ & 15, fq = lane_ >> 4;
     LAS float* P = (LAS float*)(lds + wave * PT_BYTES);
@@ -721,11 +751,14 @@
         f32x4 s0 = *(LAS f32x4*)T0, s1 = *(LAS f32x4*)(T0 + 4);
 #pragma unroll
         for (int w = 1; w < 8; ++w) { const LAS float* Tw = (const LAS float*)(lds + w * PT_BYTES) + r * TST + c8; s0 += *(const LAS f32x4*)Tw; s1 += *(const LAS f32x4*)(Tw + 4); }
-        if constexpr (EPI::ROWSCALE) { const float rs = rstd_row(E.SS, MP + 64 * rt + r); s0 = s0 * rs; s1 = s1 * rs; }
+        if constexpr (EPI::ROWSCALE) {
+            const f32x4 a = ssr[0], b = ssr[1], c = ssr[2], d = ssr[3];
+            const float t = ((a.x + a.y) + (a.z + a.w)) + ((b.x + b.y) + (b.z + b.w)) + ((c.x + c.y) + (c.z + c.w)) + ((d.x + d.y) + (d.z + d.w));
+            const float rs = __builtin_amdgcn_rsqf(t * (1.0f / 1024.0f) + EPS); s0 = s0 * rs; s1 = s1 * rs; }
         *(LAS f32x4*)T0 = s0; *(LAS f32x4*)(T0 + 4) = s1;
     }
     __syncthreads();
-    E.tile((LAS float*)lds, rt, ct, tid);
+    E.tile((LAS float*)lds, rt, ct, tid, ssr);
     __syncthreads();
 }
 template <int NSTEP, class EPI>
@@ -764,7 +797,7 @@
                 for (int nb = 0; nb < 4; ++nb) { const f16* Bb = g.Bt + (size_t)(E.brow(ctn, nb) + fr) * g.K + wave * kw + 8 * fq;
 #pragma unroll
                     for (int s = 0; s < 4; ++s) bf[s][nb] = *(const f16x8*)(Bb + 32 * s); } }
-            stile_finish(lds, acc, E, rt, ct, wave);
+            { f32x4 ssr[4] = {}; E.head(rt, ct, tid, ssr); stile_finish(lds, acc, E, rt, ct, wave, ssr); }
         }
     } else {
         constexpr int CH = NSTEP >= 2 ? 2 : 1, NCH = NSTEP / CH;
@@ -797,7 +830,7 @@
             }
 #undef SG_LOAD
 #undef SG_MMA
-            stile_finish(lds, acc, E, rt, ct, wave);
+            { f32x4 ssr[4] = {}; E.head(rt, ct, tid, ssr); stile_finish(lds, acc, E, rt, ct, wave, ssr); }
         }
     }
 }
@@ -812,6 +845,8 @@
         const int rt = su & 15, ct = su >> 4;
         const char* Ap = (const char*)(g.A + (size_t)(MP + 64 * rt + R) * g.lda + E.acol(ct) + C);
         const char* Bp = (const char*)(g.Bt + (size_t)(E.brow(ct, R >> 4) + (R & 15)) * g.K + C);
+        f32x4 ssr[4] = {};
+        E.head(rt, ct, tid, ssr);
 #define SGS_STAGE(buf, kc) do { _Pragma("unroll") for (int s_ = 0; s_ < 4; ++s_) { \
             __builtin_amdgcn_global_load_lds((const unsigned*)(Ap + (size_t)(kc) * 512 + s_ * 128), (LAS unsigned*)(lds + (buf) * 65536 + s_ * 8192 + ldsw), 16, 0, 0); \
             __builtin_amdgcn_global_load_lds((const unsigned*)(Bp + (size_t)(kc) * 512 + s_ * 128), (LAS unsigned*)(lds + (buf) * 65536 + 32768 + s_ * 8192 + ldsw), 16, 0, 0); } } while (0)
@@ -841,18 +876,20 @@
                 for (int nb = 0; nb < 4; ++nb) acc[mb][nb] = __builtin_amdgcn_mfma_f32_16x16x32_f16(bf[nb], af[mb], acc[mb][nb], 0, 0, 0);
         }
 #undef SGS_STAGE
-        stile_finish(lds, acc, E, rt, ct, wave);
-    }
-}
-}
-
+        stile_finish(lds, acc, E, rt, ct, wave, ssr);
+    }
+}
+}
+
+__device__ __forceinline__ void head_ss(const float* SS, int rt, int tid, f32x4 (&hd)[4]) { const f32x4* p = (const f32x4*)(SS + (size_t)(MP + 64 * rt + (tid >> 3)) * 16); hd[0] = p[0]; hd[1] = p[1]; hd[2] = p[2]; hd[3] = p[3]; }
 #define STILE(r, c) T[(r) * sg::TST + (c)]
 struct SEpiIn {
     static constexpr bool ROWSCALE = true;
     const float* SS; f16* GG; f16* XC; const float* cw; const float* cb; const float* st  ; float* conv_s;
     __device__ __forceinline__ int acol(int) const { return 0; }
     __device__ __forceinline__ int brow(int ct, int nb) const { return 64 * ct + 16 * nb; }
-    __device__ __forceinline__ void tile(LAS float* T, int rt, int ct, int tid) const {
+    __device__ __forceinline__ void head(int rt, int ct, int tid, f32x4 (&hd)[4]) const { head_ss(SS, rt, tid, hd); }
+    __device__ __forceinline__ void tile(LAS float* T, int rt, int ct, int tid, const f32x4 (&hdat)[4]) const {
         const int r = tid >> 3, c8 = (tid & 7) * 8, row = MP + 64 * rt + r;
         float v[8];
 #pragma unroll
@@ -860,7 +897,7 @@
         if (ct < 16) {
 #pragma unroll
             for (int i = 0; i < 8; ++i) v[i] = gelu_t(v[i]);
-            st8(GG + (size_t)row * 1024 + 64 * ct + c8, v);
+            st8w(GG + (size_t)row * 1024 + 64 * ct + c8, v);
         } else {
             const int col = 64 * (ct - 16) + c8, t = row & 7, db = (row - MP) >> 3;
             float o[8];
@@ -871,7 +908,7 @@
                 for (int k = 1; k <= 3; ++k) { const float xk = t >= k ? STILE(t >= k ? r - k : r, c8 + i) : st[((size_t)db * 3 + (3 + t - k)) * 1024 + col + i]; acc_ += cw[(3 - k) * 1024 + col + i] * xk; }
                 o[i] = acc_;
             }
-            st8(XC + (size_t)row * 1024 + col, o);
+            st8w(XC + (size_t)row * 1024 + col, o);
             if (t >= 5) { float* dst = conv_s + ((size_t)db * 3 + (t - 5)) * 1024 + col; *(f32x4*)dst = (f32x4){v[0], v[1], v[2], v[3]}; *(f32x4*)(dst + 4) = (f32x4){v[4], v[5], v[6], v[7]}; }
         }
     }
@@ -881,7 +918,8 @@
     const f16* XC; const f16* GG; f16* Y; const float* hst  ; float* hs  ; const float* br; const float* bi; const float* sp2;
     __device__ __forceinline__ int acol(int ct) const { return (ct >> 3) * 256; }
     __device__ __forceinline__ int brow(int ct, int nb) const { return 256 * (ct >> 2) + 32 * (ct & 3) + 16 * (nb & 1) + 128 * (nb >> 1); }
-    __device__ __forceinline__ void tile(LAS float* T, int rt, int ct, int tid) const {
+    __device__ __forceinline__ void head(int, int, int, f32x4 (&)[4]) const {}
+    __device__ __forceinline__ void tile(LAS float* T, int rt, int ct, int tid, const f32x4 (&hdat)[4]) const {
         const int r = tid >> 3, c4 = (tid & 7) * 4, row = MP + 64 * rt + r, ch = 32 * ct + c4;
         const f16x4 xc = *(const f16x4*)(XC + (size_t)row * 1024 + ch);
 #pragma unroll
@@ -906,19 +944,20 @@
     f16* X16; float* SS; const float* bias; bool dry;
     __device__ __forceinline__ int acol(int) const { return 0; }
     __device__ __forceinline__ int brow(int ct, int nb) const { return 64 * ct + 16 * nb; }
-    __device__ __forceinline__ void tile(LAS float* T, int rt, int ct, int tid) const {
+    __device__ __forceinline__ void head(int rt, int ct, int tid, f32x4 (&hd)[4]) const {
+        const int row = MP + 64 * rt + (tid >> 3), col = 64 * ct + (tid & 7) * 8;
+        hd[0] = __builtin_bit_cast(f32x4, *(const u32x4*)(X16 + (size_t)row * 1024 + col));
+        if (bias) { hd[1] = *(const f32x4*)(bias + col); hd[2] = *(const f32x4*)(bias + col + 4); } else { hd[1] = (f32x4){0.f, 0.f, 0.f, 0.f}; hd[2] = hd[1]; }
+    }
+    __device__ __forceinline__ void tile(LAS float* T, int rt, int ct, int tid, const f32x4 (&hdat)[4]) const {
         const int r = tid >> 3, c8 = (tid & 7) * 8, row = MP + 64 * rt + r, col = 64 * ct + c8;
-        float x[8];
-        if (xin) { const float* xo = xin + (size_t)(row - MP) * 1024 + col; const f32x4 x0 = *(const f32x4*)xo, x1 = *(const f32x4*)(xo + 4);
-#pragma unroll
-            for (int i = 0; i < 4; ++i) { x[i] = x0[i]; x[4 + i] = x1[i]; } }
-        else ld8(X16 + (size_t)row * 1024 + col, x);
+        const f16x8 xr = __builtin_bit_cast(f16x8, hdat[0]);
         float v[8]; float ss = 0.f;
 #pragma unroll
-        for (int i = 0; i < 8; ++i) { v[i] = STILE(r, c8 + i) + x[i] + (bias ? bias[col + i] : 0.f); ss += v[i] * v[i]; }
+        for (int i = 0; i < 8; ++i) { v[i] = STILE(r, c8 + i) + (float)xr[i] + (i < 4 ? hdat[1][i & 3] : hdat[2][i & 3]); ss += v[i] * v[i]; }
         if (yout) { float* xd = yout + (size_t)(row - MP) * 1024 + col; *(f32x4*)xd = (f32x4){v[0], v[1], v[2], v[3]}; *(f32x4*)(xd + 4) = (f32x4){v[4], v[5], v[6], v[7]}; }
         ss = sum8(ss);
-        if (!dry && !yout) { st8(X16 + (size_t)row * 1024 + col, v); if ((tid & 7) == 0) SS[(size_t)row * 16 + ct] = ss; }
+        if (!dry && !yout) { st8w(X16 + (size_t)row * 1024 + col, v); if ((tid & 7) == 0) SS[(size_t)row * 16 + ct] = ss; }
     }
 };
 struct SEpiUp {
@@ -926,7 +965,8 @@
     const float* SS; f16* H; const float* cw; const float* cb; const float* st; float* fs;
     __device__ __forceinline__ int acol(int) const { return 0; }
     __device__ __forceinline__ int brow(int ct, int nb) const { return 256 * (ct >> 2) + 32 * (ct & 3) + 16 * (nb & 1) + 128 * (nb >> 1); }
-    __device__ __forceinline__ void tile(LAS float* T, int rt, int ct, int tid) const {
+    __device__ __forceinline__ void head(int rt, int ct, int tid, f32x4 (&hd)[4]) const { head_ss(SS, rt, tid, hd); }
+    __device__ __forceinline__ void tile(LAS float* T, int rt, int ct, int tid, const f32x4 (&hdat)[4]) const {
         const int r = tid >> 3, c4 = (tid & 7) * 4, row = MP + 64 * rt + r, t = r & 7, db = (64 * rt + r) >> 3, ch = 128 * (ct >> 2) + 32 * (ct & 3) + c4;
         float h[4], g0[4];
 #pragma unroll
@@ -947,7 +987,8 @@
     const float* SS; const float* bkv; const float* knorm; f16* KS16; f16* VS16; float* out;
     __device__ __forceinline__ int acol(int) const { return 0; }
     __device__ __forceinline__ int brow(int ct, int nb) const { return 256 * (ct >> 2) + 128 * (nb >> 1) + 32 * (ct & 3) + 16 * (nb & 1); }
-    __device__ __forceinline__ void tile(LAS float* T, int rt, int ct, int tid) const {
+    __device__ __forceinline__ void head(int rt, int ct, int tid, f32x4 (&hd)[4]) const { head_ss(SS, rt, tid, hd); }
+    __device__ __forceinline__ void tile(LAS float* T, int rt, int ct, int tid, const f32x4 (&hdat)[4]) const {
         const int r = tid >> 3, c8 = (tid & 7) * 8, row = MP + 64 * rt + r; const bool isv = ct >= 4; const int hd = ct & 3;
         float v[8]; float ss = 0.f;
 #pragma unroll
@@ -957,7 +998,7 @@
 #pragma unroll
             for (int i = 0; i < 8; ++i) v[i] = v[i] * ri * knorm[c8 + i]; }
         const int db = (row - MP) >> 3, t = row & 7;
-        st8((isv ? VS16 : KS16) + ((size_t)db * 160 + 128 + t) * 256 + 64 * hd + c8, v);
+        st8w((isv ? VS16 : KS16) + ((size_t)db * 160 + 128 + t) * 256 + 64 * hd + c8, v);
         float* d32 = out + (isv ? O_VS : O_KS) + ((size_t)db * 128 + 120 + t) * 256 + 64 * hd + c8;
         *(f32x4*)d32 = (f32x4){v[0], v[1], v[2], v[3]}; *(f32x4*)(d32 + 4) = (f32x4){v[4], v[5], v[6], v[7]};
     }
@@ -967,7 +1008,8 @@
     const float* SS; const float* bq; const float* qnorm; f16* Q16;
     __device__ __forceinline__ int acol(int) const { return 0; }
     __device__ __forceinline__ int brow(int ct, int nb) const { return 256 * (ct >> 2) + 128 * (nb >> 1) + 32 * (ct & 3) + 16 * (nb & 1); }
-    __device__ __forceinline__ void tile(LAS float* T, int rt, int ct, int tid) const {
+    __device__ __forceinline__ void head(int rt, int ct, int tid, f32x4 (&hd)[4]) const { head_ss(SS, rt, tid, hd); }
+    __device__ __forceinline__ void tile(LAS float* T, int rt, int ct, int tid, const f32x4 (&hdat)[4]) const {
         const int r = tid >> 3, c8 = (tid & 7) * 8, row = MP + 64 * rt + r;
         float v[8]; float ss = 0.f;
 #pragma unroll
@@ -976,7 +1018,7 @@
         const float ri = __builtin_amdgcn_rsqf(ss * (1.0f / 64.0f) + EPS) * QSCALE;
 #pragma unroll
         for (int i = 0; i < 8; ++i) v[i] = v[i] * ri * qnorm[c8 + i];
-        st8(Q16 + (size_t)row * 1024 + 64 * ct + c8, v);
+        st8w(Q16 + (size_t)row * 1024 + 64 * ct + c8, v);
     }
 };
 #undef STILE
@@ -1006,7 +1048,8 @@
     static constexpr bool ROWSCALE = true; SEpiKV kv; SEpiQ q; const float* SS;
     __device__ __forceinline__ int acol(int) const { return 0; }
     __device__ __forceinline__ int brow(int ct, int nb) const { return 256 * (ct >> 2) + 128 * (nb >> 1) + 32 * (ct & 3) + 16 * (nb & 1); }
-    __device__ __forceinline__ void tile(LAS float* T, int rt, int ct, int tid) const { if (ct < 8) kv.tile(T, rt, ct, tid); else q.tile(T, rt, ct - 8, tid); }
+    __device__ __forceinline__ void head(int rt, int ct, int tid, f32x4 (&hd)[4]) const { head_ss(SS, rt, tid, hd); }
+    __device__ __forceinline__ void tile(LAS float* T, int rt, int ct, int tid, const f32x4 (&hdat)[4]) const { if (ct < 8) kv.tile(T, rt, ct, tid, hdat); else q.tile(T, rt, ct - 8, tid, hdat); }
 };
 
 __device__ __forceinline__ void sup_phase(LAS unsigned char* lds, const f16* X16, const f16* Wt, const float* SS, f16* H, const float* cw, const float* cb, const float* st, float* fs,
@@ -1030,17 +1073,16 @@
         const int rt = su & 7, ct = su >> 3;
         const char* Ag = (const char*)(X16 + (size_t)(MP + 128 * rt) * 1024); const char* Bgp = (const char*)(Wt + (size_t)(256 * ct) * 1024);
         const int c0 = 128 * ct + 16 * wave + 4 * fq, t = fr & 7;
+        SUP_STAGE(0, 0); SUP_STAGE(1, 1);
         float rs[8];
 #pragma unroll
         for (int mb = 0; mb < 8; ++mb) rs[mb] = row_rstd(SS, MP + 128 * rt + 16 * mb + fr, fq);
         const f32x4 w0 = *(const f32x4*)(cw + c0), w1 = *(const f32x4*)(cw + FF + c0), w2 = *(const f32x4*)(cw + 2 * FF + c0), b0 = *(const f32x4*)(cb + c0);
-        asm volatile("s_waitcnt vmcnt(0)" ::: "memory");
         f32x4 acc[2][8];
 #pragma unroll
         for (int a = 0; a < 2; ++a)
 #pragma unroll
             for (int b = 0; b < 8; ++b) acc[a][b] = (f32x4){0.f, 0.f, 0.f, 0.f};
-        SUP_STAGE(0, 0); SUP_STAGE(1, 1);
         int buf = 0;
 #pragma unroll 1
         for (int kc = 0; kc < 16; ++kc) {
@@ -1092,6 +1134,100 @@
             u32x2 o; o.x = pk2h(h[0], h[1]); o.y = pk2h(h[2], h[3]);
             *(u32x2*)(H + row * FF + c0) = o;
             if (t >= 6) *(f32x4*)(fs + ((size_t)db * 2 + (t - 6)) * FF + c0) = g;
+        }
+    }
+#undef SUP_STAGE
+}
+
+__device__ __forceinline__ void sup_phase96(LAS unsigned char* lds, const f16* X16, const f16* Wt, const float* SS, f16* H, const float* cw, const float* cb, const float* st, float* fs,
+                                          const int vcu, const int G, const int tid) {
+    if (vcu >= 8 * 32) return;
+    const int lane = tid & 63, wave = __builtin_amdgcn_readfirstlane(tid >> 6), fr = lane & 15, fq = lane >> 4;
+    constexpr int SA = 0, SB = 49152, SBUF_A = 16384, SBUF_B = 32768;
+    unsigned voffA[2], voffB[3];
+    { int R, C;
+#pragma unroll
+      for (int i = 0; i < 2; ++i) { pg8::stage_rc(tid * 16 + i * 8192, R, C); voffA[i] = (unsigned)(R * 1024 + C) * 2u; }
+    }
+    const unsigned ldsw = (unsigned)wave * 1024u;
+    const int aoff = pg8::lds_byte(fr, fq * 8), boff = (wave >> 2) * 16384 + pg8::lds_byte((wave & 3) * 32 + fr, fq * 8);
+#define SUP_STAGE(buf, kc) do { \
+        _Pragma("unroll") for (int i_ = 0; i_ < 2; ++i_) __builtin_amdgcn_global_load_lds((const unsigned*)(Ag + voffA[i_] + (size_t)(kc) * 128), (LAS unsigned*)(lds + SA + (buf) * SBUF_A + i_ * 8192 + ldsw), 16, 0, 0); \
+        _Pragma("unroll") for (int p_ = 0; p_ < 3; ++p_) __builtin_amdgcn_global_load_lds((const unsigned*)(Bgp + voffB[p_] + (size_t)(kc) * 128), (LAS unsigned*)(lds + SB + (buf) * SBUF_B + p_ * 8192 + ldsw), 16, 0, 0); } while (0)
+    for (int su = vcu; su < 8 * 32; su += G) {
+        const int rt = su & 7, ct = su >> 3;
+        const char* Ag = (const char*)(X16 + (size_t)(MP + 128 * rt) * 1024); const char* Bgp = (const char*)Wt;
+        { int R, C;
+#pragma unroll
+          for (int p = 0; p < 3; ++p) { pg8::stage_rc(tid * 16 + (p & 1) * 8192, R, C); const int rho = 128 * (p >> 1) + R;
+              const int ch = 96 * ct + 16 * (rho >> 5) + (rho & 15);
+              voffB[p] = (unsigned)((256 * (ch >> 7) + 128 * ((rho >> 4) & 1) + (ch & 127)) * 1024 + C) * 2u; } }
+        const int c0 = 96 * ct + 16 * wave + 4 * fq, t = fr & 7;
+        SUP_STAGE(0, 0); SUP_STAGE(1, 1);
+        float rs[8];
+#pragma unroll
+        for (int mb = 0; mb < 8; ++mb) rs[mb] = row_rstd(SS, MP + 128 * rt + 16 * mb + fr, fq);
+        const f32x4 w0 = *(const f32x4*)(cw + c0), w1 = *(const f32x4*)(cw + FF + c0), w2 = *(const f32x4*)(cw + 2 * FF + c0), b0 = *(const f32x4*)(cb + c0);
+        f32x4 acc[2][8];
+#pragma unroll
+        for (int a = 0; a < 2; ++a)
+#pragma unroll
+            for (int b = 0; b < 8; ++b) acc[a][b] = (f32x4){0.f, 0.f, 0.f, 0.f};
+        int buf = 0;
+#pragma unroll 1
+        for (int kc = 0; kc < 16; ++kc) {
+            if (kc + 1 < 16) asm volatile("s_waitcnt vmcnt(5)" ::: "memory"); else asm volatile("s_waitcnt vmcnt(0)" ::: "memory");
+            __builtin_amdgcn_s_barrier(); asm volatile("" ::: "memory");
+            if (kc + 2 < 16) { const int b2 = buf == 0 ? 2 : buf - 1; SUP_STAGE(b2, kc + 2); }
+            if (wave < 6) {
+            f16x8 bf[2][2];
+#pragma unroll
+            for (int n = 0; n < 2; ++n)
+#pragma unroll
+                for (int k = 0; k < 2; ++k) bf[n][k] = *(const LAS f16x8*)(lds + SB + buf * SBUF_B + boff + n * 2048 + k * 1024);
+#pragma unroll
+            for (int hm = 0; hm < 2; ++hm) {
+                f16x8 af[4][2];
+#pragma unroll
+                for (int mb = 0; mb < 4; ++mb)
+#pragma unroll
+                    for (int k = 0; k < 2; ++k) af[mb][k] = *(const LAS f16x8*)(lds + SA + buf * SBUF_A + aoff + (4 * hm + mb) * 2048 + k * 1024);
+                asm volatile("s_waitcnt lgkmcnt(0)" ::: "memory");
+                __builtin_amdgcn_sched_barrier(0);
+#pragma unroll
+                for (int mb = 0; mb < 4; ++mb)
+#pragma unroll
+                    for (int n = 0; n < 2; ++n)
+#pragma unroll
+                        for (int k = 0; k < 2; ++k) acc[n][4 * hm + mb] = __builtin_amdgcn_mfma_f32_16x16x32_f16(bf[n][k], af[mb][k], acc[n][4 * hm + mb], 0, 0, 0);
+                __builtin_amdgcn_sched_barrier(0);
+            }
+            }
+            buf = buf == 2 ? 0 : buf + 1;
+        }
+        __builtin_amdgcn_s_barrier(); asm volatile("" ::: "memory");
+        if (wave < 6) {
+        f32x4 s1a[8], s0a[8];
+#pragma unroll
+        for (int mb = 0; mb < 8; ++mb) { const int db = (128 * rt + 16 * mb + fr) >> 3; const int tt = t < 2 ? 1 : 0;
+            s1a[mb] = *(const f32x4*)(st + ((size_t)db * 2 + tt) * FF + c0); s0a[mb] = *(const f32x4*)(st + ((size_t)db * 2) * FF + c0); }
+#pragma unroll
+        for (int mb = 0; mb < 8; ++mb) {
+            const int rl = 128 * rt + 16 * mb + fr, db = rl >> 3; const size_t row = (size_t)MP + rl;
+            const f32x4 g = acc[0][mb] * rs[mb], v = acc[1][mb] * rs[mb];
+            const f32x4 s1 = s1a[mb], s0 = s0a[mb];
+            float h[4];
+#pragma unroll
+            for (int j = 0; j < 4; ++j) {
+                const float p1 = dppz<SHR1>(g[j]), p2 = dppz<SHR2>(g[j]);
+                const float gm1 = t >= 1 ? p1 : s1[j], gm2 = t >= 2 ? p2 : (t == 1 ? s1[j] : s0[j]);
+                const float gc = b0[j] + w0[j] * gm2 + w1[j] * gm1 + w2[j] * g[j];
+                h[j] = gelu_t(gc) * v[j];
+            }
+            u32x2 o; o.x = pk2h(h[0], h[1]); o.y = pk2h(h[2], h[3]);
+            *(u32x2*)(H + row * FF + c0) = o;
+            if (t >= 6) *(f32x4*)(fs + ((size_t)db * 2 + (t - 6)) * FF + c0) = g;
+        }
         }
     }
 #undef SUP_STAGE
@@ -1177,7 +1313,7 @@
 #pragma unroll
     for (int j = 0; j < 4; ++j) { const int n = (lane >> 3) + 8 * j; const LAS float* s = scr + (8 * c) * 33 + n;
         u32x4 o; o.x = pk2h(s[0 * 33], s[1 * 33]); o.y = pk2h(s[2 * 33], s[3 * 33]); o.z = pk2h(s[4 * 33], s[5 * 33]); o.w = pk2h(s[6 * 33], s[7 * 33]);
-        *(u32x4*)(Wt + (size_t)(n0 + n) * K + k0 + 8 * c) = o; }
+        st16_wt(Wt + (size_t)(n0 + n) * K + k0 + 8 * c, o); }
     asm volatile("s_waitcnt lgkmcnt(0)" ::: "memory");
 }
 __device__ const unsigned char REL_BUCKET[128] = {0,1,2,3,4,5,6,7,8,9,10,11,12,13,14,15,16,16,16,17,17,18,18,18,19,19,19,20,20,20,20,21,21,21,21,22,22,22,22,22,23,23,23,23,23,23,24,24,24,24,24,24,25,25,25,25,25,25,25,26,26,26,26,26,26,26,26,27,27,27,27,27,27,27,27,27,27,28,28,28,28,28,28,28,28,28,28,29,29,29,29,29,29,29,29,29,29,29,29,30,30,30,30,30,30,30,30,30,30,30,30,30,30,31,31,31,31,31,31,31,31,31,31,31,31,31,31,31};
@@ -1193,8 +1329,8 @@
         for (int k = 0; k < 4; ++k) { const int id = id0 + k * NT; if (id < hi) { const int isv = id >= NDB * 128 * 32; const int r = isv ? id - NDB * 128 * 32 : id;
             const int c8 = r & 31, key = (r >> 5) & 127, db = r >> 12;
             u32x4 h; h.x = pk2h(a[k].x, a[k].y); h.y = pk2h(a[k].z, a[k].w); h.z = pk2h(b[k].x, b[k].y); h.w = pk2h(b[k].z, b[k].w);
-            *(u32x4*)((f16*)(ws + (isv ? WS_VS16 : WS_KS16)) + ((size_t)db * 160 + key) * 256 + c8 * 8) = h;
-            if (key >= 8) { float* o = out + (isv ? O_VS : O_KS) + ((size_t)db * 128 + key - 8) * 256 + c8 * 8; *(f32x4*)o = a[k]; *(f32x4*)(o + 4) = b[k]; } } }
+            st16_wt((f16*)(ws + (isv ? WS_VS16 : WS_KS16)) + ((size_t)db * 160 + key) * 256 + c8 * 8, h);
+            if (key >= 8) { float* o = out + (isv ? O_VS : O_KS) + ((size_t)db * 128 + key - 8) * 256 + c8 * 8; st16_wt(o, __builtin_bit_cast(u32x4, a[k])); st16_wt(o + 4, __builtin_bit_cast(u32x4, b[k])); } } }
     }
 }
 __device__ __forceinline__ void kvcache_zero(unsigned char* ws, int gt, int NT) {
@@ -1236,10 +1372,14 @@
     f16* X16 = (f16*)(ws + WS_X16); float* SS = (float*)(ws + WS_SS);
     for (int m = gw; m < M; m += NGW) {
         const float* xrow = m < MP ? IN(0) + (size_t)m * 1024 : IN(1) + (size_t)(m - MP) * 1024;
-        const f32x4* xr = (const f32x4*)xrow + lane; float s = 0.f;
-        u32x2* o8 = (u32x2*)(X16 + (size_t)m * 1024) + lane;
-#pragma unroll
-        for (int j = 0; j < 4; ++j) { const f32x4 v = xr[64 * j]; s += (v.x * v.x + v.y * v.y) + (v.z * v.z + v.w * v.w); u32x2 h; h.x = pk2h(v.x, v.y); h.y = pk2h(v.z, v.w); o8[64 * j] = h; }
+        const f32x4* xr = (const f32x4*)xrow + 2 * lane; float s = 0.f;
+        f16* o16 = X16 + (size_t)m * 1024 + 8 * lane;
+        f32x4 va[2], vb[2];
+#pragma unroll
+        for (int j = 0; j < 2; ++j) { va[j] = xr[128 * j]; vb[j] = xr[128 * j + 1]; }
+#pragma unroll
+        for (int j = 0; j < 2; ++j) { const f32x4 v = va[j], w = vb[j]; s += ((v.x * v.x + v.y * v.y) + (v.z * v.z + v.w * v.w)) + ((w.x * w.x + w.y * w.y) + (w.z * w.z + w.w * w.w));
+            u32x4 h; h.x = pk2h(v.x, v.y); h.y = pk2h(v.z, v.w); h.z = pk2h(w.x, w.y); h.w = pk2h(w.z, w.w); st16_wt(o16 + 512 * j, h); }
         s = wave_sum(s);
         if (lane < 16) SS[(size_t)m * 16 + lane] = lane == 0 ? s : 0.f;
     }
@@ -1256,23 +1396,28 @@
 
 
 __device__ __forceinline__ void convfix_block(const f16* XF, const f16* XL, f16* XC, const float* cw, const float* cb, int pm, int col0, int first, int nthr) {
-    for (int id = first; id < 4 * 3 * 32; id += nthr) {
-        const int c0 = col0 + (id & 31) * 8, cr = id >> 5, r = cr % 3, cidx = 4 * pm + cr / 3;
-        const bool seq0 = (cidx & 63) == 0;
-        float x[4][8];
-#pragma unroll
-        for (int k = 0; k < 4; ++k) {
-            const int p = r - k;
-            if (p >= 0) ld8(XF + ((size_t)cidx * 3 + p) * 1024 + c0, x[k]);
-            else if (!seq0) ld8(XL + ((size_t)(cidx - 1) * 3 + (3 + p)) * 1024 + c0, x[k]);
-            else {
-#pragma unroll
-                for (int i = 0; i < 8; ++i) x[k][i] = 0.f; }
-        }
-        float o[8];
-#pragma unroll
-        for (int i = 0; i < 8; ++i) o[i] = cb[c0 + i] + cw[3072 + c0 + i] * x[0][i] + cw[2048 + c0 + i] * x[1][i] + cw[1024 + c0 + i] * x[2][i] + cw[c0 + i] * x[3][i];
-        st8(XC + ((size_t)cidx * 64 + r) * 1024 + c0, o);
+    (void)nthr;
+    if (first >= 0 && first < 128) {
+        const int c0 = col0 + (first & 31) * 8, cidx = 4 * pm + (first >> 5);
+        const bool seq0 = (cidx & 63) == 0; const int cp = seq0 ? cidx : cidx - 1;
+        f32x4 wb[2], w0[2], w1[2], w2[2], w3[2];
+#pragma unroll
+        for (int q = 0; q < 2; ++q) { wb[q] = *(const f32x4*)(cb + c0 + 4 * q); w0[q] = *(const f32x4*)(cw + c0 + 4 * q); w1[q] = *(const f32x4*)(cw + 1024 + c0 + 4 * q);
+                                      w2[q] = *(const f32x4*)(cw + 2048 + c0 + 4 * q); w3[q] = *(const f32x4*)(cw + 3072 + c0 + 4 * q); }
+        f16x8 f[3], l[3];
+#pragma unroll
+        for (int k = 0; k < 3; ++k) { f[k] = *(const f16x8*)(XF + ((size_t)cidx * 3 + k) * 1024 + c0); l[k] = *(const f16x8*)(XL + ((size_t)cp * 3 + k) * 1024 + c0); }
+        float o0[8], o1[8], o2[8];
+#pragma unroll
+        for (int i = 0; i < 8; ++i) {
+            const float b = wb[i >> 2][i & 3], a0 = w0[i >> 2][i & 3], a1 = w1[i >> 2][i & 3], a2 = w2[i >> 2][i & 3], a3 = w3[i >> 2][i & 3];
+            const float m1 = seq0 ? 0.f : (float)l[2][i], m2 = seq0 ? 0.f : (float)l[1][i], m3 = seq0 ? 0.f : (float)l[0][i];
+            const float x0 = (float)f[0][i], x1 = (float)f[1][i], x2 = (float)f[2][i];
+            o0[i] = b + a3 * x0 + a2 * m1 + a1 * m2 + a0 * m3;
+            o1[i] = b + a3 * x1 + a2 * x0 + a1 * m1 + a0 * m2;
+            o2[i] = b + a3 * x2 + a2 * x1 + a1 * x0 + a0 * m1;
+        }
+        st8(XC + ((size_t)cidx * 64) * 1024 + c0, o0); st8(XC + ((size_t)cidx * 64 + 1) * 1024 + c0, o1); st8(XC + ((size_t)cidx * 64 + 2) * 1024 + c0, o2);
     }
 }
 
@@ -1323,41 +1468,60 @@
 }
 
 __device__ __forceinline__ void fix_panel(const f16* GF, const f16* VF, const f16* GL, f16* H, const float* cw, const float* cb, int pm, int first, int nthr) {
-    for (int id = first; id < 4 * 2 * 384; id += nthr) {
-        const int cg = id % 384, cr = id / 384, r = cr & 1, cidx = 4 * pm + (cr >> 1), c0 = cg * 8;
-        float g0[8], v[8], gm1[8], gm2[8];
-        ld8(GF + ((size_t)cidx * 2 + r) * FF + c0, g0); ld8(VF + ((size_t)cidx * 2 + r) * FF + c0, v);
-        const bool first = (cidx & 63) == 0;
-#pragma unroll
-        for (int i = 0; i < 8; ++i) { gm1[i] = 0.f; gm2[i] = 0.f; }
-        if (r == 1) { ld8(GF + ((size_t)cidx * 2) * FF + c0, gm1); if (!first) ld8(GL + ((size_t)(cidx - 1) * 2 + 1) * FF + c0, gm2); }
-        else if (!first) { ld8(GL + ((size_t)(cidx - 1) * 2 + 1) * FF + c0, gm1); ld8(GL + ((size_t)(cidx - 1) * 2) * FF + c0, gm2); }
-        float h[8];
-#pragma unroll
-        for (int i = 0; i < 8; ++i) { const float gc = cb[c0 + i] + cw[c0 + i] * gm2[i] + cw[FF + c0 + i] * gm1[i] + cw[2 * FF + c0 + i] * g0[i]; h[i] = gelu_t(gc) * v[i]; }
-        st8(H + ((size_t)cidx * 64 + r) * FF + c0, h);
+    (void)nthr;
+    if (first < 384) {
+        const int c0 = first * 8;
+        f16x2 wb[4], w0[4], w1[4], w2[4];
+#pragma unroll
+        for (int j = 0; j < 4; ++j) { wb[j] = h2(cb[c0 + 2 * j], cb[c0 + 2 * j + 1]); w0[j] = h2(cw[c0 + 2 * j], cw[c0 + 2 * j + 1]); w1[j] = h2(cw[FF + c0 + 2 * j], cw[FF + c0 + 2 * j + 1]); w2[j] = h2(cw[2 * FF + c0 + 2 * j], cw[2 * FF + c0 + 2 * j + 1]); }
+        u32x4 gf0a[4], gf1a[4], vf0a[4], vf1a[4], gl0a[4], gl1a[4];
+#pragma unroll
+        for (int cc = 0; cc < 4; ++cc) {
+            const int cidx = 4 * pm + cc; const bool firstc = (cidx & 63) == 0; const int cp = firstc ? cidx : cidx - 1;
+            gf0a[cc] = *(const u32x4*)(GF + ((size_t)cidx * 2) * FF + c0); gf1a[cc] = *(const u32x4*)(GF + ((size_t)cidx * 2 + 1) * FF + c0);
+            vf0a[cc] = *(const u32x4*)(VF + ((size_t)cidx * 2) * FF + c0); vf1a[cc] = *(const u32x4*)(VF + ((size_t)cidx * 2 + 1) * FF + c0);
+            gl0a[cc] = *(const u32x4*)(GL + ((size_t)cp * 2) * FF + c0); gl1a[cc] = *(const u32x4*)(GL + ((size_t)cp * 2 + 1) * FF + c0);
+        }
+#pragma unroll
+        for (int cc = 0; cc < 4; ++cc) {
+            const int cidx = 4 * pm + cc; const bool firstc = (cidx & 63) == 0;
+            const u32x4 gf0 = gf0a[cc], gf1 = gf1a[cc], vf0 = vf0a[cc], vf1 = vf1a[cc];
+            u32x4 gl0 = gl0a[cc], gl1 = gl1a[cc];
+            if (firstc) { gl0 = (u32x4){0u, 0u, 0u, 0u}; gl1 = gl0; }
+            f16x2 gc0[4], gc1[4], ge0[4], ge1[4];
+#pragma unroll
+            for (int j = 0; j < 4; ++j) {
+                const unsigned a_ = gf0[j], b_ = gf1[j], c_ = gl0[j], d_ = gl1[j];
+                const f16x2 x0 = __builtin_bit_cast(f16x2, a_), x1 = __builtin_bit_cast(f16x2, b_), pm2 = __builtin_bit_cast(f16x2, c_), pm1 = __builtin_bit_cast(f16x2, d_);
+                gc0[j] = wb[j] + w0[j] * pm2 + w1[j] * pm1 + w2[j] * x0;
+                gc1[j] = wb[j] + w0[j] * pm1 + w1[j] * x0 + w2[j] * x1;
+            }
+            gelu4_h2(gc0, ge0); gelu4_h2(gc1, ge1);
+            u32x4 h0, h1;
+#pragma unroll
+            for (int j = 0; j < 4; ++j) { const unsigned e_ = vf0[j], f_ = vf1[j]; h0[j] = __builtin_bit_cast(unsigned, ge0[j] * __builtin_bit_cast(f16x2, e_)); h1[j] = __builtin_bit_cast(unsigned, ge1[j] * __builtin_bit_cast(f16x2, f_)); }
+            *(u32x4*)(H + ((size_t)cidx * 64) * FF + c0) = h0; *(u32x4*)(H + ((size_t)cidx * 64 + 1) * FF + c0) = h1;
+        }
     }
 }
 
 __device__ __forceinline__ int crow(int r, int hi) { return (r & 3) + 8 * (r >> 2) + 4 * hi; }
 constexpr int ATT_K = 0, ATT_V = 32768, ATT_BIAS = 81920, ATT_STG = 106496;
 constexpr int ATT_SK = 20480, ATT_SV = 40960;
-__device__ __forceinline__ void attn_group(LAS unsigned char* lds, const f16* Q, f16* O, int qrow, int head, int qoff, int sjmin, int tile0, float sink2, int lane, int wave, int omode, int orow0, int ohead0, int koff, int voff) {
+__device__ __forceinline__ void attn_group(LAS unsigned char* lds, const f16x8 (&qf)[4], f16* O, int head, int qoff, int sjmin, int tile0, float sink2, int lane, int wave, int omode, int orow0, int ohead0, int koff, int voff) {
     const int q31 = lane & 31, hi = lane >> 5;
-    f16x8 qf[4];
-#pragma unroll
-    for (int ds = 0; ds < 4; ++ds) qf[ds] = *(const f16x8*)(Q + (size_t)qrow * 1024 + head * 64 + ds * 16 + hi * 8);
     f32x16 s[5];
 #pragma unroll
-    for (int kt = 0; kt < 5; ++kt) {
-        const int key = (tile0 + kt) * 32 + q31;
-        f32x16 a = {};
-#pragma unroll
-        for (int ds = 0; ds < 4; ++ds) {
+    for (int kt = 0; kt < 5; ++kt) s[kt] = (f32x16){};
+#pragma unroll
+    for (int ds = 0; ds < 4; ++ds) {
+#pragma unroll
+        for (int kt = 0; kt < 5; ++kt) {
+            const int key = (tile0 + kt) * 32 + q31;
             const f16x8 kf = *(const LAS f16x8*)(lds + koff + key * 128 + (((ds * 2 + hi) ^ (key & 7)) << 4));
-            a = __builtin_amdgcn_mfma_f32_32x32x16_f16(kf, qf[ds], a, 0, 0, 0);
-        }
-        s[kt] = a;
+            s[kt] = __builtin_amdgcn_mfma_f32_32x32x16_f16(kf, qf[ds], s[kt], 0, 0, 0);
+        }
+        __builtin_amdgcn_sched_barrier(0);
     }
     float mx = sink2;
     if (sjmin == 0) {
@@ -1385,7 +1549,9 @@
         for (int r = 0; r < 16; ++r) { const float p = __builtin_amdgcn_exp2f(s[kt][r] - mx); s[kt][r] = p; l += p; }
     l += other32f(l);
     const float rden = __builtin_amdgcn_rcpf(l + __builtin_amdgcn_exp2f(sink2 - mx));
-    f32x16 o[2]; o[0] = (f32x16){}; o[1] = (f32x16){};
+    f32x16 o4[2][2];
+#pragma unroll
+    for (int a_ = 0; a_ < 2; ++a_) { o4[a_][0] = (f32x16){}; o4[a_][1] = (f32x16){}; }
 #pragma unroll
     for (int kt = 0; kt < 5; ++kt)
 #pragma unroll
@@ -1400,9 +1566,10 @@
                 const s16x4 hh = __builtin_amdgcn_ds_read_tr16_b64_v4i16((LAS s16x4*)(lds + voff + kb * 128 + ((((col >> 3) ^ (kb & 7)) << 4) | ((col & 7) * 2))));
                 typedef short s16x8 __attribute__((ext_vector_type(8)));
                 const s16x8 vv = {lo[0], lo[1], lo[2], lo[3], hh[0], hh[1], hh[2], hh[3]};
-                o[db] = __builtin_amdgcn_mfma_f32_32x32x16_f16(__builtin_bit_cast(f16x8, vv), pb, o[db], 0, 0, 0);
-            }
-        }
+                o4[db][s2] = __builtin_amdgcn_mfma_f32_32x32x16_f16(__builtin_bit_cast(f16x8, vv), pb, o4[db][s2], 0, 0, 0);
+            }
+        }
+    f32x16 o[2]; o[0] = o4[0][0] + o4[0][1]; o[1] = o4[1][0] + o4[1][1];
     LAS unsigned char* stg = lds + ATT_STG + wave * 4608;
 #pragma unroll
     for (int db = 0; db < 2; ++db)
@@ -1416,7 +1583,7 @@
         const int r = 8 * i + (lane >> 3), ch = lane & 7;
         const u32x4 v = *(const LAS u32x4*)(stg + r * 144 + ch * 16);
         const int grow = omode ? orow0 + (r & 7) : orow0 + r, ghead = omode ? ohead0 + (r >> 3) : ohead0;
-        *(u32x4*)(O + (size_t)grow * 1024 + ghead * 64 + ch * 8) = v;
+        st16_wt(O + (size_t)grow * 1024 + ghead * 64 + ch * 8, v);
     }
 }
 __device__ __forceinline__ void phase_attn(LAS unsigned char* lds, const f16* Q, f16* O, const f16* K16, const f16* V16, const f16* KS16, const f16* VS16, const float* bias2, const float* sink2,
@@ -1434,8 +1601,12 @@
         __syncthreads();
         const bool samp = unit >= 512;
         int b = 0, kvh = 0, j = 0, db = 0;
+        f16x8 qa[4];
         if (!samp) {
             b = unit >> 7; kvh = (unit >> 5) & 3; j = unit & 31;
+            {   const f16* qp = Q + (size_t)(b * 4096 + j * 128 + 64 * (wave & 1) + (lane & 31)) * 1024 + (kvh * 4 + (wave >> 1)) * 64 + (lane >> 5) * 8;
+#pragma unroll
+                for (int ds = 0; ds < 4; ++ds) qa[ds] = *(const f16x8*)(qp + ds * 16); }
 #pragma unroll
             for (int i = 0; i < 4; ++i) {
                 const int c = tid + 512 * i, key = c >> 3, ch = c & 7;
@@ -1446,6 +1617,9 @@
             }
         } else {
             const int p = unit - 512; db = p >> 1; kvh = 2 * (p & 1);
+            if (wave < 2) { const int q = lane & 31; const f16* qp = Q + (size_t)(MP + db * 8 + (q & 7)) * 1024 + ((kvh + wave) * 4 + (q >> 3)) * 64 + (lane >> 5) * 8;
+#pragma unroll
+                for (int ds = 0; ds < 4; ++ds) qa[ds] = *(const f16x8*)(qp + ds * 16); }
 #pragma unroll
             for (int i = 0; i < 5; ++i) {
                 const int c = tid + 512 * i, key = c >> 4, c16 = c & 15, ub = c16 >> 3, ch = c16 & 7;
@@ -1462,11 +1636,19 @@
 #pragma unroll 1
             for (int grp = 0; grp < 2; ++grp) {
                 const int qi = 64 * half + 32 * grp + (lane & 31);
-                attn_group(lds, Q, O, b * 4096 + j * 128 + qi, head, qi + 128, j == 0 ? 128 : 0, 2 * half + grp, sk, lane, wave, 0, b * 4096 + j * 128 + 64 * half + 32 * grp, head, ATT_K, ATT_V);
+                f16x8 qf[4];
+                if (grp) { const f16* qp = Q + (size_t)(b * 4096 + j * 128 + qi) * 1024 + head * 64 + (lane >> 5) * 8;
+#pragma unroll
+                    for (int ds = 0; ds < 4; ++ds) qf[ds] = *(const f16x8*)(qp + ds * 16);
+                } else {
+#pragma unroll
+                    for (int ds = 0; ds < 4; ++ds) qf[ds] = qa[ds];
+                }
+                attn_group(lds, qf, O, head, qi + 128, j == 0 ? 128 : 0, 2 * half + grp, sk, lane, wave, 0, b * 4096 + j * 128 + 64 * half + 32 * grp, head, ATT_K, ATT_V);
             }
         } else if (wave < 2) {
             const int q = lane & 31, g = q >> 3, t = q & 7, head = (kvh + wave) * 4 + g;
-            attn_group(lds, Q, O, MP + db * 8 + t, head, t + 128, 0, 0, sink2[head], lane, wave, 1, MP + db * 8, (kvh + wave) * 4, wave * ATT_SK, ATT_SV + wave * ATT_SK);
+            attn_group(lds, qa, O, head, t + 128, 0, 0, sink2[head], lane, wave, 1, MP + db * 8, (kvh + wave) * 4, wave * ATT_SK, ATT_SV + wave * ATT_SK);
         }
     }
     __syncthreads();
@@ -1538,7 +1720,7 @@
                       IN(12) + L * 1024, IN(14) + L * 1024, CST + C_SP2 + L * 1024, lds};
             {
                 FRESH_TID(tp);
-                pg8::Unit uu; for (int i = 0; S.next(i, uu); ++i) convfix_block((const f16*)(ws + WS_XF), (const f16*)(ws + WS_XL), (f16*)(ws + WS_XC), IN(9) + L * 4 * 1024, IN(10) + L * 1024, uu.pm, (uu.pn >> 1) * 256, tp, 512);
+                pg8::Unit uu; for (int i = 0; S.next(i, uu); ++i) convfix_block((const f16*)(ws + WS_XF), (const f16*)(ws + WS_XL), (f16*)(ws + WS_XC), IN(9) + L * 4 * 1024, IN(10) + L * 1024, uu.pm, (uu.pn >> 1) * 256, tp - 128 * (i & 3), 512);
                 asm volatile("s_waitcnt vmcnt(0)" ::: "memory"); __syncthreads();
             }
             FRESH_TID(tid);
@@ -1566,22 +1748,22 @@
         case PK_UP: { FRESH_ARGS; FRESH_TID(tid);
             pg8::Gemm g{X16, (const f16*)(ws + WS_WUP + L * 12 * MiB), MP, 6144, 1024, 1024, 0}; S.init(MP, 6144, G, bx);
             EpiUp E{SS, (f16*)(ws + WS_H16), (f16*)(ws + WS_GF), (f16*)(ws + WS_VF), (f16*)(ws + WS_GL), IN(31) + (size_t)L * 3 * FF, IN(32) + (size_t)L * FF,
-                    IN(4) + (size_t)L * NDB * 2 * FF, out + O_FP + (size_t)L * 4 * 2 * FF, out + O_FS + (size_t)L * NDB * 2 * FF};
+                    IN(4) + (size_t)L * NDB * 2 * FF, out + O_FP + (size_t)L * 4 * 2 * FF, out + O_FS + (size_t)L * NDB * 2 * FF, lds, false};
 #if PROBE_KIND == 5 && defined(PROBE_NULLEPI)
             if (probe_extra) { EpiNull EN{(float*)(ws + WS_GF)}; pg8::gemm_phase<EpiNull>(lds, g, S, EN, tid); break; }
 #endif
 #pragma unroll 1
             for (int pass = 0; pass < 2; ++pass) {
-                if ((pass == 0) != small_first) { FRESH_TID(tidb); pg8::gemm_phase<EpiUp>(lds, g, S, E, tidb); }
-                else if (!PROBE_SKIP_SMALL) { FRESH_TID(tid2); sup_phase(lds, X16, g.Bt, SS, E.H, E.cw, E.cb, E.st, E.fs, vcu, G, tid2); }
+                if ((pass == 0) != small_first) { FRESH_TID(tidb); E.pre = up_preload(lds, S, SS, E.cw, E.cb, tidb); pg8::gemm_phase<EpiUp>(lds, g, S, E, tidb); }
+                else if (!PROBE_SKIP_SMALL) { FRESH_TID(tid2); if (G == 256) sup_phase96(lds, X16, g.Bt, SS, E.H, E.cw, E.cb, E.st, E.fs, vcu, G, tid2); else sup_phase(lds, X16, g.Bt, SS, E.H, E.cw, E.cb, E.st, E.fs, vcu, G, tid2); }
             } } break;
         case PK_KV: { FRESH_ARGS; FRESH_TID(tid);
             pg8::Gemm g{X16, (const f16*)(ws + WS_WKV), MP, 1536, 1024, 1024, 0}; S.init(MP, 1536, G, bx);
             EpiKVQ E{EpiKV{SS, IN(19), IN(20), (f16*)(ws + WS_K16), (f16*)(ws + WS_V16), (f16*)(ws + WS_KS16), (f16*)(ws + WS_VS16), out}, EpiQ{SS, IN(23), IN(24), (f16*)(ws + WS_Q16)}};
-            pg8::gemm_phase<EpiKVQ>(lds, g, S, E, tid);
             sg::SGemm sgm{X16, 1024, g.Bt, 1024}; SEpiKVQ SE{SEpiKV{SS, E.kv.bkv, E.kv.knorm, E.kv.KS16, E.kv.VS16, out}, SEpiQ{SS, E.q.bq, E.q.qnorm, E.q.Q16}, SS};
             const int hidx = bx - G / 2, hcnt = G - G / 2;
-            if (!PROBE_SKIP_SMALL) { FRESH_TID(tid2); sg::sgemm_staged<SEpiKVQ>(lds, sgm, 24, SE, hidx >= 0 ? hidx : (1 << 20), hcnt, tid2); }
+            if (!PROBE_SKIP_SMALL && hidx >= 0) { FRESH_TID(tid2); sg::sgemm_staged<SEpiKVQ>(lds, sgm, 24, SE, hidx, hcnt, tid2); }
+            { FRESH_TID(tidb); pg8::gemm_phase<EpiKVQ>(lds, g, S, E, tidb); }
             if (hidx >= 0) { FRESH_TID(tid3); kvcache_items(Ap, ws, out, 0, KVC_SPLIT, hidx * 512 + tid3, hcnt * 512); } } break;
         case PK_Q: { FRESH_ARGS; FRESH_TID(tid);
             pg8::Gemm g{X16, (const f16*)(ws + WS_WQ + (L - 2) * 2 * MiB), MP, 1024, 1024, 1024, 0}; S.init(MP, 1024, G, bx);
```

Result: faster. 2.105 ms (-3.8%).
